# Kernel optimization log

Measured on AMD Instinct MI355X. Metric: run time of the kernel, lower is better.

Reference implementation:

```python
"""Hybrid autoregressive decoder trunk (4 post-norm DeepNorm layers), one inference step for two request groups sharing all weights.

Even layers: one combined input projection feeding three parallel head groups
  A  RWKV-7 time mixing (12 heads x 64, generalized delta rule with data-dependent decay),
  B  dilated sliding-window softmax attention (3 groups x 4 heads x 64, (window,dilation) = (128,1),(512,4),(2048,16),
     keys gathered by stride, groups merged by their softmax denominators),
  M  cross-attention into 256 memory tokens (4 heads x 128);
odd layers: combined projection feeding
  C  multi-scale retention (6 heads x 256, chunkwise recurrent form) and M.
Every branch has a SiLU gate path of its output width; gated outputs are concatenated into one output projection;
x <- LayerNorm(alpha * x + out).

Inputs: x_prompt (BATCH,SEQ,D), x_sample (DEC_BATCH,DEC_SEQ,D),
  state_rwkv (L_EVEN,DEC_BATCH,12,64,64), state_rwkv_shift (L_EVEN,DEC_BATCH,2432),
  cache_dwa_g{0,1,2} (L_EVEN,DEC_BATCH,min(W_g,PAST_LEN),2,4,64)  [k/v of the last rows, oldest first],
  state_ret (L_ODD,DEC_BATCH,6,256,256), cache_mem_kv (DEPTH,DEC_BATCH,256,2,4,128), mem_prompt (BATCH,256,D), weights.
Output tuple:
  y_prompt (BATCH,SEQ,D), y_sample (DEC_BATCH,DEC_SEQ,D),
  new_rwkv_prompt (L_EVEN,BATCH,12,64,64), new_rwkv_sample (L_EVEN,DEC_BATCH,12,64,64),
  new_shift_prompt (L_EVEN,BATCH,2432), new_shift_sample (L_EVEN,DEC_BATCH,2432),
  new_dwa_g{g}_prompt (L_EVEN,BATCH,min(W_g,SEQ),2,4,64), new_dwa_g{g}_sample (L_EVEN,DEC_BATCH,DEC_SEQ,2,4,64) for g=0,1,2,
  new_ret_prompt (L_ODD,BATCH,6,256,256), new_ret_sample (L_ODD,DEC_BATCH,6,256,256),
  new_mem_kv_prompt (DEPTH,BATCH,256,2,4,128).
"""
import jax, jax.numpy as jnp
from jax import lax
import numpy as np

D_MODEL = 2048
BATCH = 2
SEQ = 4096
DEPTH = 4
DEC_BATCH = 8
DEC_SEQ = 4
PAST_LEN = 16384

F32 = jnp.float32
L_EVEN = (DEPTH + 1) // 2
L_ODD = DEPTH // 2
ALPHA = (2 * DEPTH) ** 0.25
BETA = (8 * DEPTH) ** -0.25
LN_EPS = 1e-5
A_HEADS = 12
A_HEAD_DIM = 64
A_WIDTH = A_HEADS * A_HEAD_DIM
A_LORA_W = 64
A_LORA_A = 64
A_SHIFT_W = 3 * A_WIDTH + A_LORA_W + A_LORA_A
A_GN_EPS = 64e-5
B_CONFIGS = ((128, 1), (512, 4), (2048, 16))
B_GROUPS = 3
B_HEADS_PER_GROUP = 4
B_HEAD_DIM = 64
B_WIDTH = B_GROUPS * B_HEADS_PER_GROUP * B_HEAD_DIM
B_OUT = B_HEADS_PER_GROUP * B_HEAD_DIM
C_HEADS = 6
C_HEAD_DIM = 256
C_WIDTH = C_HEADS * C_HEAD_DIM
C_CHUNK = 128
C_ROT_BASE = 10000.0
C_NORM_EPS = 1e-6
M_TOKENS = 256
M_HEADS = 4
M_HEAD_DIM = 128
M_WIDTH = M_HEADS * M_HEAD_DIM
EVEN_IN = A_SHIFT_W + A_WIDTH + 3 * B_WIDTH + B_OUT + 2 * M_WIDTH
EVEN_OUT = A_WIDTH + B_OUT + M_WIDTH
ODD_IN = 4 * C_WIDTH + 2 * M_WIDTH
ODD_OUT = C_WIDTH + M_WIDTH


def _split(h, sizes):
    return jnp.split(h, np.cumsum(sizes)[:-1].tolist(), axis=-1)


def layer_norm(x, g, b):
    xf = x.astype(F32)
    mu = jnp.mean(xf, -1, keepdims=True)
    var = jnp.mean(jnp.square(xf - mu), -1, keepdims=True)
    return (xf - mu) * lax.rsqrt(var + LN_EPS) * g + b


def _softmax_with_lse(s, mask):
    s = jnp.where(mask, s, -jnp.inf)
    m = jnp.max(s, -1, keepdims=True)
    e = jnp.exp(s - m)
    l = jnp.sum(e, -1, keepdims=True)
    return e / l, (m + jnp.log(l))[..., 0]


def rwkv7_mix(hs, s0, w0, w_up, a0, a_up, k_k, k_a, r_k, lnx_g, lnx_b):
    bn, t, _ = hs.shape
    r, k, v, hw, ha = _split(hs, (A_WIDTH, A_WIDTH, A_WIDTH, A_LORA_W, A_LORA_A))
    w_log = -jax.nn.softplus(-(w0 + jnp.tanh(hw) @ w_up).astype(F32)) - 0.5
    decay = jnp.exp(-jnp.exp(w_log))
    a = jax.nn.sigmoid(a0 + ha @ a_up)
    heads = lambda z: z.reshape(bn, t, A_HEADS, A_HEAD_DIM).astype(F32)
    kk = heads(k * k_k)
    kk = kk * lax.rsqrt(jnp.maximum(jnp.sum(kk * kk, -1, keepdims=True), 1e-24))
    k = k * (1.0 + (a - 1.0) * k_a)
    r_h, k_h, v_h, a_h, d_h = heads(r), heads(k), heads(v), heads(a), heads(decay)

    def step(S, inp):
        r_t, d_t, k_t, v_t, kk_t, a_t = inp
        sa = jnp.einsum('bhij,bhj->bhi', S, -kk_t)
        S = S * d_t[:, :, None, :] + sa[..., None] * (kk_t * a_t)[:, :, None, :] + v_t[..., None] * k_t[:, :, None, :]
        return S, jnp.einsum('bhij,bhj->bhi', S, r_t)

    xs = tuple(jnp.swapaxes(z, 0, 1) for z in (r_h, d_h, k_h, v_h, kk, a_h))
    s_new, y = lax.scan(step, s0.astype(F32), xs)
    y = jnp.swapaxes(y, 0, 1)
    mu = jnp.mean(y, -1, keepdims=True)
    var = jnp.mean(jnp.square(y - mu), -1, keepdims=True)
    y = ((y - mu) * lax.rsqrt(var + A_GN_EPS)).reshape(bn, t, A_WIDTH) * lnx_g + lnx_b
    bonus = jnp.sum(r_h * k_h * r_k, -1, keepdims=True) * v_h
    return y + bonus.reshape(bn, t, A_WIDTH), s_new


def dilated_window_prompt(q, k, v, window, dilation):
    bn, s_len, nh, dh = q.shape
    blk = window // dilation
    unit = blk * dilation
    s_pad = -(-s_len // unit) * unit
    n_blk = s_pad // unit

    def fold(z):
        z = jnp.pad(z, ((0, 0), (0, s_pad - s_len), (0, 0), (0, 0)))
        return z.reshape(bn, n_blk, blk, dilation, nh, dh)

    qb, kb, vb = fold(q), fold(k), fold(v)
    prev = lambda z: jnp.concatenate([jnp.zeros_like(z[:, :1]), z[:, :-1]], axis=1)
    kw = jnp.concatenate([prev(kb), kb], axis=2)
    vw = jnp.concatenate([prev(vb), vb], axis=2)
    s = jnp.einsum('bnirhd,bnjrhd->bnrhij', qb, kw).astype(F32) * dh ** -0.5
    i = jnp.arange(blk)[:, None]
    j = jnp.arange(2 * blk)[None, :]
    band = (j >= i) & (j <= i + blk)
    has_prev = (jnp.arange(n_blk) > 0)[:, None, None] | (j >= blk)[None]
    mask = (band[None] & has_prev)[None, :, None, None]
    p, lse = _softmax_with_lse(s, mask)
    o = jnp.einsum('bnrhij,bnjrhd->bnirhd', p.astype(vw.dtype), vw)
    o = o.reshape(bn, s_pad, nh, dh)[:, :s_len]
    lse = jnp.transpose(lse, (0, 1, 4, 2, 3)).reshape(bn, s_pad, nh)[:, :s_len]
    return o, lse


def dilated_window_decode(q, k, v, buf, window, dilation):
    L = buf.shape[1]
    t = q.shape[1]
    dh = q.shape[-1]
    keys = jnp.concatenate([buf[:, :, 0], k.astype(buf.dtype)], axis=1)
    vals = jnp.concatenate([buf[:, :, 1], v.astype(buf.dtype)], axis=1)
    n_keys = window // dilation + 1
    idx = L + jnp.arange(t)[:, None] - dilation * jnp.arange(n_keys)[None, :]
    valid = idx >= 0
    idx = jnp.maximum(idx, 0)
    kg, vg = keys[:, idx], vals[:, idx]
    s = jnp.einsum('nthd,ntjhd->nthj', q, kg).astype(F32) * dh ** -0.5
    p, lse = _softmax_with_lse(s, valid[None, :, None, :])
    o = jnp.einsum('nthj,ntjhd->nthd', p.astype(vg.dtype), vg)
    return o, lse


def combine_by_denominator(outs, lses):
    wts = jax.nn.softmax(jnp.stack(lses, 0), axis=0)
    return jnp.sum(wts[..., None] * jnp.stack(outs, 0).astype(F32), axis=0)


def memory_attention(q, mkv):
    s = jnp.einsum('bthd,bmhd->bhtm', q, mkv[:, :, 0]).astype(F32) * M_HEAD_DIM ** -0.5
    p = jax.nn.softmax(s, axis=-1)
    return jnp.einsum('bhtm,bmhd->bthd', p.astype(mkv.dtype), mkv[:, :, 1])


def retention_rotate(z, pos):
    angle = 1.0 / (C_ROT_BASE ** jnp.linspace(0.0, 1.0, C_HEAD_DIM // 2, dtype=F32))
    ph = pos[:, None] * jnp.repeat(angle, 2)[None]
    sin, cos = jnp.sin(ph)[None, :, None], jnp.cos(ph)[None, :, None]
    rot = jnp.stack([-z[..., 1::2], z[..., 0::2]], axis=-1).reshape(z.shape)
    return z.astype(F32) * cos + rot.astype(F32) * sin


def retention_chunked(q, k, v, r0):
    bn, t, nh, dk = q.shape
    chunk = C_CHUNK if t % C_CHUNK == 0 else t
    n = t // chunk
    lg = jnp.log(1.0 - 2.0 ** (-5.0 - jnp.arange(nh, dtype=F32)))
    idx = jnp.arange(chunk, dtype=F32)
    diff = idx[:, None] - idx[None, :]
    dmat = jnp.where(diff >= 0, jnp.exp(lg[:, None, None] * jnp.maximum(diff, 0.0)), 0.0)
    xi = jnp.exp(lg[None, :] * (idx[:, None] + 1.0))
    zeta = jnp.exp(lg[None, :] * (chunk - 1.0 - idx[:, None]))
    g_chunk = jnp.exp(lg * chunk)
    to_chunks = lambda z: jnp.moveaxis(z.astype(F32).reshape(bn, n, chunk, nh, z.shape[-1]), 1, 0)

    def step(R, inp):
        qc, kc, vc = inp
        sc = jnp.einsum('bihd,bjhd->bhij', qc, kc) * dmat[None]
        o = jnp.einsum('bhij,bjhe->bihe', sc, vc) + jnp.einsum('bihd,bhde->bihe', qc, R) * xi[None, :, :, None]
        R = R * g_chunk[None, :, None, None] + jnp.einsum('bjhd,bjhe->bhde', kc * zeta[None, :, :, None], vc)
        return R, o

    r_new, o = lax.scan(step, r0.astype(F32), (to_chunks(q), to_chunks(k), to_chunks(v)))
    return jnp.moveaxis(o, 0, 1).reshape(bn, t, nh, v.shape[-1]), r_new


def even_layer(x, mkv, dwa_bufs, s0, shift0, w_in, w_out, ln_g, ln_b, mu, w0, w_up, a0, a_up, k_k, k_a, r_k, lnx_g, lnx_b):
    bn, t, _ = x.shape
    h = x @ w_in
    h_sh, gate_a, q_b, k_b, v_b, gate_b, q_m, gate_m = _split(
        h, (A_SHIFT_W, A_WIDTH, B_WIDTH, B_WIDTH, B_WIDTH, B_OUT, M_WIDTH, M_WIDTH))
    prev = jnp.concatenate([shift0[:, None].astype(h_sh.dtype), h_sh[:, :-1]], axis=1)
    y_a, s_new = rwkv7_mix(h_sh + (prev - h_sh) * mu, s0, w0, w_up, a0, a_up, k_k, k_a, r_k, lnx_g, lnx_b)
    grp = lambda z: z.reshape(bn, t, B_GROUPS, B_HEADS_PER_GROUP, B_HEAD_DIM)
    q_b, k_b, v_b = grp(q_b), grp(k_b), grp(v_b)
    outs, lses, rows = [], [], []
    for g, (win, dil) in enumerate(B_CONFIGS):
        qg, kg, vg = q_b[:, :, g], k_b[:, :, g], v_b[:, :, g]
        if dwa_bufs is None:
            o, lse = dilated_window_prompt(qg, kg, vg, win, dil)
            keep = min(win, t)
            rows.append(jnp.stack([kg[:, t - keep:], vg[:, t - keep:]], axis=2))
        else:
            o, lse = dilated_window_decode(qg, kg, vg, dwa_bufs[g], win, dil)
            rows.append(jnp.stack([kg, vg], axis=2))
        outs.append(o)
        lses.append(lse)
    y_b = combine_by_denominator(outs, lses).reshape(bn, t, B_OUT)
    y_m = memory_attention(q_m.reshape(bn, t, M_HEADS, M_HEAD_DIM), mkv).reshape(bn, t, M_WIDTH)
    u = jnp.concatenate([y_a * jax.nn.silu(gate_a), y_b * jax.nn.silu(gate_b), y_m * jax.nn.silu(gate_m)], axis=-1).astype(x.dtype)
    x = layer_norm(ALPHA * x + u @ w_out, ln_g, ln_b)
    return x, s_new, h_sh[:, -1], rows


def odd_layer(x, mkv, r0, pos0, w_in, w_out, ln_g, ln_b):
    bn, t, _ = x.shape
    h = x @ w_in
    q, k, v, g, q_m, g_m = _split(h, (C_WIDTH, C_WIDTH, C_WIDTH, C_WIDTH, M_WIDTH, M_WIDTH))
    heads = lambda z: z.reshape(bn, t, C_HEADS, C_HEAD_DIM)
    pos = jnp.arange(t, dtype=F32) + pos0
    q = retention_rotate(heads(q), pos)
    k = retention_rotate(heads(k), pos) * C_HEAD_DIM ** -0.5
    y, r_new = retention_chunked(q, k, heads(v), r0)
    y = y * lax.rsqrt(jnp.mean(y * y, -1, keepdims=True) + C_NORM_EPS)
    y_m = memory_attention(q_m.reshape(bn, t, M_HEADS, M_HEAD_DIM), mkv).reshape(bn, t, M_WIDTH)
    u = jnp.concatenate([y.reshape(bn, t, C_WIDTH) * jax.nn.silu(g), y_m * jax.nn.silu(g_m)], axis=-1).astype(x.dtype)
    x = layer_norm(ALPHA * x + u @ w_out, ln_g, ln_b)
    return x, r_new


def setup_inputs(seed: int = 0) -> dict:
    key = jax.random.key(seed)
    ks = iter(jax.random.split(key, 40))

    def nrm(shape, scale=1.0):
        return jax.random.normal(next(ks), shape, F32) * scale

    d = D_MODEL
    rows = [min(w, PAST_LEN) for w, _ in B_CONFIGS]
    return {
        'x_prompt': nrm((BATCH, SEQ, d)),
        'x_sample': nrm((DEC_BATCH, DEC_SEQ, d)),
        'state_rwkv': nrm((L_EVEN, DEC_BATCH, A_HEADS, A_HEAD_DIM, A_HEAD_DIM), 0.5),
        'state_rwkv_shift': nrm((L_EVEN, DEC_BATCH, A_SHIFT_W)),
        'cache_dwa_g0': nrm((L_EVEN, DEC_BATCH, rows[0], 2, B_HEADS_PER_GROUP, B_HEAD_DIM)),
        'cache_dwa_g1': nrm((L_EVEN, DEC_BATCH, rows[1], 2, B_HEADS_PER_GROUP, B_HEAD_DIM)),
        'cache_dwa_g2': nrm((L_EVEN, DEC_BATCH, rows[2], 2, B_HEADS_PER_GROUP, B_HEAD_DIM)),
        'state_ret': nrm((L_ODD, DEC_BATCH, C_HEADS, C_HEAD_DIM, C_HEAD_DIM), 0.5),
        'cache_mem_kv': nrm((DEPTH, DEC_BATCH, M_TOKENS, 2, M_HEADS, M_HEAD_DIM)),
        'mem_prompt': nrm((BATCH, M_TOKENS, d)),
        'w_in_even': nrm((L_EVEN, d, EVEN_IN), d ** -0.5),
        'w_out_even': nrm((L_EVEN, EVEN_OUT, d), BETA * EVEN_OUT ** -0.5),
        'w_in_odd': nrm((L_ODD, d, ODD_IN), d ** -0.5),
        'w_out_odd': nrm((L_ODD, ODD_OUT, d), BETA * ODD_OUT ** -0.5),
        'w_mem_kv': nrm((DEPTH, d, 2 * M_WIDTH), d ** -0.5),
        'ln_g': 1.0 + nrm((DEPTH, d), 0.02),
        'ln_b': nrm((DEPTH, d), 0.02),
        'rwkv_mu': jax.random.uniform(next(ks), (L_EVEN, A_SHIFT_W), F32),
        'rwkv_w0': jnp.linspace(-6.0, -1.0, A_WIDTH, dtype=F32)[None] + nrm((L_EVEN, A_WIDTH), 0.1),
        'rwkv_w_up': nrm((L_EVEN, A_LORA_W, A_WIDTH), 0.1),
        'rwkv_a0': nrm((L_EVEN, A_WIDTH), 0.1),
        'rwkv_a_up': nrm((L_EVEN, A_LORA_A, A_WIDTH), A_LORA_A ** -0.5),
        'rwkv_k_k': 0.85 + nrm((L_EVEN, A_WIDTH), 0.02),
        'rwkv_k_a': 1.0 + nrm((L_EVEN, A_WIDTH), 0.02),
        'rwkv_r_k': nrm((L_EVEN, A_HEADS, A_HEAD_DIM), 0.1),
        'rwkv_lnx_g': 1.0 + nrm((L_EVEN, A_WIDTH), 0.02),
        'rwkv_lnx_b': nrm((L_EVEN, A_WIDTH), 0.02),
    }


def reference(x_prompt, x_sample, state_rwkv, state_rwkv_shift, cache_dwa_g0, cache_dwa_g1, cache_dwa_g2, state_ret, cache_mem_kv, mem_prompt, w_in_even, w_out_even, w_in_odd, w_out_odd, w_mem_kv, ln_g, ln_b, rwkv_mu, rwkv_w0, rwkv_w_up, rwkv_a0, rwkv_a_up, rwkv_k_k, rwkv_k_a, rwkv_r_k, rwkv_lnx_g, rwkv_lnx_b):
    xp, xs = x_prompt, x_sample
    bp = xp.shape[0]
    dwa_cache = (cache_dwa_g0, cache_dwa_g1, cache_dwa_g2)
    rwkv_p, rwkv_s, shift_p, shift_s, ret_p, ret_s, mem_p = [], [], [], [], [], [], []
    dwa_p = [[] for _ in B_CONFIGS]
    dwa_s = [[] for _ in B_CONFIGS]
    for l in range(DEPTH):
        mkv_p = (mem_prompt @ w_mem_kv[l]).reshape(bp, M_TOKENS, 2, M_HEADS, M_HEAD_DIM)
        mem_p.append(mkv_p)
        mkv_s = cache_mem_kv[l]
        if l % 2 == 0:
            e = l // 2
            prm = (w_in_even[e], w_out_even[e], ln_g[l], ln_b[l], rwkv_mu[e], rwkv_w0[e], rwkv_w_up[e], rwkv_a0[e],
                   rwkv_a_up[e], rwkv_k_k[e], rwkv_k_a[e], rwkv_r_k[e], rwkv_lnx_g[e], rwkv_lnx_b[e])
            s0 = jnp.zeros((bp, A_HEADS, A_HEAD_DIM, A_HEAD_DIM), F32)
            sh0 = jnp.zeros((bp, A_SHIFT_W), xp.dtype)
            xp, st, sh, rows = even_layer(xp, mkv_p, None, s0, sh0, *prm)
            rwkv_p.append(st)
            shift_p.append(sh)
            for g in range(B_GROUPS):
                dwa_p[g].append(rows[g])
            bufs = tuple(c[e] for c in dwa_cache)
            xs, st, sh, rows = even_layer(xs, mkv_s, bufs, state_rwkv[e], state_rwkv_shift[e], *prm)
            rwkv_s.append(st)
            shift_s.append(sh)
            for g in range(B_GROUPS):
                dwa_s[g].append(rows[g])
        else:
            o = l // 2
            prm = (w_in_odd[o], w_out_odd[o], ln_g[l], ln_b[l])
            r0 = jnp.zeros((bp, C_HEADS, C_HEAD_DIM, C_HEAD_DIM), F32)
            xp, st = odd_layer(xp, mkv_p, r0, 0, *prm)
            ret_p.append(st)
            xs, st = odd_layer(xs, mkv_s, state_ret[o], PAST_LEN, *prm)
            ret_s.append(st)
    y_prompt, y_sample = xp, xs
    new_rwkv_prompt, new_rwkv_sample = jnp.stack(rwkv_p), jnp.stack(rwkv_s)
    new_shift_prompt, new_shift_sample = jnp.stack(shift_p), jnp.stack(shift_s)
    new_dwa_g0_prompt, new_dwa_g0_sample = jnp.stack(dwa_p[0]), jnp.stack(dwa_s[0])
    new_dwa_g1_prompt, new_dwa_g1_sample = jnp.stack(dwa_p[1]), jnp.stack(dwa_s[1])
    new_dwa_g2_prompt, new_dwa_g2_sample = jnp.stack(dwa_p[2]), jnp.stack(dwa_s[2])
    new_ret_prompt, new_ret_sample = jnp.stack(ret_p), jnp.stack(ret_s)
    new_mem_kv_prompt = jnp.stack(mem_p)
    return (y_prompt, y_sample, new_rwkv_prompt, new_rwkv_sample, new_shift_prompt, new_shift_sample, new_dwa_g0_prompt, new_dwa_g0_sample, new_dwa_g1_prompt, new_dwa_g1_sample, new_dwa_g2_prompt, new_dwa_g2_sample, new_ret_prompt, new_ret_sample, new_mem_kv_prompt)
```

## Files before the change

### kernel.hip

```cpp
#include <hip/hip_runtime.h>
#include <hip/hip_cooperative_groups.h>
#include <cstdio>
#include <cstdint>
namespace cg = cooperative_groups;
#ifndef DIS
#define DIS 0
#endif
#ifndef REPE
#define REPE 1
#endif
#ifndef REPD
#define REPD 1
#endif
#ifndef REPM
#define REPM 1
#endif
#ifndef REPC
#define REPC 1
#endif
#ifndef REPS
#define REPS 1
#endif
#ifndef REP9
#define REP9 1
#endif
#ifndef REP3
#define REP3 1
#endif
#ifndef REP8
#define REP8 1
#endif
#ifndef REP1
#define REP1 1
#endif
#ifndef DUP
#define DUP 0
#endif
#ifndef USE_CG
#define USE_CG 0
#endif
#ifndef ONE_LAUNCH
#define ONE_LAUNCH 1
#endif
namespace pg8 {
#define PG8_LAS __attribute__((address_space(3)))
typedef unsigned short bf16_t;
typedef short bf16x8 __attribute__((ext_vector_type(8)));
typedef float f32x4 __attribute__((ext_vector_type(4)));
typedef unsigned u32x4 __attribute__((ext_vector_type(4)));
constexpr int BM = 256, BK = 64, HALF = 128, HTB = HALF * BK * 2  , STAGE_BYTES = 8 * HTB, NXCD = 8, WGM = 8;

__host__ __device__ __forceinline__ int lds_byte(int r, int c) { const int st = (r >> 4) * 2 + (c >> 5), rr = r & 15, cc = c & 31, ob = rr * 64 + cc * 2; return st * 1024 + (ob ^ (((ob >> 9) & 1) << 5)); }
__host__ __device__ __forceinline__ void stage_rc(int b, int& R, int& C) { const int st = b / 1024, sb = b % 1024, swz = sb ^ (((sb >> 9) & 1) << 5); R = (st >> 1) * 16 + swz / 64; C = (st & 1) * 32 + (swz % 64) / 2; }
__host__ __device__ __forceinline__ int perm32(int rho) { const int n = rho >> 4, i = rho & 15; return 8 * (i >> 2) + 4 * n + (i & 3); }

struct Unit { int pm, pn; };
struct Gemm { const bf16_t* A; const bf16_t* Bt; int M, N, K; };

struct StaticOrder {
    int nM, nN, nwg, G, c, skip_from, skip_n, ex_n, ex_pm0, ex_pn;
    __host__ __device__ void init(int M, int N, int G_, int c_, int sf = 1 << 30, int sn = 0) { nM = M / BM; nN = N / BM; nwg = nM * nN; G = G_; c = c_; skip_from = sf; skip_n = sn; ex_n = 0; ex_pm0 = 0; ex_pn = 0; }
    __host__ __device__ bool next(int i, Unit& u) const {
        const long L = (long)i * G + c; if (L >= nwg + ex_n) return false;
        if (L >= nwg) { u.pm = ex_pm0 + (int)(L - nwg); u.pn = ex_pn; return true; }
        int wgid = (int)L; { const int q = nwg / NXCD, r = nwg % NXCD, xcd = wgid % NXCD, off = wgid / NXCD; wgid = (xcd < r ? xcd * (q + 1) : r * (q + 1) + (xcd - r) * q) + off; }
        const int nig = WGM * nN, gid = wgid / nig, fm = gid * WGM, gsz = (nM - fm) < WGM ? (nM - fm) : WGM;
        u.pm = fm + ((wgid % nig) % gsz); u.pn = (wgid % nig) / gsz; if (u.pn >= skip_from) u.pn += skip_n; return true;
    }
    __device__ __forceinline__ void a_ready(const Unit&) const {}
    __device__ __forceinline__ void done(const Unit&) const {}
};

__device__ __forceinline__ unsigned cvt_pk_bf16(float lo, float hi) { unsigned r; asm volatile("v_cvt_pk_bf16_f32 %0, %1, %2" : "=v"(r) : "v"(lo), "v"(hi)); return r; }
typedef float f32x2 __attribute__((ext_vector_type(2)));
__device__ __forceinline__ f32x2 gelu_pk(f32x2 v) {
    const f32x2 av = __builtin_elementwise_abs(v), d = av * 0.2316418882f + 1.0f;
    f32x2 t; t.x = __builtin_amdgcn_rcpf(d.x); t.y = __builtin_amdgcn_rcpf(d.y);
    f32x2 q = t * 0.5307027145f + (-0.7265760135f); q = q * t + 0.7107068705f; q = q * t + (-0.142248368f); q = q * t + 0.127414796f; q = q * t;
    const f32x2 s = (v * v) * (-0.72134752044f);
    f32x2 e; e.x = __builtin_amdgcn_exp2f(s.x); e.y = __builtin_amdgcn_exp2f(s.y);
    const f32x2 m = v * (q * e), r = v - m;
    f32x2 o; o.x = v.x < 0.f ? m.x : r.x; o.y = v.y < 0.f ? m.y : r.y; return o;
}

template <int ACT  > struct EpiBf16 {
    static constexpr bool PERM = true, AFTER_DRAIN = false; static_assert(ACT == 0 || ACT == 1, "EpiBf16: ACT is 0 (none) or 1 (gelu_pk)");
    bf16_t* O; int ldc; const float* bias; int split_cols; size_t split_stride; float scale0;
    __device__ __forceinline__ void operator()(const f32x4 (&acc)[2][2][4][2], const Unit& u, int wr, int wc, int fr, int fq) const {
        const int row0 = u.pm * BM + wr * 64 + fr; int colt = u.pn * BM; bf16_t* base = O;
        float sc = 1.f; if (split_cols) { const int t = colt / split_cols; base += (size_t)t * split_stride; colt -= t * split_cols; if (t == 0) sc = scale0; }
        const int col0 = colt + wc * 32 + 8 * fq, bcol0 = u.pn * BM + wc * 32 + 8 * fq;
        f32x4 bv[2][2];
#pragma unroll
        for (int bj = 0; bj < 2; ++bj)
#pragma unroll
            for (int n = 0; n < 2; ++n) bv[bj][n] = bias ? *(const f32x4*)(bias + bcol0 + bj * HALF + 4 * n) : (f32x4){0.f, 0.f, 0.f, 0.f};
#pragma unroll
        for (int ai = 0; ai < 2; ++ai)
#pragma unroll
            for (int m = 0; m < 4; ++m) { bf16_t* rowp = base + (size_t)(row0 + ai * HALF + m * 16) * ldc + col0;
#pragma unroll
                for (int bj = 0; bj < 2; ++bj) { f32x4 v0 = acc[ai][bj][m][0] + bv[bj][0], v1 = acc[ai][bj][m][1] + bv[bj][1];
                    if (ACT == 1) { f32x2 a = gelu_pk((f32x2){v0[0], v0[1]}), b = gelu_pk((f32x2){v0[2], v0[3]}), c = gelu_pk((f32x2){v1[0], v1[1]}), d = gelu_pk((f32x2){v1[2], v1[3]});
                        v0 = (f32x4){a.x, a.y, b.x, b.y}; v1 = (f32x4){c.x, c.y, d.x, d.y}; }
                    v0 = v0 * sc; v1 = v1 * sc; u32x4 w; w.x = cvt_pk_bf16(v0[0], v0[1]); w.y = cvt_pk_bf16(v0[2], v0[3]); w.z = cvt_pk_bf16(v1[0], v1[1]); w.w = cvt_pk_bf16(v1[2], v1[3]);
                    *(u32x4*)(rowp + bj * HALF) = w; } }
    }
};
struct EpiF32Split {
    static constexpr bool PERM = false, AFTER_DRAIN = false;
    float* C; int ldc; int split_cols; size_t split_stride; bf16_t* MB;
    __device__ __forceinline__ void operator()(const f32x4 (&acc)[2][2][4][2], const Unit& u, int wr, int wc, int fr, int fq) const {
        typedef unsigned u32x2v __attribute__((ext_vector_type(2)));
        int colt = u.pn * BM; float* base = C; bf16_t* mb = MB;
        if (split_cols) { const int t = colt / split_cols; base += (size_t)t * split_stride; mb += (size_t)t * split_stride; colt -= t * split_cols; }
        const int row0 = u.pm * BM + wr * 64 + fr, col0 = colt + wc * 32 + 4 * fq;
#pragma unroll
        for (int ai = 0; ai < 2; ++ai)
#pragma unroll
            for (int m = 0; m < 4; ++m) { float* rowp = base + (size_t)(row0 + ai * HALF + m * 16) * ldc + col0; bf16_t* rowb = mb + (size_t)(row0 + ai * HALF + m * 16) * ldc + col0;
#pragma unroll
                for (int bj = 0; bj < 2; ++bj)
#pragma unroll
                    for (int n = 0; n < 2; ++n) { const f32x4 v = acc[ai][bj][m][n]; *(f32x4*)(rowp + bj * HALF + n * 16) = v;
                        u32x2v w; w.x = cvt_pk_bf16(v[0], v[1]); w.y = cvt_pk_bf16(v[2], v[3]); *(u32x2v*)(rowb + bj * HALF + n * 16) = w; } }
    }
};
struct EpiBf16NP {
    static constexpr bool PERM = true, AFTER_DRAIN = false;
    bf16_t* O; int ldc; const float* TAB; int rot_cols, kcol0;
    __device__ __forceinline__ void operator()(const f32x4 (&acc)[2][2][4][2], const Unit& u, int wr, int wc, int fr, int fq) const {
        const int row0 = u.pm * BM + wr * 64 + fr, col0 = u.pn * BM + wc * 32 + 8 * fq;
        const bool rot = u.pn * BM < rot_cols; const float scl = (u.pn * BM >= kcol0) ? 0.0625f : 1.0f;
#pragma unroll
        for (int ai = 0; ai < 2; ++ai)
#pragma unroll
            for (int m = 0; m < 4; ++m) { const int row = row0 + ai * HALF + m * 16; bf16_t* rowp = O + (size_t)row * ldc + col0;
                const int p = row < 8192 ? (row & 4095) : (row < 8224 ? 4096 + ((row - 8192) & 3) : 0);
                const float* tb = TAB + ((size_t)p * 128 + ((col0 & 255) >> 1)) * 2;
#pragma unroll
                for (int bj = 0; bj < 2; ++bj) { f32x4 v0 = acc[ai][bj][m][0], v1 = acc[ai][bj][m][1];
                    if (rot) { const f32x4 c0 = *(const f32x4*)(tb + bj * HALF), c1 = *(const f32x4*)(tb + bj * HALF + 4);
                        v0 = (f32x4){(v0[0] * c0[0] - v0[1] * c0[1]) * scl, (v0[1] * c0[0] + v0[0] * c0[1]) * scl, (v0[2] * c0[2] - v0[3] * c0[3]) * scl, (v0[3] * c0[2] + v0[2] * c0[3]) * scl};
                        v1 = (f32x4){(v1[0] * c1[0] - v1[1] * c1[1]) * scl, (v1[1] * c1[0] + v1[0] * c1[1]) * scl, (v1[2] * c1[2] - v1[3] * c1[3]) * scl, (v1[3] * c1[2] + v1[2] * c1[3]) * scl}; }
                    u32x4 w; w.x = cvt_pk_bf16(v0[0], v0[1]); w.y = cvt_pk_bf16(v0[2], v0[3]); w.z = cvt_pk_bf16(v1[0], v1[1]); w.w = cvt_pk_bf16(v1[2], v1[3]);
                    *(u32x4*)(rowp + bj * HALF) = w; } }
    }
};
struct EpiResid {
    static constexpr bool PERM = false, AFTER_DRAIN = false;
    const float* __restrict__ X; float* __restrict__ Z; int ldc; float alpha;
    __device__ __forceinline__ void operator()(const f32x4 (&acc)[2][2][4][2], const Unit& u, int wr, int wc, int fr, int fq) const {
        const int row0 = u.pm * BM + wr * 64 + fr, col0 = u.pn * BM + wc * 32 + 4 * fq;
#pragma unroll
        for (int ai = 0; ai < 2; ++ai)
#pragma unroll
            for (int mp = 0; mp < 2; ++mp) { f32x4 xv[2][2][2];
#pragma unroll
                for (int mm = 0; mm < 2; ++mm) { const float* rowp = X + (size_t)(row0 + ai * HALF + (2 * mp + mm) * 16) * ldc + col0;
#pragma unroll
                    for (int bj = 0; bj < 2; ++bj)
#pragma unroll
                        for (int n = 0; n < 2; ++n) xv[mm][bj][n] = *(const f32x4*)(rowp + bj * HALF + n * 16); }
#pragma unroll
                for (int mm = 0; mm < 2; ++mm) { float* rowz = Z + (size_t)(row0 + ai * HALF + (2 * mp + mm) * 16) * ldc + col0;
#pragma unroll
                    for (int bj = 0; bj < 2; ++bj)
#pragma unroll
                        for (int n = 0; n < 2; ++n) *(f32x4*)(rowz + bj * HALF + n * 16) = xv[mm][bj][n] * alpha + acc[ai][bj][2 * mp + mm][n]; } }
    }
};
template <class Epi, class Sched, bool ALIGN_EPI = false, bool SP2 = false>
__device__ __forceinline__ void gemm_phase(PG8_LAS unsigned char* lds, const Gemm g, const Sched& S, const Epi& E) {
    int tid_ = threadIdx.x; asm volatile("" : "+v"(tid_));
    const int tid = tid_, wid = __builtin_amdgcn_readfirstlane(tid >> 6), lane = tid & 63, wr = wid >> 2, wc = wid & 3, fr = lane & 15, fq = lane >> 4;
    const int K = g.K, nt = K / BK;
    unsigned voffA[2], voffB[2];
#pragma unroll
    for (int i = 0; i < 2; ++i) { int R, C; stage_rc(tid * 16 + i * 8192, R, C); const int Rb = Epi::PERM ? ((R & ~31) + perm32(R & 31)) : R;
        voffA[i] = (unsigned)(R * K + C) * 2u; voffB[i] = (unsigned)(Rb * K + C) * 2u; }
    const size_t kstep = (size_t)(BK * 2);
    const size_t hstep = (size_t)HALF * K * 2;
    const size_t tstep = 2 * hstep;
    const unsigned ldsw = (unsigned)wid * 1024u;
    const int aoff = lds_byte(wr * 64 + fr, fq * 8), boff = lds_byte(wc * 32 + fr, fq * 8);
#define PG8_SA(b, h) (((b) * 2 + (h)) * HTB)
#define PG8_SB(b, h) ((4 + (b) * 2 + (h)) * HTB)
#define PG8_STAGE(bufoff, gbase, voff) do { _Pragma("unroll") for (int _i = 0; _i < 2; ++_i) \
        __builtin_amdgcn_global_load_lds((const unsigned*)((const char*)(gbase) + (voff)[_i]), (PG8_LAS unsigned*)(lds + (bufoff) + ldsw + _i * 8192), 16, 0, 0); } while (0)
#define PG8_LDA(dst, b, h) do { _Pragma("unroll") for (int m = 0; m < 4; ++m) _Pragma("unroll") for (int k = 0; k < 2; ++k) dst[m][k] = *(const PG8_LAS bf16x8*)(lds + PG8_SA(b, h) + aoff + m * 2048 + k * 1024); } while (0)
#define PG8_LDB(dst, b, h) do { _Pragma("unroll") for (int n = 0; n < 2; ++n) _Pragma("unroll") for (int k = 0; k < 2; ++k) dst[n][k] = *(const PG8_LAS bf16x8*)(lds + PG8_SB(b, h) + boff + n * 2048 + k * 1024); } while (0)
#define PG8_MMA(ai, bj, At, Bt) do { __builtin_amdgcn_s_setprio(1); _Pragma("unroll") for (int m = 0; m < 4; ++m) _Pragma("unroll") for (int n = 0; n < 2; ++n) _Pragma("unroll") for (int k = 0; k < 2; ++k) \
        acc[ai][bj][m][n] = __builtin_amdgcn_mfma_f32_16x16x32_bf16(Bt[n][k], At[m][k], acc[ai][bj][m][n], 0, 0, 0); __builtin_amdgcn_s_setprio(0); } while (0)
#define PG8_WAIT_V(n) asm volatile("s_waitcnt vmcnt(" #n ")" ::: "memory")
#define PG8_WAIT_L(n) asm volatile("s_waitcnt lgkmcnt(" #n ")" ::: "memory")
#define PG8_BAR __builtin_amdgcn_s_barrier()
#define PG8_SCHED __builtin_amdgcn_sched_barrier(0)
    Unit cur, nxt; int ui = 0;
    if (!S.next(0, cur)) return;
    f32x4 acc[2][2][4][2];
#pragma unroll
    for (int a = 0; a < 2; ++a)
#pragma unroll
        for (int b = 0; b < 2; ++b)
#pragma unroll
            for (int m = 0; m < 4; ++m)
#pragma unroll
                for (int n = 0; n < 2; ++n) acc[a][b][m][n] = (f32x4){0.f, 0.f, 0.f, 0.f};
    bf16x8 At[4][2], B0[2][2], B1[2][2];
    const char* cA = (const char*)g.A + (size_t)cur.pm * tstep; const char* cB = (const char*)g.Bt + (size_t)cur.pn * tstep;
    S.a_ready(cur);
    if constexpr (SP2) {
        PG8_STAGE(PG8_SB(0, 0), cB, voffB); PG8_STAGE(PG8_SB(0, 1), cB + hstep, voffB); PG8_STAGE(PG8_SA(0, 0), cA, voffA); PG8_STAGE(PG8_SA(0, 1), cA + hstep, voffA);
        if (wr == 1) PG8_BAR;
        PG8_WAIT_V(2); PG8_BAR;
        PG8_STAGE(PG8_SB(1, 0), cB + kstep, voffB); PG8_STAGE(PG8_SA(1, 0), cA + kstep, voffA); PG8_STAGE(PG8_SB(1, 1), cB + hstep + kstep, voffB);
        PG8_WAIT_V(6); PG8_BAR;
    } else {
        PG8_STAGE(PG8_SB(0, 0), cB, voffB); PG8_STAGE(PG8_SA(0, 0), cA, voffA); PG8_STAGE(PG8_SB(0, 1), cB + hstep, voffB); PG8_STAGE(PG8_SA(0, 1), cA + hstep, voffA);
        if (wr == 1) PG8_BAR;
        PG8_WAIT_V(4); PG8_BAR;
        PG8_STAGE(PG8_SB(1, 0), cB + kstep, voffB); PG8_STAGE(PG8_SA(1, 0), cA + kstep, voffA); PG8_STAGE(PG8_SB(1, 1), cB + hstep + kstep, voffB);
        PG8_WAIT_V(6); PG8_BAR;
    }
    for (;;) {
        const bool has_next = S.next(ui + 1, nxt);
        const char* nA = has_next ? (const char*)g.A + (size_t)nxt.pm * tstep : cA; const char* nB = has_next ? (const char*)g.Bt + (size_t)nxt.pn * tstep : cB;
        for (int t = 0; t < nt; t += 2) {
            const bool last = (t == nt - 2);
            const char* a1 = cA + (size_t)(t + 1) * kstep;
            const char* a2 = last ? nA : cA + (size_t)(t + 2) * kstep; const char* b2 = last ? nB : cB + (size_t)(t + 2) * kstep;
            const char* a3 = a2 + kstep; const char* b3 = b2 + kstep;
            if (last && has_next) S.a_ready(nxt);
            if constexpr (SP2) {
            PG8_LDB(B0, 0, 0); PG8_LDB(B1, 0, 1); PG8_SCHED; PG8_LDA(At, 0, 0); PG8_STAGE(PG8_SA(1, 1), a1 + hstep, voffA);
            PG8_WAIT_V(8); PG8_WAIT_L(0); PG8_BAR; PG8_MMA(0, 0, At, B0); PG8_MMA(0, 1, At, B1); PG8_BAR; PG8_SCHED;
            PG8_LDA(At, 0, 1); PG8_STAGE(PG8_SB(0, 0), b2, voffB); PG8_STAGE(PG8_SB(0, 1), b2 + hstep, voffB); PG8_STAGE(PG8_SA(0, 0), a2, voffA);
            PG8_WAIT_V(8); PG8_WAIT_L(0); PG8_BAR; PG8_MMA(1, 0, At, B0); PG8_MMA(1, 1, At, B1); PG8_BAR; PG8_SCHED;
            PG8_LDB(B0, 1, 0); PG8_LDB(B1, 1, 1); PG8_SCHED; PG8_LDA(At, 1, 0); PG8_STAGE(PG8_SA(0, 1), a2 + hstep, voffA);
            PG8_WAIT_V(8); PG8_WAIT_L(0); PG8_BAR; PG8_MMA(0, 0, At, B0); PG8_MMA(0, 1, At, B1); PG8_BAR; PG8_SCHED;
            PG8_LDA(At, 1, 1); PG8_STAGE(PG8_SB(1, 0), b3, voffB); PG8_STAGE(PG8_SB(1, 1), b3 + hstep, voffB); PG8_STAGE(PG8_SA(1, 0), a3, voffA);
            PG8_WAIT_V(8); PG8_WAIT_L(0); PG8_BAR; PG8_MMA(1, 0, At, B0); PG8_MMA(1, 1, At, B1); PG8_BAR; PG8_SCHED;
            } else {
            PG8_LDB(B0, 0, 0); PG8_SCHED; PG8_LDA(At, 0, 0); PG8_STAGE(PG8_SA(1, 1), a1 + hstep, voffA);
            PG8_WAIT_L(8); PG8_BAR; PG8_WAIT_L(0); PG8_MMA(0, 0, At, B0); PG8_BAR; PG8_SCHED;
            PG8_LDB(B1, 0, 1); PG8_STAGE(PG8_SB(0, 0), b2, voffB);
            PG8_BAR; PG8_WAIT_L(0); PG8_MMA(0, 1, At, B1); PG8_BAR;
            PG8_LDA(At, 0, 1); PG8_STAGE(PG8_SA(0, 0), a2, voffA);
            PG8_BAR; PG8_WAIT_L(0); PG8_MMA(1, 0, At, B0); PG8_BAR; PG8_SCHED;
            PG8_STAGE(PG8_SB(0, 1), b2 + hstep, voffB);
            PG8_WAIT_V(6); PG8_BAR; PG8_MMA(1, 1, At, B1); PG8_BAR;
            PG8_LDB(B0, 1, 0); PG8_SCHED; PG8_LDA(At, 1, 0); PG8_STAGE(PG8_SA(0, 1), a2 + hstep, voffA);
            PG8_WAIT_L(8); PG8_BAR; PG8_WAIT_L(0); PG8_MMA(0, 0, At, B0); PG8_BAR; PG8_SCHED;
            PG8_LDB(B1, 1, 1); PG8_STAGE(PG8_SB(1, 0), b3, voffB);
            PG8_BAR; PG8_WAIT_L(0); PG8_MMA(0, 1, At, B1); PG8_BAR;
            PG8_LDA(At, 1, 1); PG8_STAGE(PG8_SA(1, 0), a3, voffA);
            PG8_BAR; PG8_WAIT_L(0); PG8_MMA(1, 0, At, B0); PG8_BAR; PG8_SCHED;
            PG8_STAGE(PG8_SB(1, 1), b3 + hstep, voffB);
            PG8_WAIT_V(6); PG8_BAR; PG8_MMA(1, 1, At, B1); PG8_BAR;
            }
        }
        if constexpr (ALIGN_EPI) { if (wr == 0) PG8_BAR; }
        if constexpr (!Epi::AFTER_DRAIN) { for (int rpe_ = 0; rpe_ < REPE; ++rpe_) { E(acc, cur, wr, wc, fr, fq); asm volatile("" ::: "memory"); } S.done(cur); }
        if (!has_next) break;
#pragma unroll
        for (int a = 0; a < 2; ++a)
#pragma unroll
            for (int b = 0; b < 2; ++b)
#pragma unroll
                for (int m = 0; m < 4; ++m)
#pragma unroll
                    for (int n = 0; n < 2; ++n) acc[a][b][m][n] = (f32x4){0.f, 0.f, 0.f, 0.f};
        cur = nxt; cA = nA; cB = nB; ++ui;
        if constexpr (ALIGN_EPI) { if (wr == 1) PG8_BAR; }
    }
    PG8_WAIT_V(0);
    if constexpr (!ALIGN_EPI) { if (wr == 0) PG8_BAR; }
    PG8_BAR;
    if constexpr (Epi::AFTER_DRAIN) { E.fused(acc, cur, wr, wc, fr, fq, lds, wid, lane); S.done(cur); }
#undef PG8_SA
#undef PG8_SB
#undef PG8_STAGE
#undef PG8_LDA
#undef PG8_LDB
#undef PG8_MMA
#undef PG8_WAIT_V
#undef PG8_WAIT_L
#undef PG8_BAR
#undef PG8_SCHED
}
}
constexpr int DM = 2048, SEQ = 4096, TP = 8192, TS = 32, TT = TP + TS, MPAD = 8448;
constexpr int EVEN_IN = 6784, EVEN_INP = 6912, ODD_IN = 7168, LDH = 7168;
constexpr int EVEN_OUT = 1536, ODD_OUT = 2048;
constexpr float ALPHA = 1.6817928305074292f;
constexpr float LN_EPS = 1e-5f;
constexpr int EC_R = 0, EC_K = 768, EC_V = 1536, EC_HW = 2304, EC_HA = 2368, EC_GA = 2432, EC_QB = 3200, EC_KB = 3968, EC_VB = 4736, EC_GB = 5504, EC_QM = 5760, EC_GM = 6272;
constexpr int OC_Q = 0, OC_K = 1536, OC_V = 3072, OC_G = 4608, OC_QM = 6144, OC_GM = 6656;
constexpr size_t O_YP = 0, O_YS = 16777216, O_RWKV_P = O_YS + 65536, O_RWKV_S = O_RWKV_P + 196608, O_SH_P = O_RWKV_S + 786432, O_SH_S = O_SH_P + 9728,
    O_G0P = O_SH_S + 38912, O_G0S = O_G0P + 262144, O_G1P = O_G0S + 32768, O_G1S = O_G1P + 1048576, O_G2P = O_G1S + 32768, O_G2S = O_G2P + 4194304,
    O_RET_P = O_G2S + 32768, O_RET_S = O_RET_P + 1572864, O_MEM = O_RET_S + 6291456, O_END = O_MEM + 2097152;
constexpr size_t MiB = 1u << 20;
constexpr size_t WS_CTL = 0, WS_WTIN = 1 * MiB, WS_WTOUT = 29 * MiB, WS_WTMEM = 37 * MiB, WS_MEMB = 53 * MiB, WS_TAB = 55 * MiB, WS_XB = 60 * MiB, WS_XZ = 93 * MiB,
    WS_HB = 159 * MiB, WS_U = 275 * MiB, WS_YA = 308 * MiB, WS_PREP = 333 * MiB, WS_OG = 478 * MiB, WS_LSE = 478 * MiB + 49 * MiB / 2, WS_MKVB = 503 * MiB, WS_VT = 507 * MiB, WS_WTOUT2 = 509 * MiB, WS_END = 517 * MiB;
constexpr int LDS_BYTES = 147456;

#define LAS __attribute__((address_space(3)))
typedef unsigned short bf16;
typedef float f32x4 __attribute__((ext_vector_type(4)));
typedef short bf16x8 __attribute__((ext_vector_type(8)));
typedef unsigned u32x4 __attribute__((ext_vector_type(4)));
typedef unsigned u32x2 __attribute__((ext_vector_type(2)));

__device__ const double ANG[128] = {
1.0, 0.9300449458481392, 0.8649836012976682, 0.8044736266284181, 0.7481966305138833, 0.6958564947100448, 0.6471778159406796, 0.6019044567806663, 0.5597981979123284, 0.5206374846632574, 0.48421626123015066, 0.45034288645458387, 0.41883912544574814, 0.3895392117442728, 0.362288975092429, 0.336945030221216, 0.31337402238589046, 0.29145192568009903, 0.2710633904364836, 0.2521011362799124, 0.23446538763970548, 0.21806334875063282, 0.20280871538024622, 0.18862122071335174, 0.17542621300415914, 0.1631542627737973, 0.15174079748634942, 0.14112576178114528, 0.13125330147352265, 0.12207146966133185, 0.11353195339077617, 0.10558981944335787, 0.09820327790631257, 0.09133346228248625, 0.08494422498263796, 0.07900194712408967, 0.07347536163492155, 0.06833538873292307, 0.06355498291362295, 0.059108990642279875, 0.05497401800103736, 0.05112830759482943, 0.04755162406834012, 0.04422514763163046, 0.04113137503418572, 0.03825402746632876, 0.03557796490339495, 0.03308910644196496, 0.030774356208980617, 0.02862153445389273, 0.026619313461261302, 0.024757157946593413, 0.023025269621793302, 0.02141453563853956, 0.019916480638308563, 0.018523222156741202, 0.017227429147699425, 0.01602228340877477, 0.014901443705277463, 0.013859012403933875, 0.01288950444072537, 0.01198781845958378, 0.011149209970080915, 0.01036926638287344, 0.009643883791544459, 0.008969245378672715, 0.008341801332506338, 0.007758250168566794, 0.007215521357901014, 0.006710759170575141, 0.006241307649397462, 0.00580469663480544, 0.005398628767382501, 0.005020967399614466, 0.004669725353279709, 0.0043430544633167095, 0.0040392358531509045, 0.003756670890311596, 0.0034938727747491297, 0.0032494587155918425, 0.0030221426551783792, 0.002810728502080728, 0.002614103837511492, 0.002431234061999789, 0.002261156951536743, 0.002102977594546134, 0.0019558636830395095, 0.0018190411331788228, 0.0016917900122028363, 0.0015734407502856099, 0.0014633706173946357, 0.0013610004466105522, 0.001265791586667203, 0.001177243067676929, 0.001094888965127687, 0.0010182959482819048, 0.0009470610000772239, 0.0008808092965317064, 0.0008191922344953685, 0.0007618855973704613, 0.0007085878491488872, 0.0006590185477903263, 0.0006129168695925734, 0.0005700402367896359, 0.0005301630411562774, 0.000493075456902875, 0.00045858233661428085, 0.00042650218442334204, 0.0003966662010161199, 0.00036891739544382435, 0.0003431097590679882, 0.0003191074972923552, 0.00029678431503900375, 0.0002760227522090274, 0.00025671356563109924, 0.00023875515424585844, 0.00022205302450155334, 0.00020651929314796272, 0.00019207222481239299, 0.0001786358019245737, 0.00016613932472747905, 0.0001545170392694147, 0.0001437077914199376, 0.00013365470508911156, 0.00012430488295695166, 0.00011560912813835741, 0.00010752168531898921, 0.0001};
__device__ const float LG2G[6] = {-0.04580368961312479f, -0.02272007650008353f, -0.011315313227834146f, -0.005646563141142063f, -0.0028205190623786626f, -0.0014095702546713536f};

__device__ __forceinline__ float bf2f(unsigned b) { return __uint_as_float(b << 16); }
typedef __bf16 bf16x2_t __attribute__((ext_vector_type(2)));
typedef float f32x2_t __attribute__((ext_vector_type(2)));
__device__ __forceinline__ unsigned f2bf(float f) { return (unsigned)__builtin_bit_cast(unsigned short, (__bf16)f); }
__device__ __forceinline__ unsigned pk2(float lo, float hi) { const f32x2_t v = {lo, hi}; return __builtin_bit_cast(unsigned, __builtin_convertvector(v, bf16x2_t)); }
__device__ __forceinline__ void unpk4(u32x2 w, float (&x)[4]) { x[0] = __uint_as_float(w.x << 16); x[1] = __uint_as_float(w.x & 0xffff0000u); x[2] = __uint_as_float(w.y << 16); x[3] = __uint_as_float(w.y & 0xffff0000u); }
__device__ __forceinline__ void unpk8(u32x4 w, float (&x)[8]) {
    x[0] = __uint_as_float(w.x << 16); x[1] = __uint_as_float(w.x & 0xffff0000u); x[2] = __uint_as_float(w.y << 16); x[3] = __uint_as_float(w.y & 0xffff0000u);
    x[4] = __uint_as_float(w.z << 16); x[5] = __uint_as_float(w.z & 0xffff0000u); x[6] = __uint_as_float(w.w << 16); x[7] = __uint_as_float(w.w & 0xffff0000u); }
template <int CTRL> __device__ __forceinline__ float dppf(float x) { return __builtin_bit_cast(float, __builtin_amdgcn_update_dpp(0, __builtin_bit_cast(int, x), CTRL, 0xF, 0xF, true)); }
__device__ __forceinline__ float red16(float x) { x += dppf<0xB1>(x); x += dppf<0x4E>(x); x += dppf<0x141>(x); x += dppf<0x140>(x); return x; }
__device__ __forceinline__ float wave_sum(float x) { x = red16(x); x += __shfl_xor(x, 16); x += __shfl_xor(x, 32); return x; }
__device__ __forceinline__ float sigmoidf_(float x) { return 1.0f / (1.0f + __expf(-x)); }
__device__ __forceinline__ float siluf_(float x) { return x / (1.0f + __expf(-x)); }
#define LDS_WAIT() asm volatile("s_waitcnt lgkmcnt(0)" ::: "memory")

struct Args { const float* in[27]; float* out; unsigned char* ws; int ph_lo, ph_hi; };
typedef const __attribute__((address_space(4))) Args* ArgsP;
struct Ctx {
    ArgsP ap;
    LAS unsigned char* lds;
    int tid, lane, wave, bid, G;
};
#define C_IN(k) (c.ap->in[k])
#define C_OUT (c.ap->out)
#define C_WTIN_L(l_) (((l_) & 1) ? (bf16*)(c.ap->out + O_YP) : (bf16*)(c.ap->ws + WS_WTIN))
#define C_WTOUT_L(l_) ((bf16*)(c.ap->ws + (((l_) & 1) ? WS_WTOUT2 : WS_WTOUT)))
#define C_WTMEM ((bf16*)(c.ap->ws + WS_WTMEM))
#define C_MEMB ((bf16*)(c.ap->ws + WS_MEMB))
#define C_XB ((bf16*)(c.ap->ws + WS_XB))
#define C_HB ((bf16*)(c.ap->ws + WS_HB))
#define C_U ((bf16*)(c.ap->ws + WS_U))
#define C_TAB ((float*)(c.ap->ws + WS_TAB))
#define C_XZ ((float*)(c.ap->ws + WS_XZ))
#define C_YA ((float*)(c.ap->ws + WS_YA))
#define C_PREP ((float*)(c.ap->ws + WS_PREP))
#define C_CHK ((unsigned char*)(c.ap->ws + WS_PREP))
#define C_PREPS ((float*)(c.ap->ws + WS_PREP + 120 * MiB))
#define C_BONUS ((float*)(c.ap->ws + WS_PREP + 125 * MiB))
#define C_WUT ((bf16*)(c.ap->ws + WS_PREP + 126 * MiB))
#define C_AUT ((bf16*)(c.ap->ws + WS_PREP + 126 * MiB) + 2 * 768 * 64)
constexpr int CHK_BYTES = 40960, CK_A = 0, CK_RQ = 9216, CK_GT = 13824, CK_YVT = 31232;
#define C_YR ((float*)(c.ap->ws + WS_PREP))
#define C_Z ((float*)(c.ap->ws + WS_HB))
#define C_OG ((float*)(c.ap->ws + WS_OG))
#define C_LSE ((float*)(c.ap->ws + WS_LSE))
#define C_MKVB ((bf16*)(c.ap->ws + WS_MKVB))
#define C_VT ((bf16*)(c.ap->ws + WS_VT))

__device__ __forceinline__ void transpose_item(const float* W, int K, int N, bf16* WT, int row_off, LAS float* scr, int item, int lane) {
    const int nblk = N / 32, kb = item / nblk, nb = item % nblk, k0 = 64 * kb, n0 = 32 * nb;
    f32x4 wv[8];
#pragma unroll
    for (int i = 0; i < 8; ++i) { const int kk = 8 * i + (lane >> 3), c4 = 4 * (lane & 7); wv[i] = *(const f32x4*)(W + (size_t)(k0 + kk) * N + n0 + c4); }
#pragma unroll
    for (int i = 0; i < 8; ++i) { const int kk = 8 * i + (lane >> 3), c4 = 4 * (lane & 7); const f32x4 w4 = wv[i];
        scr[kk * 33 + c4] = w4.x; scr[kk * 33 + c4 + 1] = w4.y; scr[kk * 33 + c4 + 2] = w4.z; scr[kk * 33 + c4 + 3] = w4.w; }
    LDS_WAIT(); asm volatile("" ::: "memory");
    const int c = lane & 7;
#pragma unroll
    for (int j = 0; j < 4; ++j) { const int n = (lane >> 3) + 8 * j; const LAS float* s = scr + (8 * c) * 33 + n;
        u32x4 o; o.x = pk2(s[0 * 33], s[1 * 33]); o.y = pk2(s[2 * 33], s[3 * 33]); o.z = pk2(s[4 * 33], s[5 * 33]); o.w = pk2(s[6 * 33], s[7 * 33]);
        *(u32x4*)(WT + (size_t)(row_off + n0 + n) * K + k0 + 8 * c) = o; }
    LDS_WAIT(); asm volatile("" ::: "memory");
}
__device__ __forceinline__ void transpose_matrix(const Ctx& c, const float* W, int K, int N, bf16* WT, int row_off) {
    LAS float* scr = (LAS float*)(c.lds + c.wave * 16384);
    const int gw = c.bid * 8 + c.wave, NGW = c.G * 8, nitems = (K / 64) * (N / 32);
    for (int it = gw; it < nitems; it += NGW) transpose_item(W, K, N, WT, row_off, scr, it, c.lane);
}
__device__ __forceinline__ void convert_layer_weights(const Ctx& c, int l) {
    if ((l & 1) == 0) { const int e = l >> 1;
        transpose_matrix(c, C_IN(10) + (size_t)e * DM * EVEN_IN, DM, EVEN_IN, C_WTIN_L(l), 0);
        transpose_matrix(c, C_IN(11) + (size_t)e * EVEN_OUT * DM, EVEN_OUT, DM, C_WTOUT_L(l), 0);
        const int n16 = (EVEN_INP - EVEN_IN) * DM * 2 / 16; u32x4* p = (u32x4*)(C_WTIN_L(l) + (size_t)EVEN_IN * DM);
        for (int i = c.bid * 512 + c.tid; i < n16; i += c.G * 512) p[i] = (u32x4){0u, 0u, 0u, 0u};
    } else { const int o = l >> 1;
        transpose_matrix(c, C_IN(12) + (size_t)o * DM * ODD_IN, DM, ODD_IN, C_WTIN_L(l), 0);
        transpose_matrix(c, C_IN(13) + (size_t)o * ODD_OUT * DM, ODD_OUT, DM, C_WTOUT_L(l), 0);
    }
}

__device__ __forceinline__ void phase_prologue(const Ctx& c) {
    for (int l = 0; l < 4; ++l) transpose_matrix(c, C_IN(14) + (size_t)l * DM * 1024, DM, 1024, C_WTMEM, l * 1024);
    convert_layer_weights(c, 0);
    const int gt = c.bid * 512 + c.tid, NT = c.G * 512;
    for (int i = gt; i < 2 * 768 * 64; i += NT) { const int e = i / (768 * 64), rem = i % (768 * 64), col = rem >> 6, k = rem & 63;
        C_WUT[i] = (bf16)f2bf(C_IN(19)[((size_t)e * 64 + k) * 768 + col]); C_AUT[i] = (bf16)f2bf(C_IN(21)[((size_t)e * 64 + k) * 768 + col]); }
    for (int i = gt; i < 512 * DM / 4; i += NT) { const f32x4 v = ((const f32x4*)C_IN(9))[i]; ((u32x2*)C_MEMB)[i] = (u32x2){pk2(v.x, v.y), pk2(v.z, v.w)}; }
    for (int i0 = gt; i0 < MPAD * DM / 4; i0 += 8 * NT) {
        f32x4 v[8];
#pragma unroll
        for (int k = 0; k < 8; ++k) { const int i = i0 + k * NT, row = i / (DM / 4); v[k] = (f32x4){0.f, 0.f, 0.f, 0.f};
            if (i < MPAD * DM / 4) { if (row < TP) v[k] = ((const f32x4*)C_IN(0))[i]; else if (row < TT) v[k] = ((const f32x4*)C_IN(1))[i - TP * (DM / 4)]; } }
#pragma unroll
        for (int k = 0; k < 8; ++k) { const int i = i0 + k * NT; if (i < MPAD * DM / 4) ((u32x2*)C_XB)[i] = (u32x2){pk2(v[k].x, v[k].y), pk2(v[k].z, v[k].w)}; }
    }
    for (int i = gt; i < 4100 * 128; i += NT) {
        const int p = i >> 7, ci = i & 127; const double pos = (double)(p < 4096 ? p : 16384 + (p - 4096));
        double ph = pos * ANG[ci];
        const double k = __builtin_rint(ph * 0.15915494309189535); ph = __builtin_fma(-k, 6.283185307179586, ph); ph = __builtin_fma(-k, 2.4492935982947064e-16, ph);
        const double q = __builtin_rint(ph * 0.6366197723675814); const double y = __builtin_fma(-q, 1.5707963267948966, ph) - q * 6.123233995736766e-17;
        const double y2 = y * y;
        const double sn = y * (1.0 + y2 * (-1.0 / 6 + y2 * (1.0 / 120 + y2 * (-1.0 / 5040 + y2 * (1.0 / 362880 + y2 * (-1.0 / 39916800 + y2 * (1.0 / 6227020800.0)))))));
        const double cs = 1.0 + y2 * (-0.5 + y2 * (1.0 / 24 + y2 * (-1.0 / 720 + y2 * (1.0 / 40320 + y2 * (-1.0 / 3628800 + y2 * (1.0 / 479001600.0 + y2 * (-1.0 / 87178291200.0)))))));
        const int qi = ((int)q) & 3; double co, si;
        if (qi == 0) { co = cs; si = sn; } else if (qi == 1) { co = -sn; si = cs; } else if (qi == 2) { co = -cs; si = -sn; } else { co = sn; si = -cs; }
        C_TAB[2 * i] = (float)co; C_TAB[2 * i + 1] = (float)si;
    }
}

__device__ __forceinline__ void rwkv_prep_item(const Ctx& c, int it, int e) {
    LAS float* lw = (LAS float*)c.lds;
    LAS float* la = lw + 16 * 64;
    const float* mu = C_IN(17) + e * 2432; const float* shift = C_IN(3) + (size_t)e * 8 * 2432;
    const int R0 = it * 16;
    for (int i = c.tid; i < 16 * 128; i += 512) {
        const int tk = i >> 7, cc = i & 127, R = R0 + tk; float val = 0.f;
        if (R < TT) { const int col = EC_HW + cc; const float hcur = bf2f(C_HB[(size_t)R * LDH + col]);
            float hprev;
            if (R < TP) hprev = ((R & (SEQ - 1)) == 0) ? 0.f : bf2f(C_HB[(size_t)(R - 1) * LDH + col]);
            else { const int n = (R - TP) >> 2, t = (R - TP) & 3; hprev = (t == 0) ? shift[n * 2432 + col] : bf2f(C_HB[(size_t)(R - 1) * LDH + col]); }
            const float hs = hcur + (hprev - hcur) * mu[col];
            val = (cc < 64) ? tanhf(hs) : hs; }
        if (cc < 64) lw[tk * 64 + cc] = val; else la[tk * 64 + (cc - 64)] = val;
    }
    __syncthreads();
    const int tl = c.tid & 255, tg = c.tid >> 8;
    const float* w_up = C_IN(19) + (size_t)e * 64 * 768; const float* a_up = C_IN(21) + (size_t)e * 64 * 768;
    const float* w0 = C_IN(18) + e * 768; const float* a0 = C_IN(20) + e * 768; const float* k_k = C_IN(22) + e * 768; const float* k_a = C_IN(23) + e * 768;
#pragma unroll 1
    for (int m = 0; m < 3; ++m) {
        const int col = tl + 256 * m, h = col >> 6, ci = col & 63;
        float xw[8], xa[8];
#pragma unroll
        for (int t = 0; t < 8; ++t) { xw[t] = 0.f; xa[t] = 0.f; }
#pragma unroll 4
        for (int kk = 0; kk < 64; ++kk) { const float wu = w_up[kk * 768 + col], au = a_up[kk * 768 + col];
#pragma unroll
            for (int t = 0; t < 8; ++t) { xw[t] += lw[(tg * 8 + t) * 64 + kk] * wu; xa[t] += la[(tg * 8 + t) * 64 + kk] * au; } }
        const float w0c = w0[col], a0c = a0[col], kkc = k_k[col], kac = k_a[col], mur = mu[EC_R + col], muk = mu[EC_K + col], muv = mu[EC_V + col];
#pragma unroll
        for (int t = 0; t < 8; ++t) {
            const int R = R0 + tg * 8 + t;
            if (R >= TT || R < TP) continue;
            const bf16* hc = C_HB + (size_t)R * LDH; float pr, pk, pv;
            const float cr = bf2f(hc[EC_R + col]), ck = bf2f(hc[EC_K + col]), cv = bf2f(hc[EC_V + col]);
            bool has_prev_row; int n = 0;
            if (R < TP) has_prev_row = (R & (SEQ - 1)) != 0; else { n = (R - TP) >> 2; has_prev_row = ((R - TP) & 3) != 0; }
            if (has_prev_row) { const bf16* hp = hc - LDH; pr = bf2f(hp[EC_R + col]); pk = bf2f(hp[EC_K + col]); pv = bf2f(hp[EC_V + col]); }
            else if (R < TP) { pr = 0.f; pk = 0.f; pv = 0.f; }
            else { const float* sp = shift + n * 2432; pr = sp[EC_R + col]; pk = sp[EC_K + col]; pv = sp[EC_V + col]; }
            const float r = cr + (pr - cr) * mur, k = ck + (pk - ck) * muk, v = cv + (pv - cv) * muv;
            const float decay = __expf(-0.6065306597126334f * sigmoidf_(w0c + xw[t]));
            const float a = sigmoidf_(a0c + xa[t]);
            float kk = k * kkc; const float ss = wave_sum(kk * kk); kk *= rsqrtf(fmaxf(ss, 1e-24f));
            const float k2 = k * (1.0f + (a - 1.0f) * kac);
            float* dst = C_PREPS + ((size_t)(R - TP) * 12 + h) * 384 + ci;
            dst[0] = r; dst[64] = decay; dst[128] = k2; dst[192] = v; dst[256] = -kk; dst[320] = kk * a;
        }
    }
    __syncthreads();
}

__device__ __forceinline__ void dil_attn_item(const Ctx& c, int R, int hh, int e) {
    const int lane = c.lane, kg = lane >> 4, dl = lane & 15;
    float m = -1e30f, l = 0.f, acc[4] = {0.f, 0.f, 0.f, 0.f};
    const bool is_p = R < TP; const int t = is_p ? (R & (SEQ - 1)) : ((R - TP) & 3); const int n = is_p ? 0 : ((R - TP) >> 2);
    const size_t rowbase = is_p ? (size_t)(R - t) : (size_t)(TP + n * 4);
#pragma unroll
    for (int g = 0; g < 3; ++g) {
        const int dil = (g == 0) ? 1 : (g == 1 ? 4 : 16), W = 128 * dil;
        float q[4]; { const u32x2 w = *(const u32x2*)(C_HB + (size_t)R * LDH + EC_QB + g * 256 + hh * 64 + 4 * dl); unpk4(w, q); }
#pragma unroll
        for (int i = 0; i < 4; ++i) q[i] *= 0.125f;
        const float* cache = ((g == 0) ? C_IN(4) : (g == 1 ? C_IN(5) : C_IN(6))) + ((size_t)(e * 8 + n) * W) * 512;
#pragma unroll 1
        for (int j0 = 0; j0 < 129; j0 += 4) {
            const int j = j0 + kg; bool valid = j < 129; float kf[4] = {0.f, 0.f, 0.f, 0.f}, vf[4] = {0.f, 0.f, 0.f, 0.f};
            if (is_p) { const int pos = t - dil * j; valid = valid && pos >= 0;
                if (valid) { const bf16* kp = C_HB + (rowbase + pos) * LDH + g * 256 + hh * 64 + 4 * dl; unpk4(*(const u32x2*)(kp + EC_KB), kf); unpk4(*(const u32x2*)(kp + EC_VB), vf); } }
            else if (valid) { const int idx = W + t - dil * j;
                if (idx >= W) { const bf16* kp = C_HB + (rowbase + (idx - W)) * LDH + g * 256 + hh * 64 + 4 * dl; unpk4(*(const u32x2*)(kp + EC_KB), kf); unpk4(*(const u32x2*)(kp + EC_VB), vf); }
                else { const float* kp = cache + (size_t)idx * 512 + hh * 64 + 4 * dl; const f32x4 k4 = *(const f32x4*)kp, v4 = *(const f32x4*)(kp + 256);
                    kf[0] = k4.x; kf[1] = k4.y; kf[2] = k4.z; kf[3] = k4.w; vf[0] = v4.x; vf[1] = v4.y; vf[2] = v4.z; vf[3] = v4.w; } }
            float s = q[0] * kf[0] + q[1] * kf[1] + q[2] * kf[2] + q[3] * kf[3];
            s = red16(s);
            if (valid) { const float mn = fmaxf(m, s), sc = __expf(m - mn), p = __expf(s - mn);
                l = l * sc + p;
#pragma unroll
                for (int i = 0; i < 4; ++i) acc[i] = acc[i] * sc + p * vf[i];
                m = mn; }
        }
    }
#pragma unroll
    for (int off = 16; off <= 32; off <<= 1) {
        const float m2 = __shfl_xor(m, off), l2 = __shfl_xor(l, off); float a2[4];
#pragma unroll
        for (int i = 0; i < 4; ++i) a2[i] = __shfl_xor(acc[i], off);
        const float mn = fmaxf(m, m2), s1 = __expf(m - mn), s2 = __expf(m2 - mn);
        l = l * s1 + l2 * s2;
#pragma unroll
        for (int i = 0; i < 4; ++i) acc[i] = acc[i] * s1 + a2[i] * s2;
        m = mn;
    }
    if (kg == 0) { float gt[4]; unpk4(*(const u32x2*)(C_HB + (size_t)R * LDH + EC_GB + hh * 64 + 4 * dl), gt);
        const float inv = 1.0f / l; float o[4];
#pragma unroll
        for (int i = 0; i < 4; ++i) o[i] = acc[i] * inv * siluf_(gt[i]);
        *(u32x2*)(C_U + (size_t)R * EVEN_OUT + 768 + hh * 64 + 4 * dl) = (u32x2){pk2(o[0], o[1]), pk2(o[2], o[3])}; }
}

__device__ __forceinline__ void mem_attn_item(const Ctx& c, int R, int mh, int l, int qcol, int gcol, int ucol, int ldu) {
    const int lane = c.lane, kg = lane >> 5, dl = lane & 31;
    const float* mkv;
    if (R < TP) mkv = C_OUT + O_MEM + ((size_t)l * 512 + (R >> 12) * 256) * 1024; else mkv = C_IN(8) + ((size_t)l * 8 + ((R - TP) >> 2)) * 256 * 1024;
    float q[4]; unpk4(*(const u32x2*)(C_HB + (size_t)R * LDH + qcol + mh * 128 + 4 * dl), q);
#pragma unroll
    for (int i = 0; i < 4; ++i) q[i] *= 0.08838834764831845f;
    float m = -1e30f, lsum = 0.f, acc[4] = {0.f, 0.f, 0.f, 0.f};
#pragma unroll 8
    for (int j0 = 0; j0 < 256; j0 += 2) {
        const float* kp = mkv + (size_t)(j0 + kg) * 1024 + mh * 128 + 4 * dl; const f32x4 k4 = *(const f32x4*)kp, v4 = *(const f32x4*)(kp + 512);
        float s = q[0] * k4.x + q[1] * k4.y + q[2] * k4.z + q[3] * k4.w;
        s = red16(s); s += __shfl_xor(s, 16);
        const float mn = fmaxf(m, s), sc = __expf(m - mn), p = __expf(s - mn);
        lsum = lsum * sc + p; acc[0] = acc[0] * sc + p * v4.x; acc[1] = acc[1] * sc + p * v4.y; acc[2] = acc[2] * sc + p * v4.z; acc[3] = acc[3] * sc + p * v4.w; m = mn;
    }
    { const float m2 = __shfl_xor(m, 32), l2 = __shfl_xor(lsum, 32); float a2[4];
#pragma unroll
        for (int i = 0; i < 4; ++i) a2[i] = __shfl_xor(acc[i], 32);
        const float mn = fmaxf(m, m2), s1 = __expf(m - mn), s2 = __expf(m2 - mn);
        lsum = lsum * s1 + l2 * s2;
#pragma unroll
        for (int i = 0; i < 4; ++i) acc[i] = acc[i] * s1 + a2[i] * s2; }
    if (kg == 0) { float gt[4]; unpk4(*(const u32x2*)(C_HB + (size_t)R * LDH + gcol + mh * 128 + 4 * dl), gt);
        const float inv = 1.0f / lsum; float o[4];
#pragma unroll
        for (int i = 0; i < 4; ++i) o[i] = acc[i] * inv * siluf_(gt[i]);
        *(u32x2*)(C_U + (size_t)R * ldu + ucol + mh * 128 + 4 * dl) = (u32x2){pk2(o[0], o[1]), pk2(o[2], o[3])}; }
}


typedef float f32x16 __attribute__((ext_vector_type(16)));
__device__ __forceinline__ f32x16 mfma32(bf16x8 a, bf16x8 b, f32x16 cacc) { return __builtin_amdgcn_mfma_f32_32x32x16_bf16(a, b, cacc, 0, 0, 0); }
__device__ __forceinline__ void mem_attn_mfma_item(const Ctx& c, int item, int l, int qcol, int gcol, int ucol, int ldu) {
    const int blk = item >> 2, mh = item & 3, R0 = blk * 32, b = R0 >> 12;
    const int lane = c.lane, r = lane & 31, hh = lane >> 5;
    const bf16* Kb = C_MKVB + ((size_t)l * 512 + b * 256) * 1024 + mh * 128 + 8 * hh;
    const bf16* Vt = C_VT + ((size_t)l * 512 + mh * 128) * 512 + b * 256 + 4 * hh;
    bf16x8 Qf[8];
    { const bf16* qp = C_HB + (size_t)(R0 + r) * LDH + qcol + mh * 128 + 8 * hh;
#pragma unroll
        for (int ks = 0; ks < 8; ++ks) Qf[ks] = *(const bf16x8*)(qp + 16 * ks); }
    f32x16 O[4];
#pragma unroll
    for (int dt = 0; dt < 4; ++dt)
#pragma unroll
        for (int i = 0; i < 16; ++i) O[dt][i] = 0.f;
    float m = -1e30f, lsum = 0.f;
    const float cs = 0.08838834764831845f * 1.4426950408889634f;
#pragma unroll 1
    for (int half = 0; half < 2; ++half) {
        f32x16 S[4];
#pragma unroll
        for (int kt = 0; kt < 4; ++kt) {
#pragma unroll
            for (int i = 0; i < 16; ++i) S[kt][i] = 0.f;
            const bf16* kp = Kb + (size_t)(128 * half + 32 * kt + r) * 1024;
#pragma unroll
            for (int ks = 0; ks < 8; ++ks) S[kt] = mfma32(*(const bf16x8*)(kp + 16 * ks), Qf[ks], S[kt]);
        }
        float mx = -1e30f;
#pragma unroll
        for (int kt = 0; kt < 4; ++kt)
#pragma unroll
            for (int i = 0; i < 16; ++i) mx = fmaxf(mx, S[kt][i]);
        mx = fmaxf(mx, __shfl_xor(mx, 32));
        const float mn = fmaxf(m, mx), sc = __builtin_amdgcn_exp2f((m - mn) * cs); m = mn;
        lsum *= sc;
#pragma unroll
        for (int dt = 0; dt < 4; ++dt)
#pragma unroll
            for (int i = 0; i < 16; ++i) O[dt][i] *= sc;
        float ps = 0.f;
#pragma unroll
        for (int kt = 0; kt < 4; ++kt)
#pragma unroll
            for (int i = 0; i < 16; ++i) { const float p = __builtin_amdgcn_exp2f((S[kt][i] - mn) * cs); S[kt][i] = p; ps += p; }
        lsum += ps;
#pragma unroll
        for (int kt = 0; kt < 4; ++kt)
#pragma unroll
            for (int s2 = 0; s2 < 2; ++s2) {
                const u32x4 pw = (u32x4){pk2(S[kt][8 * s2 + 0], S[kt][8 * s2 + 1]), pk2(S[kt][8 * s2 + 2], S[kt][8 * s2 + 3]), pk2(S[kt][8 * s2 + 4], S[kt][8 * s2 + 5]), pk2(S[kt][8 * s2 + 6], S[kt][8 * s2 + 7])};
                const bf16x8 Pf = __builtin_bit_cast(bf16x8, pw);
                const int kb = 128 * half + 32 * kt + 16 * s2;
#pragma unroll
                for (int dt = 0; dt < 4; ++dt) { const bf16* vp = Vt + (size_t)(32 * dt + r) * 512 + kb;
                    const u32x2 v0 = *(const u32x2*)vp, v1 = *(const u32x2*)(vp + 8); const u32x4 vw = (u32x4){v0.x, v0.y, v1.x, v1.y};
                    O[dt] = mfma32(__builtin_bit_cast(bf16x8, vw), Pf, O[dt]); }
            }
    }
    lsum += __shfl_xor(lsum, 32); const float inv = 1.0f / lsum;
    const bf16* gp = C_HB + (size_t)(R0 + r) * LDH + gcol + mh * 128 + 4 * hh; bf16* up = C_U + (size_t)(R0 + r) * ldu + ucol + mh * 128 + 4 * hh;
#pragma unroll
    for (int dt = 0; dt < 4; ++dt)
#pragma unroll
        for (int g4 = 0; g4 < 4; ++g4) { float gt[4]; unpk4(*(const u32x2*)(gp + 32 * dt + 8 * g4), gt);
            const float o0 = O[dt][4 * g4 + 0] * inv * siluf_(gt[0]), o1 = O[dt][4 * g4 + 1] * inv * siluf_(gt[1]), o2 = O[dt][4 * g4 + 2] * inv * siluf_(gt[2]), o3 = O[dt][4 * g4 + 3] * inv * siluf_(gt[3]);
            *(u32x2*)(up + 32 * dt + 8 * g4) = (u32x2){pk2(o0, o1), pk2(o2, o3)}; }
}
__device__ __forceinline__ void mem_attn_sample_block(const Ctx& c, int item, int l, int qcol, int gcol, int ucol, int ldu);
__device__ __forceinline__ void mem_attn_all(const Ctx& c, int l, int qcol, int gcol, int ucol, int ldu) {
    constexpr int NM = (TP / 32) * 4;
    { const int x = c.bid & 7, nbx = (c.G + 7 - x) >> 3, lb = c.bid >> 3, bb = x >> 2, mh = x & 3;
        for (int r = lb * 8 + c.wave; r < 128; r += nbx * 8) mem_attn_mfma_item(c, ((bb * 128 + r) << 2) | mh, l, qcol, gcol, ucol, ldu); }
    for (int it = c.bid; it < TS * 4; it += c.G) mem_attn_sample_block(c, it, l, qcol, gcol, ucol, ldu);
}

typedef short s16x4 __attribute__((ext_vector_type(4)));
__device__ __forceinline__ f32x4 mfma16(bf16x8 a, bf16x8 b, f32x4 cacc) { return __builtin_amdgcn_mfma_f32_16x16x32_bf16(a, b, cacc, 0, 0, 0); }
__device__ __forceinline__ bf16x8 tr_frag(const LAS bf16* p, int rowstride4) {
    const s16x4 a0 = __builtin_amdgcn_ds_read_tr16_b64_v4i16((LAS s16x4*)p), a1 = __builtin_amdgcn_ds_read_tr16_b64_v4i16((LAS s16x4*)(p + rowstride4));
    return (bf16x8){a0[0], a0[1], a0[2], a0[3], a1[0], a1[1], a1[2], a1[3]};
}
__device__ __forceinline__ void dil_attn_mfma_item(const Ctx& c, int item) {
    const int bh = item / 48, rem = item % 48, b = bh >> 2, hh = bh & 3, g = rem >> 4, idx16 = rem & 15;
    const int dil = 1 << (2 * g), nub = 16 >> (2 * g), rho = idx16 / nub, ub = idx16 % nub;
    LAS bf16* Kl = (LAS bf16*)c.lds;
    LAS bf16* Vl = Kl + 384 * 72;
    const int tid = c.tid, lane = c.lane, wave = c.wave, r = lane & 31, hl = lane >> 5;
    const int ubase = ub * 256 - 128;
    const bf16* hb = C_HB + (size_t)b * SEQ * LDH + g * 256 + hh * 64;
    u32x4 kwv[6], vwv[6];
#pragma unroll
    for (int pass = 0; pass < 6; ++pass) { const int kl = pass * 64 + (tid >> 3), part = tid & 7; int up = ubase + kl; up = up < 0 ? 0 : up;
        const bf16* src = hb + (size_t)(rho + dil * up) * LDH + 8 * part;
        kwv[pass] = *(const u32x4*)(src + EC_KB); vwv[pass] = *(const u32x4*)(src + EC_VB); }
    const int u0 = ub * 256 + 32 * wave;
    bf16x8 Qf[4];
    { const bf16* qp = hb + (size_t)(rho + dil * (u0 + r)) * LDH + EC_QB + 8 * hl;
#pragma unroll
        for (int ks = 0; ks < 4; ++ks) Qf[ks] = *(const bf16x8*)(qp + 16 * ks); }
#pragma unroll
    for (int pass = 0; pass < 6; ++pass) { const int kl = pass * 64 + (tid >> 3), part = tid & 7; *(LAS u32x4*)(Kl + kl * 72 + 8 * part) = kwv[pass]; *(LAS u32x4*)(Vl + kl * 72 + 8 * part) = vwv[pass]; }
    __syncthreads();
    f32x16 S[5];
#pragma unroll
    for (int kt = 0; kt < 5; ++kt) {
#pragma unroll
        for (int i = 0; i < 16; ++i) S[kt][i] = 0.f;
        const LAS bf16* kp = Kl + (32 * wave + 32 * kt + r) * 72 + 8 * hl;
#pragma unroll
        for (int ks = 0; ks < 4; ++ks) S[kt] = mfma32(*(const LAS bf16x8*)(kp + 16 * ks), Qf[ks], S[kt]);
    }
    float mx = -1e30f;
#pragma unroll
    for (int kt = 0; kt < 5; ++kt)
#pragma unroll
        for (int i = 0; i < 16; ++i) { const int kl = 32 * kt + (i & 3) + 8 * (i >> 2) + 4 * hl;
            const bool valid = (kl >= r) && (kl - 128 <= r) && (u0 - 128 + kl >= 0);
            const float sv = valid ? S[kt][i] : -1e30f; S[kt][i] = sv; mx = fmaxf(mx, sv); }
    mx = fmaxf(mx, __shfl_xor(mx, 32));
    const float cs = 0.125f * 1.4426950408889634f;
    float lsum = 0.f;
#pragma unroll
    for (int kt = 0; kt < 5; ++kt)
#pragma unroll
        for (int i = 0; i < 16; ++i) { const float p = __builtin_amdgcn_exp2f((S[kt][i] - mx) * cs); S[kt][i] = p; lsum += p; }
    lsum += __shfl_xor(lsum, 32);
    f32x16 O[2];
#pragma unroll
    for (int dt = 0; dt < 2; ++dt)
#pragma unroll
        for (int i = 0; i < 16; ++i) O[dt][i] = 0.f;
    const LAS bf16* vbase = Vl + (32 * wave + 4 * hl + ((lane & 15) >> 2)) * 72 + 16 * ((lane >> 4) & 1) + 4 * (lane & 3);
#pragma unroll
    for (int kt = 0; kt < 5; ++kt)
#pragma unroll
        for (int s2 = 0; s2 < 2; ++s2) {
            const u32x4 pw = (u32x4){pk2(S[kt][8 * s2 + 0], S[kt][8 * s2 + 1]), pk2(S[kt][8 * s2 + 2], S[kt][8 * s2 + 3]), pk2(S[kt][8 * s2 + 4], S[kt][8 * s2 + 5]), pk2(S[kt][8 * s2 + 6], S[kt][8 * s2 + 7])};
            const bf16x8 Pf = __builtin_bit_cast(bf16x8, pw);
#pragma unroll
            for (int dt = 0; dt < 2; ++dt) { const LAS bf16* vp = vbase + (32 * kt + 16 * s2) * 72 + 32 * dt;
                const s16x4 a0 = __builtin_amdgcn_ds_read_tr16_b64_v4i16((LAS s16x4*)vp), a1 = __builtin_amdgcn_ds_read_tr16_b64_v4i16((LAS s16x4*)(vp + 8 * 72));
                const bf16x8 Af = (bf16x8){a0[0], a0[1], a0[2], a0[3], a1[0], a1[1], a1[2], a1[3]};
                O[dt] = mfma32(Af, Pf, O[dt]); }
        }
    const float inv = 1.0f / lsum; const size_t R = (size_t)b * SEQ + rho + dil * (u0 + r);
    float* og = C_OG + ((size_t)g * TT + R) * 256 + hh * 64 + 4 * hl;
#pragma unroll
    for (int dt = 0; dt < 2; ++dt)
#pragma unroll
        for (int g4 = 0; g4 < 4; ++g4) *(f32x4*)(og + 32 * dt + 8 * g4) = (f32x4){O[dt][4 * g4 + 0] * inv, O[dt][4 * g4 + 1] * inv, O[dt][4 * g4 + 2] * inv, O[dt][4 * g4 + 3] * inv};
    if (hl == 0) C_LSE[((size_t)g * TT + R) * 4 + hh] = mx * 0.125f + __logf(lsum);
    __syncthreads();
}
__device__ __forceinline__ void dil_attn_sample_item(const Ctx& c, int sr, int hh, int e) {
    const int lane = c.lane, kg = lane >> 4, dl = lane & 15, R = TP + sr, n = sr >> 2, t = sr & 3;
    float m = -1e30f, l = 0.f, acc[4] = {0.f, 0.f, 0.f, 0.f};
#pragma unroll
    for (int g = 0; g < 3; ++g) {
        const int dil = (g == 0) ? 1 : (g == 1 ? 4 : 16), W = 128 * dil, jn = t / dil;
        float q[4]; unpk4(*(const u32x2*)(C_HB + (size_t)R * LDH + EC_QB + g * 256 + hh * 64 + 4 * dl), q);
#pragma unroll
        for (int i = 0; i < 4; ++i) q[i] *= 0.125f;
        { const int j = kg; const bool valid = j <= jn; const int tt = valid ? t - dil * j : t;
            const bf16* kp = C_HB + (size_t)(TP + n * 4 + tt) * LDH + g * 256 + hh * 64 + 4 * dl; float kf[4], vf[4]; unpk4(*(const u32x2*)(kp + EC_KB), kf); unpk4(*(const u32x2*)(kp + EC_VB), vf);
            float s = red16(q[0] * kf[0] + q[1] * kf[1] + q[2] * kf[2] + q[3] * kf[3]);
            if (valid) { const float mn = fmaxf(m, s), sc = __expf(m - mn), p = __expf(s - mn); l = l * sc + p;
#pragma unroll
                for (int i = 0; i < 4; ++i) acc[i] = acc[i] * sc + p * vf[i];
                m = mn; } }
        const float* cache = ((g == 0) ? C_IN(4) : (g == 1 ? C_IN(5) : C_IN(6))) + ((size_t)(e * 8 + n) * W) * 512 + hh * 64 + 4 * dl;
#pragma unroll 11
        for (int j0 = 0; j0 < 132; j0 += 4) { const int j = j0 + kg; const bool valid = (j > jn) && (j <= 128); const int idx = valid ? W + t - dil * j : 0;
            const float* kp = cache + (size_t)idx * 512; const f32x4 k4 = *(const f32x4*)kp, v4 = *(const f32x4*)(kp + 256);
            const float s = red16(q[0] * k4.x + q[1] * k4.y + q[2] * k4.z + q[3] * k4.w);
            if (valid) { const float mn = fmaxf(m, s), sc = __expf(m - mn), p = __expf(s - mn); l = l * sc + p;
                acc[0] = acc[0] * sc + p * v4.x; acc[1] = acc[1] * sc + p * v4.y; acc[2] = acc[2] * sc + p * v4.z; acc[3] = acc[3] * sc + p * v4.w; m = mn; } }
    }
#pragma unroll
    for (int off = 16; off <= 32; off <<= 1) {
        const float m2 = __shfl_xor(m, off), l2 = __shfl_xor(l, off); float a2[4];
#pragma unroll
        for (int i = 0; i < 4; ++i) a2[i] = __shfl_xor(acc[i], off);
        const float mn = fmaxf(m, m2), s1 = __expf(m - mn), s2 = __expf(m2 - mn);
        l = l * s1 + l2 * s2;
#pragma unroll
        for (int i = 0; i < 4; ++i) acc[i] = acc[i] * s1 + a2[i] * s2;
        m = mn;
    }
    if (kg == 0) { float gt[4]; unpk4(*(const u32x2*)(C_HB + (size_t)R * LDH + EC_GB + hh * 64 + 4 * dl), gt);
        const float inv = 1.0f / l; float o[4];
#pragma unroll
        for (int i = 0; i < 4; ++i) o[i] = acc[i] * inv * siluf_(gt[i]);
        *(u32x2*)(C_U + (size_t)R * EVEN_OUT + 768 + hh * 64 + 4 * dl) = (u32x2){pk2(o[0], o[1]), pk2(o[2], o[3])}; }
}


__device__ __forceinline__ void mem_attn_sample_block(const Ctx& c, int item, int l, int qcol, int gcol, int ucol, int ldu) {
    const int sr = item >> 2, mh = item & 3, R = TP + sr, lane = c.lane, kg = lane >> 5, dl = lane & 31, wave = c.wave;
    const float* mkv = C_IN(8) + ((size_t)l * 8 + (sr >> 2)) * 256 * 1024 + mh * 128 + 4 * dl;
    float q[4]; unpk4(*(const u32x2*)(C_HB + (size_t)R * LDH + qcol + mh * 128 + 4 * dl), q);
#pragma unroll
    for (int i = 0; i < 4; ++i) q[i] *= 0.08838834764831845f;
    float m = -1e30f, lsum = 0.f, acc[4] = {0.f, 0.f, 0.f, 0.f};
    f32x4 kv[16], vv[16];
#pragma unroll
    for (int jr = 0; jr < 16; ++jr) { const float* kp = mkv + (size_t)(32 * wave + 2 * jr + kg) * 1024; kv[jr] = *(const f32x4*)kp; vv[jr] = *(const f32x4*)(kp + 512); }
#pragma unroll
    for (int jr = 0; jr < 16; ++jr) { const f32x4 k4 = kv[jr], v4 = vv[jr];
        float s = q[0] * k4.x + q[1] * k4.y + q[2] * k4.z + q[3] * k4.w;
        s = red16(s); s += __shfl_xor(s, 16);
        const float mn = fmaxf(m, s), sc = __expf(m - mn), p = __expf(s - mn);
        lsum = lsum * sc + p; acc[0] = acc[0] * sc + p * v4.x; acc[1] = acc[1] * sc + p * v4.y; acc[2] = acc[2] * sc + p * v4.z; acc[3] = acc[3] * sc + p * v4.w; m = mn; }
    { const float m2 = __shfl_xor(m, 32), l2 = __shfl_xor(lsum, 32); float a2[4];
#pragma unroll
        for (int i = 0; i < 4; ++i) a2[i] = __shfl_xor(acc[i], 32);
        const float mn = fmaxf(m, m2), s1 = __expf(m - mn), s2 = __expf(m2 - mn);
        lsum = lsum * s1 + l2 * s2; m = mn;
#pragma unroll
        for (int i = 0; i < 4; ++i) acc[i] = acc[i] * s1 + a2[i] * s2; }
    LAS float* part = (LAS float*)c.lds;
    if (kg == 0) { LAS float* pp = part + (wave * 32 + dl) * 6; pp[0] = m; pp[1] = lsum; pp[2] = acc[0]; pp[3] = acc[1]; pp[4] = acc[2]; pp[5] = acc[3]; }
    __syncthreads();
    if (wave == 0 && kg == 0) {
        float M = -1e30f, Lr = 0.f, A[4] = {0.f, 0.f, 0.f, 0.f};
#pragma unroll
        for (int w = 0; w < 8; ++w) { const LAS float* pp = part + (w * 32 + dl) * 6; const float m2 = pp[0], mn = fmaxf(M, m2), s1 = __expf(M - mn), s2 = __expf(m2 - mn);
            Lr = Lr * s1 + pp[1] * s2; A[0] = A[0] * s1 + pp[2] * s2; A[1] = A[1] * s1 + pp[3] * s2; A[2] = A[2] * s1 + pp[4] * s2; A[3] = A[3] * s1 + pp[5] * s2; M = mn; }
        float gt[4]; unpk4(*(const u32x2*)(C_HB + (size_t)R * LDH + gcol + mh * 128 + 4 * dl), gt);
        const float inv = 1.0f / Lr;
        *(u32x2*)(C_U + (size_t)R * ldu + ucol + mh * 128 + 4 * dl) = (u32x2){pk2(A[0] * inv * siluf_(gt[0]), A[1] * inv * siluf_(gt[1])), pk2(A[2] * inv * siluf_(gt[2]), A[3] * inv * siluf_(gt[3]))}; }
    __syncthreads();
}
__device__ __forceinline__ void dil_attn_sample_block(const Ctx& c, int item, int e) {
    const int sr = item >> 2, hh = item & 3, lane = c.lane, kg = lane >> 4, dl = lane & 15, wave = c.wave, R = TP + sr, n = sr >> 2, t = sr & 3;
    float m = -1e30f, l = 0.f, acc[4] = {0.f, 0.f, 0.f, 0.f};
#pragma unroll
    for (int g = 0; g < 3; ++g) {
        const int dil = (g == 0) ? 1 : (g == 1 ? 4 : 16), W = 128 * dil, jn = t / dil;
        float q[4]; unpk4(*(const u32x2*)(C_HB + (size_t)R * LDH + EC_QB + g * 256 + hh * 64 + 4 * dl), q);
#pragma unroll
        for (int i = 0; i < 4; ++i) q[i] *= 0.125f;
        if (wave == 0) { const int j = kg; const bool valid = j <= jn; const int tt = valid ? t - dil * j : t;
            const bf16* kp = C_HB + (size_t)(TP + n * 4 + tt) * LDH + g * 256 + hh * 64 + 4 * dl; float kf[4], vf[4]; unpk4(*(const u32x2*)(kp + EC_KB), kf); unpk4(*(const u32x2*)(kp + EC_VB), vf);
            float s = red16(q[0] * kf[0] + q[1] * kf[1] + q[2] * kf[2] + q[3] * kf[3]);
            if (valid) { const float mn = fmaxf(m, s), sc = __expf(m - mn), p = __expf(s - mn); l = l * sc + p;
#pragma unroll
                for (int i = 0; i < 4; ++i) acc[i] = acc[i] * sc + p * vf[i];
                m = mn; } }
        const float* cache = ((g == 0) ? C_IN(4) : (g == 1 ? C_IN(5) : C_IN(6))) + ((size_t)(e * 8 + n) * W) * 512 + hh * 64 + 4 * dl;
        f32x4 kv[5], vv[5]; bool ok[5];
#pragma unroll
        for (int jr = 0; jr < 5; ++jr) { const int jo = 4 * jr + kg, j = 17 * wave + jo; ok[jr] = (jo < 17) && (j > jn) && (j <= 128); const int idx = ok[jr] ? W + t - dil * j : 0;
            const float* kp = cache + (size_t)idx * 512; kv[jr] = *(const f32x4*)kp; vv[jr] = *(const f32x4*)(kp + 256); }
#pragma unroll
        for (int jr = 0; jr < 5; ++jr) { const f32x4 k4 = kv[jr], v4 = vv[jr];
            const float s = red16(q[0] * k4.x + q[1] * k4.y + q[2] * k4.z + q[3] * k4.w);
            if (ok[jr]) { const float mn = fmaxf(m, s), sc = __expf(m - mn), p = __expf(s - mn); l = l * sc + p;
                acc[0] = acc[0] * sc + p * v4.x; acc[1] = acc[1] * sc + p * v4.y; acc[2] = acc[2] * sc + p * v4.z; acc[3] = acc[3] * sc + p * v4.w; m = mn; } }
    }
#pragma unroll
    for (int off = 16; off <= 32; off <<= 1) {
        const float m2 = __shfl_xor(m, off), l2 = __shfl_xor(l, off); float a2[4];
#pragma unroll
        for (int i = 0; i < 4; ++i) a2[i] = __shfl_xor(acc[i], off);
        const float mn = fmaxf(m, m2), s1 = __expf(m - mn), s2 = __expf(m2 - mn);
        l = l * s1 + l2 * s2;
#pragma unroll
        for (int i = 0; i < 4; ++i) acc[i] = acc[i] * s1 + a2[i] * s2;
        m = mn;
    }
    LAS float* part = (LAS float*)c.lds;
    if (kg == 0) { LAS float* pp = part + (wave * 16 + dl) * 6; pp[0] = m; pp[1] = l; pp[2] = acc[0]; pp[3] = acc[1]; pp[4] = acc[2]; pp[5] = acc[3]; }
    __syncthreads();
    if (wave == 0 && kg == 0) {
        float M = -1e30f, Lr = 0.f, A[4] = {0.f, 0.f, 0.f, 0.f};
#pragma unroll
        for (int w = 0; w < 8; ++w) { const LAS float* pp = part + (w * 16 + dl) * 6; const float m2 = pp[0], mn = fmaxf(M, m2), s1 = __expf(M - mn), s2 = __expf(m2 - mn);
            Lr = Lr * s1 + pp[1] * s2; A[0] = A[0] * s1 + pp[2] * s2; A[1] = A[1] * s1 + pp[3] * s2; A[2] = A[2] * s1 + pp[4] * s2; A[3] = A[3] * s1 + pp[5] * s2; M = mn; }
        float gt[4]; unpk4(*(const u32x2*)(C_HB + (size_t)R * LDH + EC_GB + hh * 64 + 4 * dl), gt);
        const float inv = 1.0f / Lr;
        *(u32x2*)(C_U + (size_t)R * EVEN_OUT + 768 + hh * 64 + 4 * dl) = (u32x2){pk2(A[0] * inv * siluf_(gt[0]), A[1] * inv * siluf_(gt[1])), pk2(A[2] * inv * siluf_(gt[2]), A[3] * inv * siluf_(gt[3]))}; }
    __syncthreads();
}

__device__ __forceinline__ void even_copies(const Ctx& c, int e) {
    const int gt = c.bid * 512 + c.tid, NT = c.G * 512;
    for (int i = gt; i < 10 * 304; i += NT) { const int rw = i / 304, c8 = 8 * (i % 304);
        const size_t src = (rw < 2) ? (size_t)(rw * SEQ + SEQ - 1) : (size_t)(TP + (rw - 2) * 4 + 3);
        float x[8]; unpk8(*(const u32x4*)(C_HB + src * LDH + c8), x);
        float* dst = (rw < 2) ? C_OUT + O_SH_P + ((size_t)e * 2 + rw) * 2432 + c8 : C_OUT + O_SH_S + ((size_t)e * 8 + (rw - 2)) * 2432 + c8;
        *(f32x4*)dst = (f32x4){x[0], x[1], x[2], x[3]}; *(f32x4*)(dst + 4) = (f32x4){x[4], x[5], x[6], x[7]}; }
#pragma unroll 1
    for (int g = 0; g < 3; ++g) {
        const int keep = 128 << (2 * g); const size_t op = (g == 0) ? O_G0P : (g == 1 ? O_G1P : O_G2P), os = (g == 0) ? O_G0S : (g == 1 ? O_G1S : O_G2S);
        for (int i0 = gt; i0 < 2 * keep * 64; i0 += 4 * NT) { u32x4 w[4];
#pragma unroll
            for (int k = 0; k < 4; ++k) { const int i = (i0 + k * NT < 2 * keep * 64) ? i0 + k * NT : i0; const int pc = i & 63, r = (i >> 6) % keep, b = (i >> 6) / keep;
                const int col = ((pc & 32) ? EC_VB : EC_KB) + g * 256 + 8 * (pc & 31); w[k] = *(const u32x4*)(C_HB + (size_t)(b * SEQ + SEQ - keep + r) * LDH + col); }
#pragma unroll
            for (int k = 0; k < 4; ++k) { const int i = i0 + k * NT; if (i < 2 * keep * 64) { const int pc = i & 63, r = (i >> 6) % keep, b = (i >> 6) / keep;
                float x[8]; unpk8(w[k], x); float* dst = C_OUT + op + ((size_t)e * 2 * keep + (size_t)b * keep + r) * 512 + 8 * pc;
                *(f32x4*)dst = (f32x4){x[0], x[1], x[2], x[3]}; *(f32x4*)(dst + 4) = (f32x4){x[4], x[5], x[6], x[7]}; } } }
        for (int i = gt; i < 8 * 4 * 64; i += NT) { const int pc = i & 63, row = i >> 6;
            const int col = ((pc & 32) ? EC_VB : EC_KB) + g * 256 + 8 * (pc & 31);
            float x[8]; unpk8(*(const u32x4*)(C_HB + (size_t)(TP + row) * LDH + col), x);
            float* dst = C_OUT + os + ((size_t)e * 32 + row) * 512 + 8 * pc;
            *(f32x4*)dst = (f32x4){x[0], x[1], x[2], x[3]}; *(f32x4*)(dst + 4) = (f32x4){x[4], x[5], x[6], x[7]}; }
    }
}

#define LAUNDER_C(c) do { asm volatile("" : "+s"((c).ap), "+v"((c).tid), "+s"((c).bid), "+s"((c).G)); (c).lane = (c).tid & 63; (c).wave = __builtin_amdgcn_readfirstlane((c).tid >> 6); } while (0)
__device__ __forceinline__ void phase_even_tok_pre(Ctx c, int l);
__device__ __forceinline__ void even_helper_work(Ctx c, int l) {
    const int e = l >> 1;
    for (int rp = 0; rp < REPD; ++rp) { for (int it = c.bid; it < 384; it += c.G) dil_attn_mfma_item(c, it);
    LAUNDER_C(c); }
    for (int it = c.G - 1 - c.bid; it < TS * 4; it += c.G) dil_attn_sample_block(c, it, e);
    LAUNDER_C(c);
    for (int rp = 0; rp < REPM; ++rp) { mem_attn_all(c, l, EC_QM, EC_GM, 1024, EVEN_OUT);
    LAUNDER_C(c); }
    even_copies(c, e);
    LAUNDER_C(c);
    for (int rp = 0; rp < REPC; ++rp) { if (l < 3) convert_layer_weights(c, l + 1); LAUNDER_C(c); }
}

__device__ __forceinline__ void rwkv_scan_item(const Ctx& c, int item, int e) {
    constexpr int CH = 32;
    LAS float* buf = (LAS float*)c.lds;
    LAS float* ybuf = buf + 2 * CH * 384;
    const bool is_p = item < 48; const int st = is_p ? (item >> 1) : ((item - 48) >> 1), half = item & 1;
    const int h = st % 12, bn = st / 12; const int T = is_p ? SEQ : 4; const size_t tok0 = is_p ? (size_t)bn * SEQ : (size_t)(TP + bn * 4);
    const int lane = c.lane, rw = lane >> 4, cgp = lane & 15, il = 4 * c.wave + rw, i = 32 * half + il;
    float s[4];
    if (is_p) { s[0] = s[1] = s[2] = s[3] = 0.f; }
    else { const f32x4 v = *(const f32x4*)(C_IN(2) + ((((size_t)e * 8 + bn) * 12 + h) * 64 + i) * 64 + 4 * cgp); s[0] = v.x; s[1] = v.y; s[2] = v.z; s[3] = v.w; }
    const int nch = (T + CH - 1) / CH;
    f32x4 pre[6];
#define SCAN_GLOAD(ch_) do { _Pragma("unroll") for (int k = 0; k < 6; ++k) { const int idx = c.tid + 512 * k, tl_ = idx / 96, f4 = idx % 96; const int tk = (ch_) * CH + tl_; \
            pre[k] = (tk < T) ? *(const f32x4*)(C_PREPS + ((tok0 - TP + tk) * 12 + h) * 384 + 4 * f4) : (f32x4){0.f, 0.f, 0.f, 0.f}; } } while (0)
#define SCAN_LSTORE(bi_) do { _Pragma("unroll") for (int k = 0; k < 6; ++k) { const int idx = c.tid + 512 * k; *(LAS f32x4*)(buf + (bi_) * CH * 384 + 4 * idx) = pre[k]; } } while (0)
    SCAN_GLOAD(0); SCAN_LSTORE(0); __syncthreads();
#pragma unroll 1
    for (int ch = 0; ch < nch; ++ch) {
        if (ch + 1 < nch) SCAN_GLOAD(ch + 1);
        const LAS float* bb = buf + (ch & 1) * CH * 384;
        const int nt = (T - ch * CH) < CH ? (T - ch * CH) : CH;
#pragma unroll 2
        for (int tl = 0; tl < nt; ++tl) {
            const LAS float* p = bb + tl * 384;
            const f32x4 r4 = *(const LAS f32x4*)(p + 4 * cgp), d4 = *(const LAS f32x4*)(p + 64 + 4 * cgp), k4 = *(const LAS f32x4*)(p + 128 + 4 * cgp),
                        kk4 = *(const LAS f32x4*)(p + 256 + 4 * cgp), b4 = *(const LAS f32x4*)(p + 320 + 4 * cgp);
            const float vi = p[192 + i];
            float sa = s[0] * kk4.x + s[1] * kk4.y + s[2] * kk4.z + s[3] * kk4.w;
            sa = red16(sa);
            s[0] = s[0] * d4.x + (sa * b4.x + vi * k4.x); s[1] = s[1] * d4.y + (sa * b4.y + vi * k4.y);
            s[2] = s[2] * d4.z + (sa * b4.z + vi * k4.z); s[3] = s[3] * d4.w + (sa * b4.w + vi * k4.w);
            float y = s[0] * r4.x + s[1] * r4.y + s[2] * r4.z + s[3] * r4.w;
            y = red16(y);
            if (cgp == 0) ybuf[tl * 32 + il] = y;
        }
        __syncthreads();
        if (ch + 1 < nch) SCAN_LSTORE((ch + 1) & 1);
        for (int idx = c.tid; idx < nt * 32; idx += 512) { const int tl = idx >> 5, r = idx & 31; C_YA[(tok0 + ch * CH + tl) * 768 + h * 64 + 32 * half + r] = ybuf[idx]; }
        __syncthreads();
    }
    float* so = C_OUT + (is_p ? O_RWKV_P + (((size_t)e * 2 + bn) * 12 + h) * 4096 : O_RWKV_S + (((size_t)e * 8 + bn) * 12 + h) * 4096) + (size_t)i * 64 + 4 * cgp;
    *(f32x4*)so = (f32x4){s[0], s[1], s[2], s[3]};
}

typedef float f32x2 __attribute__((ext_vector_type(2)));
__device__ __forceinline__ void rwkv_scan_prompt(const Ctx& c, int item, int e) {
    constexpr int CH = 32, NCH = SEQ / CH;
    LAS float* buf = (LAS float*)c.lds;
    LAS float* ybuf = buf + 2 * CH * 384;
    const int st = item >> 1, half = item & 1, h = st % 12, bn = st / 12; const size_t tok0 = (size_t)bn * SEQ;
    const int lane = c.lane, rw = lane >> 4, cgp = lane & 15, il = 4 * c.wave + rw, i = 32 * half + il;
    f32x2 s01 = (f32x2){0.f, 0.f}, s23 = (f32x2){0.f, 0.f};
    const float* src = C_PREP + (tok0 * 12 + h) * 384;
    float* ya = C_YA + tok0 * 768 + h * 64 + 32 * half;
    f32x4 pre[6];
#define SP_GLOAD(ch_) do { _Pragma("unroll") for (int k = 0; k < 6; ++k) { const int idx = c.tid + 512 * k, tl_ = idx / 96, f4 = idx % 96; \
        pre[k] = *(const f32x4*)(src + (size_t)((ch_) * CH + tl_) * (12 * 384) + 4 * f4); } } while (0)
#define SP_LSTORE(bi_) do { _Pragma("unroll") for (int k = 0; k < 6; ++k) { const int idx = c.tid + 512 * k; *(LAS f32x4*)(buf + (bi_) * CH * 384 + 4 * idx) = pre[k]; } } while (0)
#define SP_YOUT(ch_) do { for (int idx = c.tid; idx < CH * 32; idx += 512) { const int tl_ = idx >> 5, r_ = idx & 31; ya[(size_t)((ch_) * CH + tl_) * 768 + r_] = ybuf[((ch_) & 1) * CH * 32 + idx]; } } while (0)
    SP_GLOAD(0); SP_LSTORE(0); SP_GLOAD(1); __syncthreads();
#pragma unroll 1
    for (int ch = 0; ch < NCH; ++ch) {
        if (ch + 1 < NCH) SP_LSTORE((ch + 1) & 1);
        if (ch + 2 < NCH) SP_GLOAD(ch + 2);
        if (ch > 0) SP_YOUT(ch - 1);
        const LAS float* bb = buf + (ch & 1) * CH * 384 + 4 * cgp; const LAS float* vb = buf + (ch & 1) * CH * 384 + 192 + i;
        LAS float* yw = (cgp == 0) ? (ybuf + (ch & 1) * CH * 32 + il) : (ybuf + 2 * CH * 32 + lane);
        f32x4 r4 = *(const LAS f32x4*)bb, d4 = *(const LAS f32x4*)(bb + 64), k4 = *(const LAS f32x4*)(bb + 128), n4 = *(const LAS f32x4*)(bb + 256), b4 = *(const LAS f32x4*)(bb + 320); float vi = vb[0];
        float sa;
        { f32x2 p = s01 * (f32x2){n4.x, n4.y}; p = s23 * (f32x2){n4.z, n4.w} + p; sa = red16(p.x + p.y); }
#pragma unroll 4
        for (int tl = 0; tl < CH; ++tl) {
            const int tn = (tl + 1 < CH) ? tl + 1 : tl;
            const f32x4 r4n = *(const LAS f32x4*)(bb + tn * 384), d4n = *(const LAS f32x4*)(bb + tn * 384 + 64), k4n = *(const LAS f32x4*)(bb + tn * 384 + 128),
                        n4n = *(const LAS f32x4*)(bb + tn * 384 + 256), b4n = *(const LAS f32x4*)(bb + tn * 384 + 320); const float vin = vb[tn * 384];
            const f32x2 vi2 = (f32x2){vi, vi}, sa2 = (f32x2){sa, sa};
            const f32x2 u01 = s01 * (f32x2){d4.x, d4.y} + vi2 * (f32x2){k4.x, k4.y}, u23 = s23 * (f32x2){d4.z, d4.w} + vi2 * (f32x2){k4.z, k4.w};
            s01 = sa2 * (f32x2){b4.x, b4.y} + u01; s23 = sa2 * (f32x2){b4.z, b4.w} + u23;
            f32x2 yp = s01 * (f32x2){r4.x, r4.y}; yp = s23 * (f32x2){r4.z, r4.w} + yp;
            f32x2 pn = s01 * (f32x2){n4n.x, n4n.y}; pn = s23 * (f32x2){n4n.z, n4n.w} + pn;
            float ya_ = yp.x + yp.y, sb_ = pn.x + pn.y;
            sb_ += dppf<0xB1>(sb_); ya_ += dppf<0xB1>(ya_); sb_ += dppf<0x4E>(sb_); ya_ += dppf<0x4E>(ya_);
            sb_ += dppf<0x141>(sb_); ya_ += dppf<0x141>(ya_); sb_ += dppf<0x140>(sb_); ya_ += dppf<0x140>(ya_);
            sa = sb_;
            yw[tl * 32] = ya_;
            r4 = r4n; d4 = d4n; k4 = k4n; n4 = n4n; b4 = b4n; vi = vin;
        }
        __syncthreads();
    }
    SP_YOUT(NCH - 1);
    float* so = C_OUT + O_RWKV_P + (((size_t)e * 2 + bn) * 12 + h) * 4096 + (size_t)i * 64 + 4 * cgp;
    *(f32x4*)so = (f32x4){s01.x, s01.y, s23.x, s23.y};
    __syncthreads();
#undef SP_GLOAD
#undef SP_LSTORE
#undef SP_YOUT
}

struct PreIn { u32x2 cr, ck, cv, pr, pk, pv; float hcur[8], hprv[8]; };
__device__ __forceinline__ void rwkv_chunk_preload(const Ctx& c, int item, int e, PreIn& P) {
    const bool is_s = item >= 3072; const int sidx = item - 3072;
    const int bh = item >> 7, n = is_s ? 1 : (item & 127), b = bh / 12, h = is_s ? (sidx % 12) : (bh % 12), ns = sidx / 12;
    const size_t R0 = is_s ? (size_t)(TP + 4 * ns) : (size_t)b * SEQ + 32 * n;
    const float* shift = C_IN(3) + ((size_t)e * 8 + ns) * 2432;
    const int tid = c.tid, t_ = tid >> 4, c4 = 4 * (tid & 15), col = h * 64 + c4;
    const bf16* hc = C_HB + (R0 + t_) * LDH + col; const bool hasprev = is_s ? (t_ != 0) : ((32 * n + t_) != 0);
    const u32x2 z2 = (u32x2){0u, 0u};
    P.cr = *(const u32x2*)(hc + EC_R); P.ck = *(const u32x2*)(hc + EC_K); P.cv = *(const u32x2*)(hc + EC_V);
    P.pr = hasprev ? *(const u32x2*)(hc - LDH + EC_R) : z2; P.pk = hasprev ? *(const u32x2*)(hc - LDH + EC_K) : z2; P.pv = hasprev ? *(const u32x2*)(hc - LDH + EC_V) : z2;
    const int cc = tid & 127, cl = EC_HW + cc, tb = tid >> 7;
#pragma unroll
    for (int k = 0; k < 8; ++k) { const int t = tb + 4 * k; P.hcur[k] = bf2f(C_HB[(R0 + t) * LDH + cl]);
        P.hprv[k] = is_s ? (t != 0 ? bf2f(C_HB[(R0 + t - 1) * LDH + cl]) : shift[cl]) : (((32 * n + t) != 0) ? bf2f(C_HB[(R0 + t - 1) * LDH + cl]) : 0.f); }
}
__device__ __forceinline__ void rwkv_chunk_precompute(const Ctx& c, int item, int e, const PreIn& P) {
    const bool is_s = item >= 3072; const int sidx = item - 3072;
    const int bh = item >> 7, n = is_s ? 1 : (item & 127), b = bh / 12, h = is_s ? (sidx % 12) : (bh % 12), ns = sidx / 12, ntok = is_s ? 4 : 32;
    const size_t R0 = is_s ? (size_t)(TP + 4 * ns) : (size_t)b * SEQ + 32 * n;
    const float* shift = C_IN(3) + ((size_t)e * 8 + ns) * 2432;
    LAS unsigned char* L = c.lds;
    LAS float* XW = (LAS float*)(L + 0); LAS float* XA = (LAS float*)(L + 8192);
    LAS bf16* LW = (LAS bf16*)(L + 16384); LAS bf16* LA = (LAS bf16*)(L + 20992);
    LAS float* PS = (LAS float*)(L + 25600);
    LAS bf16* KKt = (LAS bf16*)(L + 33792); LAS bf16* Bt = (LAS bf16*)(L + 38400); LAS bf16* Kt = (LAS bf16*)(L + 43008); LAS bf16* Rt = (LAS bf16*)(L + 47616);
    LAS bf16* Bh = (LAS bf16*)(L + 52224); LAS bf16* Kh = (LAS bf16*)(L + 56832); LAS bf16* Vb = (LAS bf16*)(L + 61440);
    LAS float* LB = (LAS float*)(L + 66048);
    LAS bf16* Lk = (LAS bf16*)(L + 70144); LAS bf16* Mb = (LAS bf16*)(L + 72704); LAS bf16* Mk = (LAS bf16*)(L + 75264);
    LAS float* SOL = (LAS float*)(L + 77824);
    LAS bf16* KTb = (LAS bf16*)(L + 94208); LAS bf16* UVb = (LAS bf16*)(L + 98816);
    LAS float* RTf = (LAS float*)(L + 103424); LAS float* c31 = (LAS float*)(L + 111616);
    const int tid = c.tid, lane = c.lane, wave = c.wave, fr = lane & 15, fq = lane >> 4, trow = (lane & 15) >> 2, tcol = 4 * (lane & 3);
    const int t_ = tid >> 4, c4 = 4 * (tid & 15), col = h * 64 + c4;
    const float* mu = C_IN(17) + e * 2432;
    const bf16* hc = C_HB + (R0 + t_) * LDH + col; const bool hasprev = is_s ? (t_ != 0) : ((32 * n + t_) != 0);
    const u32x2 cr = P.cr, ck = P.ck, cv = P.cv, pr = P.pr, pk = P.pk, pv = P.pv;
    f32x4 sh_r = (f32x4){0.f, 0.f, 0.f, 0.f}, sh_k = sh_r, sh_v = sh_r;
    if (is_s && t_ == 0) { sh_r = *(const f32x4*)(shift + EC_R + col); sh_k = *(const f32x4*)(shift + EC_K + col); sh_v = *(const f32x4*)(shift + EC_V + col); }
    { const int cc = tid & 127, cl = EC_HW + cc, tb = tid >> 7; const float muc = mu[cl];
#pragma unroll
        for (int k = 0; k < 8; ++k) { const int t = tb + 4 * k; const float hs = P.hcur[k] + (P.hprv[k] - P.hcur[k]) * muc;
            if (cc < 64) LW[t * 72 + cc] = (bf16)f2bf(1.0f - 2.0f / (1.0f + __expf(2.0f * hs))); else LA[t * 72 + cc - 64] = (bf16)f2bf(hs); } }
    __syncthreads();
    { const int p = wave >> 2, tt = (wave >> 1) & 1; const LAS bf16* As = p ? LA : LW; const bf16* WT = (p ? C_AUT : C_WUT) + ((size_t)e * 768 + h * 64) * 64; LAS float* X = p ? XA : XW;
#pragma unroll
        for (int cc = 0; cc < 2; ++cc) { const int ct = 2 * (wave & 1) + cc; f32x4 acc = (f32x4){0.f, 0.f, 0.f, 0.f};
#pragma unroll
            for (int ks = 0; ks < 2; ++ks) acc = mfma16(*(const LAS bf16x8*)(As + (16 * tt + fr) * 72 + 32 * ks + 8 * fq), *(const bf16x8*)(WT + (size_t)(16 * ct + fr) * 64 + 32 * ks + 8 * fq), acc);
#pragma unroll
            for (int r = 0; r < 4; ++r) X[(16 * tt + 4 * fq + r) * 64 + 16 * ct + fr] = acc[r]; } }
    __syncthreads();
    float rr[4], k2[4], vv[4], kkv[4], bb[4];
    for (int rep3 = 0; rep3 < REP3; ++rep3) { asm volatile("" ::: "memory");
    { const f32x4 xw4 = *(const LAS f32x4*)(XW + t_ * 64 + c4), xa4 = *(const LAS f32x4*)(XA + t_ * 64 + c4);
        const f32x4 w04 = *(const f32x4*)(C_IN(18) + e * 768 + col), a04 = *(const f32x4*)(C_IN(20) + e * 768 + col), kk4 = *(const f32x4*)(C_IN(22) + e * 768 + col), ka4 = *(const f32x4*)(C_IN(23) + e * 768 + col),
                    rk4 = *(const f32x4*)(C_IN(24) + e * 768 + col), mr4 = *(const f32x4*)(mu + EC_R + col), mk4 = *(const f32x4*)(mu + EC_K + col), mv4 = *(const f32x4*)(mu + EC_V + col);
        float crf[4], ckf[4], cvf[4], prf[4], pkf[4], pvf[4]; unpk4(cr, crf); unpk4(ck, ckf); unpk4(cv, cvf); unpk4(pr, prf); unpk4(pk, pkf); unpk4(pv, pvf);
        const bool tok_ok = t_ < ntok;
#pragma unroll
        for (int i = 0; i < 4; ++i) { prf[i] += sh_r[i]; pkf[i] += sh_k[i]; pvf[i] += sh_v[i]; }
        float wl[4], av[4], ssum = 0.f, bsum = 0.f;
#pragma unroll
        for (int i = 0; i < 4; ++i) { const float r = crf[i] + (prf[i] - crf[i]) * mr4[i], k = ckf[i] + (pkf[i] - ckf[i]) * mk4[i], v = cvf[i] + (pvf[i] - cvf[i]) * mv4[i];
            wl[i] = -0.6065306597126334f * sigmoidf_(w04[i] + xw4[i]); av[i] = sigmoidf_(a04[i] + xa4[i]);
            const float kk = tok_ok ? k * kk4[i] : 0.f; ssum += kk * kk; kkv[i] = kk; k2[i] = tok_ok ? k * (1.0f + (av[i] - 1.0f) * ka4[i]) : 0.f; rr[i] = tok_ok ? r : 0.f; vv[i] = tok_ok ? v : 0.f; bsum += rr[i] * k2[i] * rk4[i];
            if (!tok_ok) wl[i] = 0.f; }
        ssum = red16(ssum); bsum = red16(bsum); const float inv = rsqrtf(fmaxf(ssum, 1e-24f));
#pragma unroll
        for (int i = 0; i < 4; ++i) { kkv[i] *= inv; bb[i] = kkv[i] * av[i]; }
        if ((tid & 15) == 0 && tok_ok) C_BONUS[(R0 + t_) * 12 + h] = bsum;
        *(LAS f32x4*)(PS + t_ * 64 + c4) = (f32x4){wl[0], wl[1], wl[2], wl[3]}; }
    __syncthreads();
    if (tid < 64) { float run = 0.f;
#pragma unroll 8
        for (int t = 0; t < 32; ++t) { run += PS[t * 64 + tid]; PS[t * 64 + tid] = run; } }
    __syncthreads();
    { const f32x4 pt = *(const LAS f32x4*)(PS + t_ * 64 + c4), pe = *(const LAS f32x4*)(PS + 31 * 64 + c4); const f32x4 pp = (t_ > 0) ? *(const LAS f32x4*)(PS + (t_ - 1) * 64 + c4) : (f32x4){0.f, 0.f, 0.f, 0.f};
        float o_kk[4], o_b[4], o_k[4], o_r[4], o_bh[4], o_kh[4];
#pragma unroll
        for (int i = 0; i < 4; ++i) { const float ct = __expf(pt[i]), cp = __expf(pp[i]), ci = __expf(-pt[i]), chh = __expf(pe[i] - pt[i]);
            o_kk[i] = kkv[i] * cp; o_b[i] = bb[i] * ci; o_k[i] = k2[i] * ci; o_r[i] = rr[i] * ct; o_bh[i] = bb[i] * chh; o_kh[i] = k2[i] * chh; }
        *(LAS u32x2*)(KKt + t_ * 72 + c4) = (u32x2){pk2(o_kk[0], o_kk[1]), pk2(o_kk[2], o_kk[3])}; *(LAS u32x2*)(Bt + t_ * 72 + c4) = (u32x2){pk2(o_b[0], o_b[1]), pk2(o_b[2], o_b[3])};
        *(LAS u32x2*)(Kt + t_ * 72 + c4) = (u32x2){pk2(o_k[0], o_k[1]), pk2(o_k[2], o_k[3])}; *(LAS u32x2*)(Rt + t_ * 72 + c4) = (u32x2){pk2(o_r[0], o_r[1]), pk2(o_r[2], o_r[3])};
        *(LAS u32x2*)(Bh + t_ * 72 + c4) = (u32x2){pk2(o_bh[0], o_bh[1]), pk2(o_bh[2], o_bh[3])}; *(LAS u32x2*)(Kh + t_ * 72 + c4) = (u32x2){pk2(o_kh[0], o_kh[1]), pk2(o_kh[2], o_kh[3])};
        *(LAS u32x2*)(Vb + t_ * 72 + c4) = (u32x2){pk2(vv[0], vv[1]), pk2(vv[2], vv[3])};
        *(LAS f32x4*)(RTf + t_ * 64 + c4) = (f32x4){o_r[0], o_r[1], o_r[2], o_r[3]}; *(LAS f32x4*)(SOL + t_ * 128 + c4) = (f32x4){o_kk[0], o_kk[1], o_kk[2], o_kk[3]};
        if (t_ == 31) *(LAS f32x4*)(c31 + c4) = (f32x4){__expf(pt[0]), __expf(pt[1]), __expf(pt[2]), __expf(pt[3])}; }
    __syncthreads(); }
    { const int m = wave >> 1, tt = wave & 1; const LAS bf16* X = (m < 2) ? KKt : Rt; const LAS bf16* Yv = (m & 1) ? Kt : Bt;
#pragma unroll
        for (int st = 0; st < 2; ++st) { f32x4 acc = (f32x4){0.f, 0.f, 0.f, 0.f};
            if (st <= tt) {
#pragma unroll
                for (int ks = 0; ks < 2; ++ks) acc = mfma16(*(const LAS bf16x8*)(X + (16 * tt + fr) * 72 + 32 * ks + 8 * fq), *(const LAS bf16x8*)(Yv + (16 * st + fr) * 72 + 32 * ks + 8 * fq), acc); }
#pragma unroll
            for (int r = 0; r < 4; ++r) { const int t = 16 * tt + 4 * fq + r, s_ = 16 * st + fr; const bool keep = (m < 2) ? (s_ < t) : (s_ <= t); const float val = keep ? acc[r] : 0.f;
                if (m == 0) LB[t * 32 + (s_ & 3) * 8 + (s_ >> 2)] = val; else if (m == 1) Lk[t * 40 + s_] = (bf16)f2bf(val); else if (m == 2) Mb[t * 40 + s_] = (bf16)f2bf(val); else Mk[t * 40 + s_] = (bf16)f2bf(val); } } }
    __syncthreads();
    { const int tt = wave >> 2, ict = wave & 3;
        const f32x4 acc = mfma16(*(const LAS bf16x8*)(Lk + (16 * tt + fr) * 40 + 8 * fq), tr_frag(Vb + (8 * fq + trow) * 72 + 16 * ict + tcol, 4 * 72), (f32x4){0.f, 0.f, 0.f, 0.f});
#pragma unroll
        for (int r = 0; r < 4; ++r) SOL[(16 * tt + 4 * fq + r) * 128 + 64 + 16 * ict + fr] = acc[r]; }
    __syncthreads();
    { const int cidx = tid >> 2, q = tid & 3; float xq[8];
#pragma unroll
        for (int u = 0; u < 8; ++u) xq[u] = 0.f;
#pragma unroll
        for (int t = 0; t < 32; ++t) { float part = 0.f;
            if (t > 0) { const f32x4 la = *(const LAS f32x4*)(LB + t * 32 + q * 8); part = la[0] * xq[0];
                if (t > 4) part += la[1] * xq[1]; if (t > 8) part += la[2] * xq[2]; if (t > 12) part += la[3] * xq[3];
                if (t > 16) { const f32x4 lb = *(const LAS f32x4*)(LB + t * 32 + q * 8 + 4); part += lb[0] * xq[4];
                    if (t > 20) part += lb[1] * xq[5]; if (t > 24) part += lb[2] * xq[6]; if (t > 28) part += lb[3] * xq[7]; }
                part += dppf<0xB1>(part); part += dppf<0x4E>(part); }
            const float xt = SOL[t * 128 + cidx] - part;
            if (q == (t & 3)) { xq[t >> 2] = xt;
                if (cidx < 64) KTb[t * 72 + cidx] = (bf16)f2bf(xt); else UVb[t * 72 + cidx - 64] = (bf16)f2bf(-xt); } } }
    __syncthreads();
    for (int rep9 = 0; rep9 < REP9; ++rep9) { asm volatile("" ::: "memory");
    unsigned char* chk = C_CHK + (size_t)item * CHK_BYTES; bf16* Ag = (bf16*)(chk + CK_A); bf16* RQg = (bf16*)(chk + CK_RQ); float* GTg = (float*)(chk + CK_GT); float* YVTg = (float*)(chk + CK_YVT);
    const f32x4 z4 = (f32x4){0.f, 0.f, 0.f, 0.f};
    { const int jt = wave >> 1;
        const bf16x8 BhT = tr_frag(Bh + (8 * fq + trow) * 72 + 16 * jt + tcol, 4 * 72), KhT = tr_frag(Kh + (8 * fq + trow) * 72 + 16 * jt + tcol, 4 * 72);
#pragma unroll
        for (int cc = 0; cc < 2; ++cc) { const int ct = 2 * (wave & 1) + cc;
            const f32x4 aA = mfma16(BhT, tr_frag(KTb + (8 * fq + trow) * 72 + 16 * ct + tcol, 4 * 72), z4);
            f32x4 aG = mfma16(BhT, tr_frag(UVb + (8 * fq + trow) * 72 + 16 * ct + tcol, 4 * 72), z4); aG = mfma16(KhT, tr_frag(Vb + (8 * fq + trow) * 72 + 16 * ct + tcol, 4 * 72), aG);
#pragma unroll
            for (int r = 0; r < 4; ++r) { const int j = 16 * jt + 4 * fq + r, jp = 16 * ct + fr; Ag[j * 72 + jp] = (bf16)f2bf(((j == jp) ? c31[j] : 0.f) - aA[r]); }
            *(f32x4*)(GTg + (16 * ct + fr) * 68 + 16 * jt + 4 * fq) = aG; } }
    { const int tt = wave >> 2, jt2 = wave & 3; const bf16x8 MbF = *(const LAS bf16x8*)(Mb + (16 * tt + fr) * 40 + 8 * fq);
        const f32x4 a = mfma16(MbF, tr_frag(KTb + (8 * fq + trow) * 72 + 16 * jt2 + tcol, 4 * 72), z4);
#pragma unroll
        for (int r = 0; r < 4; ++r) { const int t = 16 * tt + 4 * fq + r, j = 16 * jt2 + fr; RQg[t * 72 + j] = (bf16)f2bf(RTf[t * 64 + j] - a[r]); }
        f32x4 y = mfma16(MbF, tr_frag(UVb + (8 * fq + trow) * 72 + 16 * jt2 + tcol, 4 * 72), z4);
        y = mfma16(*(const LAS bf16x8*)(Mk + (16 * tt + fr) * 40 + 8 * fq), tr_frag(Vb + (8 * fq + trow) * 72 + 16 * jt2 + tcol, 4 * 72), y);
        *(f32x4*)(YVTg + (16 * jt2 + fr) * 36 + 16 * tt + 4 * fq) = y; }
    __syncthreads(); }
}
__device__ __forceinline__ void rwkv_stream(const Ctx& c, int bh, int it, int e) {
    const int b = bh / 12, h = bh % 12, lane = c.lane, fr = lane & 15, fq = lane >> 4;
    LAS bf16* Sl = (LAS bf16*)c.lds + c.wave * (16 * 72);
    const unsigned char* chk0 = C_CHK + (size_t)bh * 128 * CHK_BYTES;
    float* ya = C_YA + ((size_t)b * SEQ) * 768 + h * 64 + 16 * it + fr;
    f32x4 S[4];
#pragma unroll
    for (int jt = 0; jt < 4; ++jt) S[jt] = (f32x4){0.f, 0.f, 0.f, 0.f};
    bf16x8 A0[4][2], R0f[2][2], A1[4][2], R1f[2][2]; f32x4 G0[4], Y0[2], G1[4], Y1[2];
#define ST_LOAD(AF, RF, GV, YV, n_) do { const unsigned char* base_ = chk0 + (size_t)(n_) * CHK_BYTES; \
        _Pragma("unroll") for (int jt = 0; jt < 4; ++jt) { _Pragma("unroll") for (int ks = 0; ks < 2; ++ks) AF[jt][ks] = *(const bf16x8*)((const bf16*)(base_ + CK_A) + (16 * jt + fr) * 72 + 32 * ks + 8 * fq); \
            GV[jt] = *(const f32x4*)((const float*)(base_ + CK_GT) + (16 * it + fr) * 68 + 16 * jt + 4 * fq); } \
        _Pragma("unroll") for (int tt = 0; tt < 2; ++tt) { _Pragma("unroll") for (int ks = 0; ks < 2; ++ks) RF[tt][ks] = *(const bf16x8*)((const bf16*)(base_ + CK_RQ) + (16 * tt + fr) * 72 + 32 * ks + 8 * fq); \
            YV[tt] = *(const f32x4*)((const float*)(base_ + CK_YVT) + (16 * it + fr) * 36 + 16 * tt + 4 * fq); } } while (0)
#define ST_STEP(AF, RF, GV, YV, n_, tmax_) do { \
        _Pragma("unroll") for (int jt = 0; jt < 4; ++jt) *(LAS u32x2*)(Sl + fr * 72 + 16 * jt + 4 * fq) = (u32x2){pk2(S[jt][0], S[jt][1]), pk2(S[jt][2], S[jt][3])}; \
        asm volatile("s_waitcnt lgkmcnt(0)" ::: "memory"); \
        const bf16x8 Sf0 = *(const LAS bf16x8*)(Sl + fr * 72 + 8 * fq), Sf1 = *(const LAS bf16x8*)(Sl + fr * 72 + 32 + 8 * fq); \
        asm volatile("s_waitcnt lgkmcnt(0)" ::: "memory"); \
        _Pragma("unroll") for (int tt = 0; tt < 2; ++tt) { f32x4 y_ = mfma16(RF[tt][0], Sf0, YV[tt]); y_ = mfma16(RF[tt][1], Sf1, y_); \
            _Pragma("unroll") for (int r = 0; r < 4; ++r) if (16 * tt + 4 * fq + r < (tmax_)) ya[(size_t)(32 * (n_) + 16 * tt + 4 * fq + r) * 768] = y_[r]; } \
        _Pragma("unroll") for (int jt = 0; jt < 4; ++jt) { f32x4 a_ = mfma16(AF[jt][0], Sf0, GV[jt]); S[jt] = mfma16(AF[jt][1], Sf1, a_); } } while (0)
    ST_LOAD(A0, R0f, G0, Y0, 0);
#pragma unroll 1
    for (int n = 0; n < 128; n += 2) {
        ST_LOAD(A1, R1f, G1, Y1, n + 1);
        ST_STEP(A0, R0f, G0, Y0, n, 32);
        if (n + 2 < 128) ST_LOAD(A0, R0f, G0, Y0, n + 2);
        ST_STEP(A1, R1f, G1, Y1, n + 1, 32);
    }
    float* so = C_OUT + O_RWKV_P + (((size_t)e * 2 + b) * 12 + h) * 4096 + (size_t)(16 * it + fr) * 64 + 4 * fq;
#pragma unroll
    for (int jt = 0; jt < 4; ++jt) *(f32x4*)(so + 16 * jt) = S[jt];
}
__device__ __forceinline__ void rwkv_stream_block(const Ctx& c, int sb, int e) {
    const int bh = sb >> 1, ih = sb & 1, b = bh / 12, h = bh % 12, tid = c.tid, lane = c.lane, wave = c.wave, fr = lane & 15, fq = lane >> 4, il = wave >> 2, jt = wave & 3, it = 2 * ih + il;
    constexpr int SLOT = 13824 + 2 * 4352 + 2 * 2304;
    LAS unsigned char* slots = c.lds;
    LAS bf16* Sl = (LAS bf16*)(c.lds + 2 * SLOT) + il * (2 * 16 * 72);
    const unsigned char* rec0 = C_CHK + (size_t)bh * 128 * CHK_BYTES;
    int soff[4];
#pragma unroll
    for (int k = 0; k < 4; ++k) { const int p = tid + 512 * k; soff[k] = (p < 864) ? 16 * p : (p < 864 + 544) ? CK_GT + ih * 8704 + 16 * (p - 864) : CK_YVT + ih * 4608 + 16 * (p - 1408); }
    const bool has3 = (tid + 1536) < SLOT / 16;
    float* ya = C_YA + ((size_t)b * SEQ + 16 * jt + 4 * fq) * 768 + h * 64 + 16 * it + fr;
    f32x4 S1 = (f32x4){0.f, 0.f, 0.f, 0.f};
    *(LAS u32x2*)(Sl + fr * 72 + 16 * jt + 4 * fq) = (u32x2){0u, 0u};
    u32x4 P0[4], P1[4], P2[4], P3[4];
#define SB_GLOAD(P, n_) do { const int nn_ = (n_) < 128 ? (n_) : 127; const unsigned char* r_ = rec0 + (size_t)nn_ * CHK_BYTES; \
        _Pragma("unroll") for (int k = 0; k < 3; ++k) P[k] = *(const u32x4*)(r_ + soff[k]); P[3] = *(const u32x4*)(r_ + (has3 ? soff[3] : soff[0])); } while (0)
#define SB_LWRITE(P, s_) do { _Pragma("unroll") for (int k = 0; k < 3; ++k) *(LAS u32x4*)(slots + (s_) * SLOT + tid * 16 + k * 8192) = P[k]; if (has3) *(LAS u32x4*)(slots + (s_) * SLOT + tid * 16 + 3 * 8192) = P[3]; } while (0)
#define SB_STEP(s_, n_) do { const LAS unsigned char* sb_ = slots + (s_) * SLOT; const LAS bf16* si_ = Sl + (s_) * (16 * 72) + fr * 72 + 8 * fq; \
        const LAS bf16* a_ = (const LAS bf16*)sb_ + (16 * jt + fr) * 72 + 8 * fq; const bf16x8 af0 = *(const LAS bf16x8*)a_, af1 = *(const LAS bf16x8*)(a_ + 32); \
        const f32x4 gv_ = *(const LAS f32x4*)((const LAS float*)(sb_ + 13824) + (16 * il + fr) * 68 + 16 * jt + 4 * fq); \
        const LAS bf16* rq_ = (const LAS bf16*)(sb_ + CK_RQ) + (16 * (jt & 1) + fr) * 72 + 8 * fq; const bf16x8 rf0 = *(const LAS bf16x8*)rq_, rf1 = *(const LAS bf16x8*)(rq_ + 32); \
        const f32x4 yv_ = *(const LAS f32x4*)((const LAS float*)(sb_ + 13824 + 8704) + (16 * il + fr) * 36 + 16 * (jt & 1) + 4 * fq); \
        const bf16x8 Sf0 = *(const LAS bf16x8*)si_, Sf1 = *(const LAS bf16x8*)(si_ + 32); \
        asm volatile("s_waitcnt lgkmcnt(0)" ::: "memory"); __builtin_amdgcn_sched_barrier(0); \
        { f32x4 t_ = mfma16(af0, Sf0, gv_); S1 = mfma16(af1, Sf1, t_); } \
        if (jt < 2) { f32x4 y_ = mfma16(rf0, Sf0, yv_); y_ = mfma16(rf1, Sf1, y_); \
            _Pragma("unroll") for (int r = 0; r < 4; ++r) ya[(size_t)(32 * (n_) + r) * 768] = y_[r]; } \
        *(LAS u32x2*)(Sl + ((s_) ^ 1) * (16 * 72) + fr * 72 + 16 * jt + 4 * fq) = (u32x2){pk2(S1[0], S1[1]), pk2(S1[2], S1[3])}; \
        } while (0)
    SB_GLOAD(P0, 0); SB_GLOAD(P1, 1); SB_GLOAD(P2, 2); SB_GLOAD(P3, 3);
    SB_LWRITE(P0, 0); __syncthreads();
#pragma unroll 1
    for (int n = 0; n < 128; n += 4) {
        SB_LWRITE(P1, 1); SB_GLOAD(P0, n + 4); SB_STEP(0, n); __syncthreads();
        SB_LWRITE(P2, 0); SB_GLOAD(P1, n + 5); SB_STEP(1, n + 1); __syncthreads();
        SB_LWRITE(P3, 1); SB_GLOAD(P2, n + 6); SB_STEP(0, n + 2); __syncthreads();
        SB_LWRITE(P0, 0); SB_GLOAD(P3, n + 7); SB_STEP(1, n + 3); __syncthreads();
    }
#undef SB_GLOAD
#undef SB_LWRITE
#undef SB_STEP
    *(f32x4*)(C_OUT + O_RWKV_P + (((size_t)e * 2 + b) * 12 + h) * 4096 + (size_t)(16 * it + fr) * 64 + 16 * jt + 4 * fq) = S1;
}
__device__ __forceinline__ void rwkv_stream_sample(const Ctx& c, int sidx, int it, int e) {
    const int ns = sidx / 12, h = sidx % 12, lane = c.lane, fr = lane & 15, fq = lane >> 4;
    LAS bf16* Sl = (LAS bf16*)c.lds + c.wave * (16 * 72);
    const unsigned char* chk0 = C_CHK + (size_t)(3072 + sidx) * CHK_BYTES;
    float* ya = C_YA + ((size_t)(TP + 4 * ns)) * 768 + h * 64 + 16 * it + fr;
    const float* si = C_IN(2) + (((size_t)e * 8 + ns) * 12 + h) * 4096 + (size_t)(16 * it + fr) * 64 + 4 * fq;
    f32x4 S[4];
#pragma unroll
    for (int jt = 0; jt < 4; ++jt) S[jt] = *(const f32x4*)(si + 16 * jt);
    bf16x8 A0[4][2], R0f[2][2]; f32x4 G0[4], Y0[2];
    ST_LOAD(A0, R0f, G0, Y0, 0);
    ST_STEP(A0, R0f, G0, Y0, 0, 4);
    float* so = C_OUT + O_RWKV_S + (((size_t)e * 8 + ns) * 12 + h) * 4096 + (size_t)(16 * it + fr) * 64 + 4 * fq;
#pragma unroll
    for (int jt = 0; jt < 4; ++jt) *(f32x4*)(so + 16 * jt) = S[jt];
}
#undef ST_LOAD
#undef ST_STEP
__device__ __forceinline__ void phase_even_tok_pre(Ctx c, int l) {
    const int e = l >> 1;
    constexpr int NI = 3072 + 96;
    PreIn A; if (c.bid < NI) rwkv_chunk_preload(c, c.bid, e, A);
    for (int it = c.bid; it < NI; it += c.G) { PreIn B; const int nx = (it + c.G < NI) ? it + c.G : it;
        rwkv_chunk_preload(c, nx, e, B); rwkv_chunk_precompute(c, it, e, A); A = B; }
}
__device__ __forceinline__ void phase_even_scan(Ctx c, int l) {
    const int e = l >> 1;
    if (c.G >= 240) {
        if (c.bid < 48) { for (int rp = 0; rp < REPS; ++rp) { rwkv_stream_block(c, 6 * (c.bid & 7) + (c.bid >> 3), e); __syncthreads(); LAUNDER_C(c); } }
        else { Ctx h = c; h.bid = c.bid - 48; h.G = c.G - 48; LAUNDER_C(h);
            if (h.bid < 96) { if (h.wave < 4) rwkv_stream_sample(h, h.bid, h.wave, e); __syncthreads(); }
            even_helper_work(h, l); }
    } else {
        for (int it = c.bid; it < 48; it += c.G) { rwkv_stream_block(c, it, e); __syncthreads(); }
        for (int it = c.bid; it < 96; it += c.G) { if (c.wave < 4) rwkv_stream_sample(c, it, c.wave, e); __syncthreads(); }
        LAUNDER_C(c);
        even_helper_work(c, l);
    }
}
__device__ __forceinline__ void phase_even_ubuild(const Ctx& c, int l) {
    const int e = l >> 1; const float* r_k = C_IN(24) + e * 768; const float* lg = C_IN(25) + e * 768; const float* lb = C_IN(26) + e * 768; const float* muv = C_IN(17) + e * 2432 + EC_V;
    for (int R = c.bid * 8 + c.wave; R < TT; R += c.G * 8) {
        const bool hasprev = (R < TP) ? ((R & (SEQ - 1)) != 0) : (((R - TP) & 3) != 0);
        const float* shiftv = C_IN(3) + ((size_t)e * 8 + ((R >= TP) ? ((R - TP) >> 2) : 0)) * 2432 + EC_V;
        const bf16* hrow = C_HB + (size_t)R * LDH;
#pragma unroll 1
        for (int hb = 0; hb < 12; hb += 4) {
            float y[4], gate[4], cvv[4], pvv[4], bon[4], lgv[4], lbv[4], mv[4];
#pragma unroll
            for (int k = 0; k < 4; ++k) { const int col = (hb + k) * 64 + c.lane;
                y[k] = C_YA[(size_t)R * 768 + col]; gate[k] = bf2f(hrow[EC_GA + col]); cvv[k] = bf2f(hrow[EC_V + col]);
                pvv[k] = hasprev ? bf2f(hrow[EC_V + col - LDH]) : ((R < TP) ? 0.f : shiftv[col]);
                bon[k] = C_BONUS[(size_t)R * 12 + hb + k]; lgv[k] = lg[col]; lbv[k] = lb[col]; mv[k] = muv[col]; }
#pragma unroll
            for (int k = 0; k < 4; ++k) { const int col = (hb + k) * 64 + c.lane;
                const float mean = wave_sum(y[k]) * (1.0f / 64.0f); const float dlt = y[k] - mean; const float var = wave_sum(dlt * dlt) * (1.0f / 64.0f);
                const float yn = dlt * rsqrtf(var + 64e-5f) * lgv[k] + lbv[k];
                const float bonus = bon[k] * (cvv[k] + (pvv[k] - cvv[k]) * mv[k]);
                C_U[(size_t)R * EVEN_OUT + col] = (bf16)f2bf((yn + bonus) * siluf_(gate[k])); }
        }
    }
}

__device__ __forceinline__ void even_combine_dil(const Ctx& c) {
    const int hh = c.lane >> 4, d4 = 4 * (c.lane & 15);
    for (int R0 = c.bid * 8 + c.wave; R0 < TP; R0 += 2 * c.G * 8) {
        const int R1 = (R0 + c.G * 8 < TP) ? R0 + c.G * 8 : R0;
        float ls[2][3]; f32x4 og[2][3]; u32x2 gw[2];
#pragma unroll
        for (int k = 0; k < 2; ++k) { const int R = k ? R1 : R0;
#pragma unroll
            for (int g = 0; g < 3; ++g) { ls[k][g] = C_LSE[((size_t)g * TT + R) * 4 + hh]; og[k][g] = *(const f32x4*)(C_OG + ((size_t)g * TT + R) * 256 + hh * 64 + d4); }
            gw[k] = *(const u32x2*)(C_HB + (size_t)R * LDH + EC_GB + hh * 64 + d4); }
#pragma unroll
        for (int k = 0; k < 2; ++k) { const int R = k ? R1 : R0;
            const float mx = fmaxf(ls[k][0], fmaxf(ls[k][1], ls[k][2])); const float w0 = __expf(ls[k][0] - mx), w1 = __expf(ls[k][1] - mx), w2 = __expf(ls[k][2] - mx); const float inv = 1.0f / (w0 + w1 + w2);
            const f32x4 y = (og[k][0] * w0 + og[k][1] * w1 + og[k][2] * w2) * inv;
            float gt[4]; unpk4(gw[k], gt);
            *(u32x2*)(C_U + (size_t)R * EVEN_OUT + 768 + hh * 64 + d4) = (u32x2){pk2(y.x * siluf_(gt[0]), y.y * siluf_(gt[1])), pk2(y.z * siluf_(gt[2]), y.w * siluf_(gt[3]))}; }
    }
}
__device__ __forceinline__ void rot8(u32x4 w, const float* tb, float scale, float (&y)[8]) {
    float x[8]; unpk8(w, x); const f32x4 t0 = *(const f32x4*)tb, t1 = *(const f32x4*)(tb + 4);
    const float cs[8] = {t0.x, t0.y, t0.z, t0.w, t1.x, t1.y, t1.z, t1.w};
#pragma unroll
    for (int p = 0; p < 4; ++p) { const float co = cs[2 * p], si = cs[2 * p + 1], x0 = x[2 * p], x1 = x[2 * p + 1]; y[2 * p] = (x0 * co - x1 * si) * scale; y[2 * p + 1] = (x1 * co + x0 * si) * scale; }
}
#define C_SB ((bf16*)(c.ap->ws + WS_OG))
__device__ __forceinline__ void ret_s_prepass_item(const Ctx& c, int item) {
    const int bh = item >> 6, ch = item & 63, b = bh / 6, h = bh % 6;
    LAS bf16* Qc = (LAS bf16*)c.lds;
    LAS bf16* Kc = Qc + 64 * 264;
    const float lg = LG2G[h];
    const int tid = c.tid, lane = c.lane, wave = c.wave, fr = lane & 15, fq = lane >> 4, it = wave >> 1, jt0 = (wave & 1) * 2;
    const bf16* g0 = C_HB + ((size_t)b * SEQ + ch * 64) * LDH + h * 256;
    u32x4 tq[4], tk[4];
#pragma unroll
    for (int q = 0; q < 4; ++q) { const int p = tid + 512 * q, row = p >> 5, c8 = (p & 31) * 8; tq[q] = *(const u32x4*)(g0 + (size_t)row * LDH + OC_Q + c8); tk[q] = *(const u32x4*)(g0 + (size_t)row * LDH + OC_K + c8); }
#pragma unroll
    for (int q = 0; q < 4; ++q) { const int p = tid + 512 * q, row = p >> 5, c8 = (p & 31) * 8; *(LAS u32x4*)(Qc + row * 264 + c8) = tq[q]; *(LAS u32x4*)(Kc + row * 264 + c8) = tk[q]; }
    __syncthreads();
    f32x4 accS[2];
#pragma unroll
    for (int q = 0; q < 2; ++q) accS[q] = (f32x4){0.f, 0.f, 0.f, 0.f};
#pragma unroll
    for (int kp = 0; kp < 4; ++kp) { bf16x8 Qf2[2], Kf2[2][2];
#pragma unroll
        for (int kk = 0; kk < 2; ++kk) { const int ks = 2 * kp + kk; Qf2[kk] = *(const LAS bf16x8*)(Qc + (16 * it + fr) * 264 + 32 * ks + 8 * fq);
#pragma unroll
            for (int q = 0; q < 2; ++q) Kf2[kk][q] = *(const LAS bf16x8*)(Kc + (16 * (jt0 + q) + fr) * 264 + 32 * ks + 8 * fq); }
        asm volatile("s_waitcnt lgkmcnt(0)" ::: "memory"); __builtin_amdgcn_sched_barrier(0);
#pragma unroll
        for (int kk = 0; kk < 2; ++kk)
#pragma unroll
            for (int q = 0; q < 2; ++q) accS[q] = mfma16(Qf2[kk], Kf2[kk][q], accS[q]); }
    bf16* sb = C_SB + (size_t)item * 4096;
#pragma unroll
    for (int jj = 0; jj < 2; ++jj) { const int jt = jt0 + jj;
#pragma unroll
        for (int r = 0; r < 4; ++r) { const int i = 16 * it + 4 * fq + r, j = 16 * jt + fr; const float val = (i >= j) ? accS[jj][r] * exp2f(lg * (float)(i - j)) : 0.f; sb[i * 64 + j] = (bf16)f2bf(val); } }
    __syncthreads();
}
__device__ __forceinline__ void ret_prompt_unit(const Ctx& c, int unit, int o) {
    const int b = unit / 48, h = (unit >> 3) % 6, es = unit & 7;
    LAS bf16* Qc = (LAS bf16*)c.lds;
    LAS bf16* Kc = Qc + 64 * 264;
    LAS bf16* Vc = Kc + 64 * 264;
    LAS bf16* Vz = Vc + 64 * 40;
    LAS bf16* Rt = Vz + 64 * 40;
    const float lg = LG2G[h];
    const int tid = c.tid, lane = c.lane, wave = c.wave, fr = lane & 15, fq = lane >> 4, it = wave >> 1, eto = wave & 1;
    f32x4 Racc[2][2];
#pragma unroll
    for (int a = 0; a < 2; ++a)
#pragma unroll
        for (int q = 0; q < 2; ++q) Racc[a][q] = (f32x4){0.f, 0.f, 0.f, 0.f};
    for (int i = tid; i < 32 * 264 / 2; i += 512) ((LAS unsigned*)Rt)[i] = 0u;
    const float g64 = exp2f(lg * 64.f);
    const int vj = (tid & 255) >> 2, vp = tid & 3; const float zeta = exp2f(lg * (float)(63 - vj));
    const bf16* g0 = C_HB + ((size_t)b * SEQ) * LDH + h * 256;
    const bf16* gv = C_HB + ((size_t)b * SEQ + vj) * LDH + OC_V + h * 256 + es * 32 + vp * 8;
    const bf16* gs = C_SB + (size_t)((b * 6 + h) * 64) * 4096 + (16 * it + fr) * 64 + 8 * fq;
    u32x4 pq[4], pk[4], pv; bf16x8 sfn[2];
#pragma unroll
    for (int q = 0; q < 4; ++q) { const int p = tid + 512 * q, row = p >> 5, c8 = (p & 31) * 8; pq[q] = *(const u32x4*)(g0 + (size_t)row * LDH + OC_Q + c8); pk[q] = *(const u32x4*)(g0 + (size_t)row * LDH + OC_K + c8); }
    pv = *(const u32x4*)gv; sfn[0] = *(const bf16x8*)gs; sfn[1] = *(const bf16x8*)(gs + 32);
    const int trow = (lane & 15) >> 2, tcol = 4 * (lane & 3);
#pragma unroll 1
    for (int ch = 0; ch < 64; ++ch) {
        const size_t row0 = (size_t)b * SEQ + ch * 64;
#pragma unroll
        for (int q = 0; q < 4; ++q) { const int p = tid + 512 * q, row = p >> 5, c8 = (p & 31) * 8; *(LAS u32x4*)(Qc + row * 264 + c8) = pq[q]; *(LAS u32x4*)(Kc + row * 264 + c8) = pk[q]; }
        if (wave < 4) { *(LAS u32x4*)(Vc + vj * 40 + vp * 8) = pv; float x[8]; unpk8(pv, x);
            *(LAS u32x4*)(Vz + vj * 40 + vp * 8) = (u32x4){pk2(x[0] * zeta, x[1] * zeta), pk2(x[2] * zeta, x[3] * zeta), pk2(x[4] * zeta, x[5] * zeta), pk2(x[6] * zeta, x[7] * zeta)}; }
        const bf16x8 Sf0 = sfn[0], Sf1 = sfn[1];
        { const int cn = (ch + 1 < 64) ? ch + 1 : 63; const size_t adv = (size_t)cn * 64 * LDH;
#pragma unroll
            for (int q = 0; q < 4; ++q) { const int p = tid + 512 * q, row = p >> 5, c8 = (p & 31) * 8; pq[q] = *(const u32x4*)(g0 + adv + (size_t)row * LDH + OC_Q + c8); pk[q] = *(const u32x4*)(g0 + adv + (size_t)row * LDH + OC_K + c8); }
            pv = *(const u32x4*)(gv + adv); sfn[0] = *(const bf16x8*)(gs + (size_t)cn * 4096); sfn[1] = *(const bf16x8*)(gs + (size_t)cn * 4096 + 32); }
        __syncthreads();
        f32x4 accQ = (f32x4){0.f, 0.f, 0.f, 0.f};
        { bf16x8 Qf[8], Rf[8];
#pragma unroll
            for (int ks = 0; ks < 8; ++ks) { Qf[ks] = *(const LAS bf16x8*)(Qc + (16 * it + fr) * 264 + 32 * ks + 8 * fq); Rf[ks] = *(const LAS bf16x8*)(Rt + (16 * eto + fr) * 264 + 32 * ks + 8 * fq); }
            asm volatile("s_waitcnt lgkmcnt(0)" ::: "memory"); __builtin_amdgcn_sched_barrier(0);
#pragma unroll
            for (int ks = 0; ks < 8; ++ks) accQ = mfma16(Qf[ks], Rf[ks], accQ); }
        { bf16x8 Vfr[2], Kfr[2][2], Zfr[2][2];
#pragma unroll
            for (int k2 = 0; k2 < 2; ++k2) { Vfr[k2] = tr_frag(Vc + (32 * k2 + 8 * fq + trow) * 40 + 16 * eto + tcol, 4 * 40);
#pragma unroll
                for (int dd = 0; dd < 2; ++dd) Kfr[dd][k2] = tr_frag(Kc + (32 * k2 + 8 * fq + trow) * 264 + 16 * (2 * wave + dd) + tcol, 4 * 264);
#pragma unroll
                for (int et = 0; et < 2; ++et) Zfr[et][k2] = tr_frag(Vz + (32 * k2 + 8 * fq + trow) * 40 + 16 * et + tcol, 4 * 40); }
            asm volatile("s_waitcnt lgkmcnt(0)" ::: "memory"); __builtin_amdgcn_sched_barrier(0);
            { f32x4 a2 = mfma16(Sf0, Vfr[0], (f32x4){0.f, 0.f, 0.f, 0.f}); a2 = mfma16(Sf1, Vfr[1], a2);
#pragma unroll
                for (int r = 0; r < 4; ++r) { const int i = 16 * it + 4 * fq + r; C_YR[(row0 + i) * 1536 + h * 256 + es * 32 + 16 * eto + fr] = a2[r] + accQ[r] * exp2f(lg * (float)(i + 1)); } }
#pragma unroll
            for (int dd = 0; dd < 2; ++dd)
#pragma unroll
                for (int et = 0; et < 2; ++et) { f32x4 a = Racc[dd][et] * g64; a = mfma16(Kfr[dd][0], Zfr[et][0], a); Racc[dd][et] = mfma16(Kfr[dd][1], Zfr[et][1], a); } }
        __syncthreads();
#pragma unroll
        for (int dd = 0; dd < 2; ++dd)
#pragma unroll
            for (int et = 0; et < 2; ++et) { const f32x4 a = Racc[dd][et]; const int dt = 2 * wave + dd;
                *(LAS u32x2*)(Rt + (16 * et + fr) * 264 + 16 * dt + 4 * fq) = (u32x2){pk2(a[0], a[1]), pk2(a[2], a[3])}; }
    }
    int fq_l = fq; asm volatile("" : "+v"(fq_l));
    float* ro = C_OUT + O_RET_P + ((((size_t)o * 2 + b) * 6 + h) * 256) * 256 + es * 32;
#pragma unroll
    for (int dd = 0; dd < 2; ++dd)
#pragma unroll
        for (int et = 0; et < 2; ++et)
#pragma unroll
            for (int r = 0; r < 4; ++r) ro[(size_t)(16 * (2 * wave + dd) + 4 * fq_l + r) * 256 + 16 * et + fr] = Racc[dd][et][r];
    __syncthreads();
}
__device__ __forceinline__ void ret_sample_unit(const Ctx& c, int unit, int o) {
    const int n = unit / 6, h = unit % 6, tid = c.tid;
    LAS float* qs = (LAS float*)c.lds; LAS float* ks = qs + 1024; LAS float* vs = ks + 1024; LAS float* red = vs + 1024; LAS float* sc = red + 2048;
    const float lg = LG2G[h];
    for (int idx = tid; idx < 4 * 256; idx += 512) { const int t = idx >> 8, dd = idx & 255; const bf16* hr = C_HB + (size_t)(TP + n * 4 + t) * LDH + h * 256 + dd; qs[idx] = bf2f(hr[OC_Q]); ks[idx] = bf2f(hr[OC_K]); }
    for (int idx = tid; idx < 4 * 256; idx += 512) { const int t = idx >> 8, ee = idx & 255; vs[idx] = bf2f(C_HB[(size_t)(TP + n * 4 + t) * LDH + OC_V + h * 256 + ee]); }
    __syncthreads();
    if (tid < 16) { const int i = tid >> 2, j = tid & 3; float a = 0.f; for (int d = 0; d < 256; ++d) a += qs[i * 256 + d] * ks[j * 256 + d]; sc[tid] = (j <= i) ? a * exp2f(lg * (float)(i - j)) : 0.f; }
    __syncthreads();
    const int ee = tid & 255, dh = tid >> 8;
    const float* R0 = C_IN(7) + ((((size_t)o * 8 + n) * 6 + h) * 256) * 256; float* Rn = C_OUT + O_RET_S + ((((size_t)o * 8 + n) * 6 + h) * 256) * 256;
    const float g4 = exp2f(lg * 4.f), z0 = exp2f(lg * 3.f), z1 = exp2f(lg * 2.f), z2 = exp2f(lg), z3 = 1.0f;
    const float v0 = vs[ee] * z0, v1 = vs[256 + ee] * z1, v2 = vs[512 + ee] * z2, v3 = vs[768 + ee] * z3;
    float acc[4] = {0.f, 0.f, 0.f, 0.f};
#pragma unroll 1
    for (int d0 = dh * 128; d0 < dh * 128 + 128; d0 += 16) { float rv[16];
#pragma unroll
        for (int u = 0; u < 16; ++u) rv[u] = R0[(size_t)(d0 + u) * 256 + ee];
#pragma unroll
        for (int u = 0; u < 16; ++u) { const int d = d0 + u; const float r0 = rv[u];
            acc[0] += qs[d] * r0; acc[1] += qs[256 + d] * r0; acc[2] += qs[512 + d] * r0; acc[3] += qs[768 + d] * r0;
            Rn[(size_t)d * 256 + ee] = g4 * r0 + ks[d] * v0 + ks[256 + d] * v1 + ks[512 + d] * v2 + ks[768 + d] * v3; } }
#pragma unroll
    for (int i = 0; i < 4; ++i) red[(dh * 4 + i) * 256 + ee] = acc[i];
    __syncthreads();
    if (dh == 0) {
#pragma unroll
        for (int i = 0; i < 4; ++i) { float ov = (red[i * 256 + ee] + red[(4 + i) * 256 + ee]) * exp2f(lg * (float)(i + 1));
            for (int j = 0; j <= i; ++j) ov += sc[i * 4 + j] * vs[j * 256 + ee];
            C_YR[(size_t)(TP + n * 4 + i) * 1536 + h * 256 + ee] = ov; } }
    __syncthreads();
}
__device__ __forceinline__ void odd_helper_work(Ctx c, int l) {
    { pg8::Gemm g{C_XB, C_WTIN_L(l), MPAD, 4 * 256, DM}; pg8::StaticOrder S; S.init(MPAD, 4 * 256, c.G, c.bid, 0, 18); S.ex_n = 24; S.ex_pm0 = 0; S.ex_pn = 22;
        pg8::EpiBf16NP E{C_HB, LDH, C_TAB, 0, 1536};
        pg8::gemm_phase<pg8::EpiBf16NP, pg8::StaticOrder, true, true>(c.lds, g, S, E); }
    LAUNDER_C(c);
    mem_attn_all(c, l, OC_QM, OC_GM, 1536, ODD_OUT);
    LAUNDER_C(c);
    if (l < 3) convert_layer_weights(c, l + 1);
}
__device__ __forceinline__ void phase_odd_tok(Ctx c, int l) {
    const int o = l >> 1;
    if (c.G >= 256) {
        if (c.bid < 96) ret_prompt_unit(c, 12 * (c.bid & 7) + (c.bid >> 3), o);
        else { if (c.bid < 144) ret_sample_unit(c, c.bid - 96, o);
            Ctx h = c; h.bid = c.bid - 96; h.G = c.G - 96; LAUNDER_C(h); odd_helper_work(h, l); }
    } else {
        for (int it = c.bid; it < 144; it += c.G) { if (it < 96) ret_prompt_unit(c, it, o); else ret_sample_unit(c, it - 96, o); }
        LAUNDER_C(c);
        odd_helper_work(c, l);
    }
}
__device__ __forceinline__ void phase_odd_ubuild(const Ctx& c) {
    for (int R = c.bid * 8 + c.wave; R < TT; R += c.G * 8) {
#pragma unroll 1
        for (int hb = 0; hb < 6; hb += 3) {
            f32x4 ov[3]; u32x2 gw[3];
#pragma unroll
            for (int k = 0; k < 3; ++k) { const int col = (hb + k) * 256 + 4 * c.lane; ov[k] = *(const f32x4*)(C_YR + (size_t)R * 1536 + col); gw[k] = *(const u32x2*)(C_HB + (size_t)R * LDH + OC_G + col); }
#pragma unroll
            for (int k = 0; k < 3; ++k) { const int col = (hb + k) * 256 + 4 * c.lane; const f32x4 o = ov[k];
                const float ss = wave_sum(o.x * o.x + o.y * o.y + o.z * o.z + o.w * o.w); const float scl = rsqrtf(ss * (1.0f / 256.0f) + 1e-6f);
                float g[4]; unpk4(gw[k], g);
                *(u32x2*)(C_U + (size_t)R * DM + col) = (u32x2){pk2(o.x * scl * siluf_(g[0]), o.y * scl * siluf_(g[1])), pk2(o.z * scl * siluf_(g[2]), o.w * scl * siluf_(g[3]))}; }
        }
    }
}
__device__ __forceinline__ void small_outproj(const Ctx& c, int wt, int K, int l) {
    const int lane = c.lane, r = lane & 31, hl = lane >> 5, nks = K / 128;
    const bf16* ap = C_U + (size_t)(TP + r) * K + 8 * hl + c.wave * nks * 16; const bf16* bp = C_WTOUT_L(l) + (size_t)(32 * wt + r) * K + 8 * hl + c.wave * nks * 16;
    f32x16 acc;
#pragma unroll
    for (int i = 0; i < 16; ++i) acc[i] = 0.f;
    if (nks == 16) {
#pragma unroll
        for (int ks = 0; ks < 16; ++ks) acc = mfma32(*(const bf16x8*)(ap + 16 * ks), *(const bf16x8*)(bp + 16 * ks), acc);
    } else {
#pragma unroll
        for (int ks = 0; ks < 12; ++ks) acc = mfma32(*(const bf16x8*)(ap + 16 * ks), *(const bf16x8*)(bp + 16 * ks), acc);
    }
    LAS float* part = (LAS float*)c.lds;
#pragma unroll
    for (int i = 0; i < 16; ++i) part[(c.wave * 16 + i) * 64 + lane] = acc[i];
    __syncthreads();
    for (int idx = c.tid; idx < 1024; idx += 512) { float sum = 0.f;
#pragma unroll
        for (int w = 0; w < 8; ++w) sum += part[w * 1024 + idx];
        const int i = idx >> 6, ln = idx & 63, row = TP + (i & 3) + 8 * (i >> 2) + 4 * (ln >> 5), col = 32 * wt + (ln & 31);
        const float xres = (l == 0) ? C_IN(1)[(size_t)(row - TP) * DM + col] : C_XZ[(size_t)row * DM + col];
        C_Z[(size_t)row * DM + col] = xres * ALPHA + sum; }
    __syncthreads();
}
__device__ __forceinline__ void phase_ln(const Ctx& c, int l) {
    const float* g = C_IN(15) + l * DM; const float* bta = C_IN(16) + l * DM;
    f32x4 gg[8], bb[8];
#pragma unroll
    for (int j = 0; j < 8; ++j) { const int col = 4 * c.lane + 256 * j; gg[j] = *(const f32x4*)(g + col); bb[j] = *(const f32x4*)(bta + col); }
    for (int R0 = c.bid * 8 + c.wave; R0 < TT; R0 += 2 * c.G * 8) {
        const int R1 = R0 + c.G * 8; const bool has1 = R1 < TT; const int R1c = has1 ? R1 : R0;
        f32x4 v0[8], v1[8]; float s0 = 0.f, s1 = 0.f;
        { const f32x4* z0 = (const f32x4*)(C_Z + (size_t)R0 * DM) + c.lane; const f32x4* z1 = (const f32x4*)(C_Z + (size_t)R1c * DM) + c.lane;
#pragma unroll
            for (int j = 0; j < 8; ++j) { v0[j] = z0[64 * j]; v1[j] = z1[64 * j]; } }
#pragma unroll
        for (int j = 0; j < 8; ++j) { s0 += (v0[j].x + v0[j].y) + (v0[j].z + v0[j].w); s1 += (v1[j].x + v1[j].y) + (v1[j].z + v1[j].w); }
        const float m0 = wave_sum(s0) * (1.0f / DM), m1 = wave_sum(s1) * (1.0f / DM); float q0 = 0.f, q1 = 0.f;
#pragma unroll
        for (int j = 0; j < 8; ++j) { v0[j] = v0[j] - m0; v1[j] = v1[j] - m1; q0 += (v0[j].x * v0[j].x + v0[j].y * v0[j].y) + (v0[j].z * v0[j].z + v0[j].w * v0[j].w); q1 += (v1[j].x * v1[j].x + v1[j].y * v1[j].y) + (v1[j].z * v1[j].z + v1[j].w * v1[j].w); }
        const float r0 = rsqrtf(wave_sum(q0) * (1.0f / DM) + LN_EPS), r1 = rsqrtf(wave_sum(q1) * (1.0f / DM) + LN_EPS);
        float* d0 = (l == 3) ? (R0 < TP ? C_OUT + O_YP + (size_t)R0 * DM : C_OUT + O_YS + (size_t)(R0 - TP) * DM) : C_XZ + (size_t)R0 * DM;
        float* d1 = (l == 3) ? (R1c < TP ? C_OUT + O_YP + (size_t)R1c * DM : C_OUT + O_YS + (size_t)(R1c - TP) * DM) : C_XZ + (size_t)R1c * DM;
#pragma unroll
        for (int j = 0; j < 8; ++j) { const int col = 4 * c.lane + 256 * j;
            const f32x4 x0 = v0[j] * r0 * gg[j] + bb[j]; *(f32x4*)(d0 + col) = x0; if (l != 3) *(u32x2*)(C_XB + (size_t)R0 * DM + col) = (u32x2){pk2(x0.x, x0.y), pk2(x0.z, x0.w)};
            if (has1) { const f32x4 x1 = v1[j] * r1 * gg[j] + bb[j]; *(f32x4*)(d1 + col) = x1; if (l != 3) *(u32x2*)(C_XB + (size_t)R1 * DM + col) = (u32x2){pk2(x1.x, x1.y), pk2(x1.z, x1.w)}; } }
    }
}

#define XB_TMO      128
#define XB_XCNT(j)  (256  + 64 * (j))
#define XB_XSUB(j)  (1280 + 64 * (j))
#define XB_XGEN(j)  (2304 + 64 * (j))
#define XB_TOP      3328
#define XB_TOPGEN   3392
#define XCD_BAR_WORDS 3456
#define XB_SPIN_CAP (1u << 18)

__device__ __forceinline__ unsigned xb_ld(unsigned* p)              { return __hip_atomic_load(p, __ATOMIC_RELAXED, __HIP_MEMORY_SCOPE_AGENT); }
__device__ __forceinline__ unsigned xb_add(unsigned* p, unsigned v) { return __hip_atomic_fetch_add(p, v, __ATOMIC_RELAXED, __HIP_MEMORY_SCOPE_AGENT); }
__device__ __forceinline__ unsigned xb_xcc_id() { return (unsigned)__builtin_amdgcn_s_getreg((3 << 11) | 20) & 0xFu; }
#define XB_SPIN(cond, bar) do { unsigned _sp = 0; while (cond) { __builtin_amdgcn_s_sleep(1); \
    if ((++_sp & 255u) == 0u) { if (xb_ld(&(bar)[XB_TMO])) break; if (_sp > XB_SPIN_CAP) { atomicAdd(&(bar)[XB_TMO], 1u); break; } } } } while (0)

struct XcdBarrier {
    unsigned* bar; unsigned x;
    volatile LAS unsigned* st;
};

__device__ __forceinline__ XcdBarrier xcd_barrier_post(unsigned* bar, volatile LAS unsigned* st) {
    XcdBarrier b; b.bar = bar; b.x = xb_xcc_id(); b.st = st;
    if (threadIdx.x == 0) (void)xb_add(&bar[XB_XCNT(b.x)], 1u);
    return b;
}
__device__ __forceinline__ void xcd_barrier_complete(unsigned* bar, unsigned x, unsigned& nloc, unsigned& nx) {
    const unsigned G = gridDim.x * gridDim.y * gridDim.z;
    unsigned sum, cnt, mine, sp = 0u;
    for (;;) {
        sum = 0u; cnt = 0u; mine = 0u;
#pragma unroll
        for (unsigned j = 0; j < 16; ++j) { const unsigned c = xb_ld(&bar[XB_XCNT(j)]); sum += c; cnt += (c > 0u) ? 1u : 0u; mine = (j == x) ? c : mine; }
        if (sum == G) break;
        __builtin_amdgcn_s_sleep(1);
        if ((++sp & 255u) == 0u) { if (xb_ld(&bar[XB_TMO])) break; if (sp > XB_SPIN_CAP) { atomicAdd(&bar[XB_TMO], 1u); break; } }
    }
    nloc = mine > 0u ? mine : 1u; nx = cnt > 0u ? cnt : 1u;
}

__device__ __forceinline__ void xcd_barrier(const XcdBarrier& b) {
    asm volatile("s_waitcnt vmcnt(0)" ::: "memory");
    __syncthreads();
    if (threadIdx.x == 0) {
        unsigned* bar = b.bar;
        __builtin_amdgcn_s_waitcnt(0);
        unsigned nloc = b.st[0], nx = b.st[1];
        if (nloc == 0u) { xcd_barrier_complete(bar, b.x, nloc, nx); b.st[0] = nloc; b.st[1] = nx; }
        const unsigned old = xb_add(&bar[XB_XSUB(b.x)], 1u);
        const unsigned gen = old / nloc;
        if (old + 1u == (gen + 1u) * nloc) {
            __builtin_amdgcn_fence(__ATOMIC_RELEASE, "agent");
            asm volatile("s_waitcnt vmcnt(0)" ::: "memory");
            const unsigned og = xb_add(&bar[XB_TOP], 1u);
            const unsigned tg = og / nx;
            if (og + 1u == (tg + 1u) * nx) xb_add(&bar[XB_TOPGEN], 1u);
            else XB_SPIN(xb_ld(&bar[XB_TOPGEN]) == tg, bar);
            __builtin_amdgcn_fence(__ATOMIC_ACQUIRE, "agent");
            xb_add(&bar[XB_XGEN(b.x)], 1u);
            asm volatile("s_waitcnt vmcnt(0)" ::: "memory");
        } else {
            XB_SPIN(xb_ld(&bar[XB_XGEN(b.x)]) == gen, bar);
            __builtin_amdgcn_fence(__ATOMIC_ACQUIRE, "agent");
            asm volatile("s_waitcnt vmcnt(0)" ::: "memory");
        }
    }
    __syncthreads();
}

constexpr int NPH = 25;
__global__ void __launch_bounds__(512, 2) mk(Args args) {
    extern __shared__ __attribute__((aligned(16))) unsigned char lds_raw[];
    Ctx c;
    c.ap = (ArgsP)__builtin_amdgcn_kernarg_segment_ptr(); c.lds = (LAS unsigned char*)lds_raw;
    c.tid = threadIdx.x; c.lane = c.tid & 63; c.wave = __builtin_amdgcn_readfirstlane(c.tid >> 6); c.bid = blockIdx.x; c.G = gridDim.x;
    for (int u = c.tid; u < 16; u += 512) ((LAS unsigned*)(c.lds + 131072))[u] = 0u;
    __syncthreads();
    XcdBarrier xbar = xcd_barrier_post((unsigned*)(c.ap->ws + WS_CTL) + 4096, (volatile LAS unsigned*)(c.lds + 131072));
#define LAUNDER() do { asm volatile("" : "+s"(c.ap), "+v"(c.tid), "+s"(c.bid), "+s"(c.G)); c.lane = c.tid & 63; c.wave = __builtin_amdgcn_readfirstlane(c.tid >> 6); } while (0)
    const int lo = args.ph_lo, hi = args.ph_hi;
#define IN(k) (lo <= (k) && (k) < hi)
#if USE_CG
#define SEAM(k) do { if (IN(k) && IN((k) + 1)) { cg::this_grid().sync(); } } while (0)
#else
#define SEAM(k) do { if (IN(k) && IN((k) + 1)) { asm volatile("" : "+s"(xbar.bar)); xcd_barrier(xbar); } } while (0)
#endif
    #if !(DIS & 1)
    if (IN(0)) { for (int rep = 0; rep < ((DUP & 128) ? 2 : 1); ++rep) { LAUNDER(); phase_prologue(c); if (DUP & 128) { asm volatile("" : "+s"(xbar.bar)); xcd_barrier(xbar); } } }
#endif
    SEAM(0);
#pragma unroll 1
    for (int l = 0; l < 4; ++l) {
        const int p0 = 1 + 6 * l; const bool even = (l & 1) == 0;
#if !(DIS & 2)
        if (IN(p0)) { for (int rep = 0; rep < ((DUP & 16) ? 2 : 1); ++rep) { LAUNDER();
            if (l == 0) { pg8::Gemm g{C_MEMB, C_WTMEM, 512, 4096, DM}; pg8::StaticOrder S; S.init(512, 4096, c.G, (c.bid + c.G - c.G / 2) % c.G);
                pg8::EpiF32Split E{C_OUT + O_MEM, 1024, 1024, (size_t)512 * 1024, C_MKVB};
                pg8::gemm_phase<pg8::EpiF32Split, pg8::StaticOrder, true, true>(c.lds, g, S, E); }
            const int ngemm = (l == 0) ? 5 : 1;
#pragma unroll 1
            for (int gi = 0; gi < ngemm; ++gi) {
                const int NI = even ? EVEN_INP : ODD_IN;
                const bf16* A = gi ? C_WTMEM + ((size_t)(gi - 1) * 1024 + 512) * DM : C_XB; const bf16* Bt = gi ? C_MEMB : C_WTIN_L(l);
                const bool defer = (gi == 0) && !even;
                const int Mg = gi ? 512 : MPAD, Ng = gi ? 512 : (defer ? NI - 5 * 256 : NI);
                bf16* Og = gi ? C_VT + (size_t)(gi - 1) * 512 * 512 : C_HB; const int ldo = gi ? 512 : LDH;
                pg8::Gemm g{A, Bt, Mg, Ng, DM}; pg8::StaticOrder S; S.init(Mg, Ng, c.G, gi ? (c.bid + 2 * c.G - (5 * c.G) / 8 - 8 * (gi - 1)) % c.G : c.bid, defer ? 18 : (1 << 30), defer ? 5 : 0); if (defer) { S.ex_n = 9; S.ex_pm0 = 24; S.ex_pn = 22; }
                pg8::EpiBf16NP E{Og, ldo, C_TAB, (gi == 0 && !even) ? 3072 : 0, 1536};
                pg8::gemm_phase<pg8::EpiBf16NP, pg8::StaticOrder, true, true>(c.lds, g, S, E);
            }
            if (DUP & 16) { asm volatile("" : "+s"(xbar.bar)); xcd_barrier(xbar); }
        } }
#endif
        SEAM(p0);
#if !(DIS & 4)
        if (IN(p0 + 1)) { for (int rep = 0; rep < ((DUP & 1) ? 2 : 1); ++rep) { LAUNDER(); if (even) phase_even_tok_pre(c, l); if (DUP & 1) { asm volatile("" : "+s"(xbar.bar)); xcd_barrier(xbar); } } }
#endif
#if !(DIS & 8)
        if (IN(p0 + 1)) { LAUNDER(); if (!even) { for (int it = c.bid; it < 768; it += c.G) ret_s_prepass_item(c, it); } }
#endif
        SEAM(p0 + 1);
#if !(DIS & 16)
        if (IN(p0 + 2)) { for (int rep = 0; rep < ((DUP & 4) ? 2 : 1); ++rep) { LAUNDER(); if (even) phase_even_scan(c, l); if (DUP & 4) { asm volatile("" : "+s"(xbar.bar)); xcd_barrier(xbar); } } }
#if !(DIS & 8)
        if (IN(p0 + 2)) { for (int rep = 0; rep < ((DUP & 2) ? 2 : 1); ++rep) { LAUNDER(); if (!even) phase_odd_tok(c, l); if (DUP & 2) { asm volatile("" : "+s"(xbar.bar)); xcd_barrier(xbar); } } }
#endif
#endif
        SEAM(p0 + 2);
#if !(DIS & 32)
        if (IN(p0 + 3)) { for (int rep = 0; rep < ((DUP & 8) ? 2 : 1); ++rep) { LAUNDER(); if (even) { phase_even_ubuild(c, l); LAUNDER(); even_combine_dil(c); } else phase_odd_ubuild(c); if (DUP & 8) { asm volatile("" : "+s"(xbar.bar)); xcd_barrier(xbar); } } }
#endif
        SEAM(p0 + 3);
#if !(DIS & 64)
        if (IN(p0 + 4)) { for (int rep = 0; rep < ((DUP & 32) ? 2 : 1); ++rep) { LAUNDER(); const int K = even ? EVEN_OUT : ODD_OUT;
            pg8::Gemm g{C_U, C_WTOUT_L(l), TP, DM, K}; pg8::StaticOrder S; S.init(TP, DM, c.G, c.bid); pg8::EpiResid E{(l == 0) ? C_IN(0) : C_XZ, C_Z, DM, ALPHA};
            pg8::gemm_phase<pg8::EpiResid, pg8::StaticOrder, true, true>(c.lds, g, S, E);
            LAUNDER(); if (c.bid < 64) small_outproj(c, c.bid, K, l); if (DUP & 32) { asm volatile("" : "+s"(xbar.bar)); xcd_barrier(xbar); } } }
#endif
        SEAM(p0 + 4);
#if !(DIS & 128)
        if (IN(p0 + 5)) { for (int rep = 0; rep < ((DUP & 64) ? 2 : 1); ++rep) { LAUNDER(); phase_ln(c, l); if (DUP & 64) { asm volatile("" : "+s"(xbar.bar)); xcd_barrier(xbar); } } }
#endif
        SEAM(p0 + 5);
    }
#undef IN
#undef SEAM
}

extern "C" void kernel_launch(void* const* d_in, const int* in_sizes, int n_in, void* d_out, int out_size, void* d_ws, size_t ws_size, hipStream_t stream) {
    static int grid = 0;
    if (grid == 0) {
        if (n_in != 27 || (size_t)out_size != O_END || ws_size < WS_END) { fprintf(stderr, "kernel_launch: unexpected shapes: n_in %d out %d ws %zu (need %zu)\n", n_in, out_size, ws_size, (size_t)WS_END); grid = -1; return; }
        int dev = 0, cus = 0, per_cu = 0;
        hipGetDevice(&dev); hipDeviceGetAttribute(&cus, hipDeviceAttributeMultiprocessorCount, dev);
        if (hipFuncSetAttribute((const void*)mk, hipFuncAttributeMaxDynamicSharedMemorySize, LDS_BYTES) != hipSuccess) { fprintf(stderr, "kernel_launch: hipFuncSetAttribute failed\n"); grid = -1; return; }
        if (hipOccupancyMaxActiveBlocksPerMultiprocessor(&per_cu, (const void*)mk, 512, LDS_BYTES) != hipSuccess || per_cu < 1) { fprintf(stderr, "kernel_launch: occupancy query says %d\n", per_cu); per_cu = 1; }
        (void)hipGetLastError();
        grid = cus;
        fprintf(stderr, "kernel_launch: grid %d (cus %d, per_cu %d)\n", grid, cus, per_cu);
    }
    if (grid < 0) return;
    if (hipMemsetAsync((char*)d_ws + WS_CTL, 0, 1u << 20, stream) != hipSuccess) { fprintf(stderr, "kernel_launch: memset failed\n"); return; }
    Args a{};
    for (int i = 0; i < 27; ++i) a.in[i] = (const float*)d_in[i];
    a.out = (float*)d_out; a.ws = (unsigned char*)d_ws;
#if ONE_LAUNCH
    a.ph_lo = 0; a.ph_hi = NPH;
    void* kargs[] = {&a};
    hipError_t e = hipLaunchCooperativeKernel((const void*)mk, dim3(grid), dim3(512), kargs, LDS_BYTES, stream);
    if (e != hipSuccess) fprintf(stderr, "kernel_launch: cooperative launch failed: %s\n", hipGetErrorString(e));
#else
    for (int p = 0; p < NPH; ++p) {
        if (p >= 1 && ((p - 1) % 6) == 2 && (((p - 1) / 6) & 1)) continue;
        a.ph_lo = p; a.ph_hi = p + 1;
        hipLaunchKernelGGL(mk, dim3(grid), dim3(512), LDS_BYTES, stream, a);
    }
#endif
}
```

Before: 2.448 ms.

## Rebalance phases: defer GEMM tiles, stage memory KV in LDS, bf16 chunk records

Several changes at once. On a 256-block grid the even-layer input GEMM leaves some column tiles (and, on layer 0, the memory KV GEMMs) to be computed inside the RWKV precompute phase, with the precompute items redistributed unevenly so the blocks doing that GEMM work take fewer items. Memory cross-attention now stages each head's K/V into LDS once per block instead of every wave reading them from global memory. The RWKV chunk records store the G and Y terms as bf16 instead of fp32, shrinking record size and the stream loads, and the stream scan is split into 96 blocks of one 16-column tile each instead of 48. The bf16 G/Y storage loses precision, and the new layout adds more phase-specific schedule constants.

```diff
diff --git a/kernel.hip b/kernel.hip
--- a/kernel.hip
+++ b/kernel.hip
@@ -303,7 +303,7 @@
 constexpr size_t MiB = 1u << 20;
 constexpr size_t WS_CTL = 0, WS_WTIN = 1 * MiB, WS_WTOUT = 29 * MiB, WS_WTMEM = 37 * MiB, WS_MEMB = 53 * MiB, WS_TAB = 55 * MiB, WS_XB = 60 * MiB, WS_XZ = 93 * MiB,
     WS_HB = 159 * MiB, WS_U = 275 * MiB, WS_YA = 308 * MiB, WS_PREP = 333 * MiB, WS_OG = 478 * MiB, WS_LSE = 478 * MiB + 49 * MiB / 2, WS_MKVB = 503 * MiB, WS_VT = 507 * MiB, WS_WTOUT2 = 509 * MiB, WS_END = 517 * MiB;
-constexpr int LDS_BYTES = 147456;
+constexpr int LDS_BYTES = 147456, XB_LDS_OFF = LDS_BYTES - 64;
 
 #define LAS __attribute__((address_space(3)))
 typedef unsigned short bf16;
@@ -357,7 +357,7 @@
 #define C_BONUS ((float*)(c.ap->ws + WS_PREP + 125 * MiB))
 #define C_WUT ((bf16*)(c.ap->ws + WS_PREP + 126 * MiB))
 #define C_AUT ((bf16*)(c.ap->ws + WS_PREP + 126 * MiB) + 2 * 768 * 64)
-constexpr int CHK_BYTES = 40960, CK_A = 0, CK_RQ = 9216, CK_GT = 13824, CK_YVT = 31232;
+constexpr int CHK_BYTES = 27136, CK_A = 0, CK_RQ = 9216, CK_GT = 13824, CK_YVT = 22528;
 #define C_YR ((float*)(c.ap->ws + WS_PREP))
 #define C_Z ((float*)(c.ap->ws + WS_HB))
 #define C_OG ((float*)(c.ap->ws + WS_OG))
@@ -628,11 +628,99 @@
             const float o0 = O[dt][4 * g4 + 0] * inv * siluf_(gt[0]), o1 = O[dt][4 * g4 + 1] * inv * siluf_(gt[1]), o2 = O[dt][4 * g4 + 2] * inv * siluf_(gt[2]), o3 = O[dt][4 * g4 + 3] * inv * siluf_(gt[3]);
             *(u32x2*)(up + 32 * dt + 8 * g4) = (u32x2){pk2(o0, o1), pk2(o2, o3)}; }
 }
+constexpr int MA_KS = 136, MA_VS = 260;
+__device__ __forceinline__ void mem_attn_stage(const Ctx& c, int bb, int mh, int l) {
+    LAS bf16* Kl = (LAS bf16*)c.lds; LAS bf16* Vl = Kl + 256 * MA_KS;
+    const int tid = c.tid;
+    const bf16* Kg = C_MKVB + ((size_t)l * 512 + bb * 256 + (tid >> 4)) * 1024 + mh * 128 + (tid & 15) * 8;
+    const bf16* Vg = C_VT + ((size_t)l * 512 + mh * 128 + (tid >> 5)) * 512 + bb * 256 + (tid & 31) * 8;
+    u32x4 kw[8], vw[8];
+#pragma unroll
+    for (int p = 0; p < 8; ++p) { kw[p] = *(const u32x4*)(Kg + (size_t)(32 * p) * 1024); vw[p] = *(const u32x4*)(Vg + (size_t)(16 * p) * 512); }
+#pragma unroll
+    for (int p = 0; p < 8; ++p) { *(LAS u32x4*)(Kl + ((tid >> 4) + 32 * p) * MA_KS + (tid & 15) * 8) = kw[p];
+        LAS bf16* vd = Vl + ((tid >> 5) + 16 * p) * MA_VS + (tid & 31) * 8; *(LAS u32x2*)vd = (u32x2){vw[p].x, vw[p].y}; *(LAS u32x2*)(vd + 4) = (u32x2){vw[p].z, vw[p].w}; }
+}
+__device__ __forceinline__ void mem_attn_mfma_item_lds(const Ctx& c, int item, int qcol, int gcol, int ucol, int ldu) {
+    const int blk = item >> 2, mh = item & 3, R0 = blk * 32;
+    const int lane = c.lane, r = lane & 31, hh = lane >> 5;
+    const LAS bf16* Kl = (const LAS bf16*)c.lds + r * MA_KS + 8 * hh; const LAS bf16* Vl = (const LAS bf16*)c.lds + 256 * MA_KS + r * MA_VS + 4 * hh;
+    bf16x8 Qf[8];
+    { const bf16* qp = C_HB + (size_t)(R0 + r) * LDH + qcol + mh * 128 + 8 * hh;
+#pragma unroll
+        for (int ks = 0; ks < 8; ++ks) Qf[ks] = *(const bf16x8*)(qp + 16 * ks); }
+    f32x16 O[4];
+#pragma unroll
+    for (int dt = 0; dt < 4; ++dt)
+#pragma unroll
+        for (int i = 0; i < 16; ++i) O[dt][i] = 0.f;
+    float m = -1e30f, lsum = 0.f;
+    const float cs = 0.08838834764831845f * 1.4426950408889634f;
+#pragma unroll 1
+    for (int half = 0; half < 2; ++half) {
+        f32x16 S[4];
+#pragma unroll
+        for (int kt = 0; kt < 4; ++kt) {
+#pragma unroll
+            for (int i = 0; i < 16; ++i) S[kt][i] = 0.f;
+            bf16x8 Kf[8];
+#pragma unroll
+            for (int ks = 0; ks < 8; ++ks) Kf[ks] = *(const LAS bf16x8*)(Kl + (128 * half + 32 * kt) * MA_KS + 16 * ks);
+#pragma unroll
+            for (int ks = 0; ks < 8; ++ks) S[kt] = mfma32(Kf[ks], Qf[ks], S[kt]);
+        }
+        float mx = -1e30f;
+#pragma unroll
+        for (int kt = 0; kt < 4; ++kt)
+#pragma unroll
+            for (int i = 0; i < 16; ++i) mx = fmaxf(mx, S[kt][i]);
+        mx = fmaxf(mx, __shfl_xor(mx, 32));
+        const float mn = fmaxf(m, mx), sc = __builtin_amdgcn_exp2f((m - mn) * cs); m = mn;
+        lsum *= sc;
+#pragma unroll
+        for (int dt = 0; dt < 4; ++dt)
+#pragma unroll
+            for (int i = 0; i < 16; ++i) O[dt][i] *= sc;
+        float ps = 0.f;
+#pragma unroll
+        for (int kt = 0; kt < 4; ++kt)
+#pragma unroll
+            for (int i = 0; i < 16; ++i) { const float p = __builtin_amdgcn_exp2f((S[kt][i] - mn) * cs); S[kt][i] = p; ps += p; }
+        lsum += ps;
+#pragma unroll
+        for (int kt = 0; kt < 4; ++kt)
+#pragma unroll
+            for (int s2 = 0; s2 < 2; ++s2) {
+                const u32x4 pw = (u32x4){pk2(S[kt][8 * s2 + 0], S[kt][8 * s2 + 1]), pk2(S[kt][8 * s2 + 2], S[kt][8 * s2 + 3]), pk2(S[kt][8 * s2 + 4], S[kt][8 * s2 + 5]), pk2(S[kt][8 * s2 + 6], S[kt][8 * s2 + 7])};
+                const bf16x8 Pf = __builtin_bit_cast(bf16x8, pw);
+                const int kb = 128 * half + 32 * kt + 16 * s2;
+                u32x2 va[4][2];
+#pragma unroll
+                for (int dt = 0; dt < 4; ++dt) { va[dt][0] = *(const LAS u32x2*)(Vl + (32 * dt) * MA_VS + kb); va[dt][1] = *(const LAS u32x2*)(Vl + (32 * dt) * MA_VS + kb + 8); }
+#pragma unroll
+                for (int dt = 0; dt < 4; ++dt) { const u32x4 vw = (u32x4){va[dt][0].x, va[dt][0].y, va[dt][1].x, va[dt][1].y};
+                    O[dt] = mfma32(__builtin_bit_cast(bf16x8, vw), Pf, O[dt]); }
+            }
+    }
+    lsum += __shfl_xor(lsum, 32); const float inv = 1.0f / lsum;
+    const bf16* gp = C_HB + (size_t)(R0 + r) * LDH + gcol + mh * 128 + 4 * hh; bf16* up = C_U + (size_t)(R0 + r) * ldu + ucol + mh * 128 + 4 * hh;
+#pragma unroll
+    for (int dt = 0; dt < 4; ++dt) { u32x2 gw[4];
+#pragma unroll
+        for (int g4 = 0; g4 < 4; ++g4) gw[g4] = *(const u32x2*)(gp + 32 * dt + 8 * g4);
+#pragma unroll
+        for (int g4 = 0; g4 < 4; ++g4) { float gt[4]; unpk4(gw[g4], gt);
+            const float o0 = O[dt][4 * g4 + 0] * inv * siluf_(gt[0]), o1 = O[dt][4 * g4 + 1] * inv * siluf_(gt[1]), o2 = O[dt][4 * g4 + 2] * inv * siluf_(gt[2]), o3 = O[dt][4 * g4 + 3] * inv * siluf_(gt[3]);
+            *(u32x2*)(up + 32 * dt + 8 * g4) = (u32x2){pk2(o0, o1), pk2(o2, o3)}; } }
+}
 __device__ __forceinline__ void mem_attn_sample_block(const Ctx& c, int item, int l, int qcol, int gcol, int ucol, int ldu);
 __device__ __forceinline__ void mem_attn_all(const Ctx& c, int l, int qcol, int gcol, int ucol, int ldu) {
     constexpr int NM = (TP / 32) * 4;
     { const int x = c.bid & 7, nbx = (c.G + 7 - x) >> 3, lb = c.bid >> 3, bb = x >> 2, mh = x & 3;
-        for (int r = lb * 8 + c.wave; r < 128; r += nbx * 8) mem_attn_mfma_item(c, ((bb * 128 + r) << 2) | mh, l, qcol, gcol, ucol, ldu); }
+        if (lb * 8 < 128) {
+            mem_attn_stage(c, bb, mh, l); __syncthreads();
+            for (int r = lb * 8 + c.wave; r < 128; r += nbx * 8) mem_attn_mfma_item_lds(c, ((bb * 128 + r) << 2) | mh, qcol, gcol, ucol, ldu);
+            __syncthreads(); } }
     for (int it = c.bid; it < TS * 4; it += c.G) mem_attn_sample_block(c, it, l, qcol, gcol, ucol, ldu);
 }
 
@@ -1103,7 +1191,7 @@
                 if (cidx < 64) KTb[t * 72 + cidx] = (bf16)f2bf(xt); else UVb[t * 72 + cidx - 64] = (bf16)f2bf(-xt); } } }
     __syncthreads();
     for (int rep9 = 0; rep9 < REP9; ++rep9) { asm volatile("" ::: "memory");
-    unsigned char* chk = C_CHK + (size_t)item * CHK_BYTES; bf16* Ag = (bf16*)(chk + CK_A); bf16* RQg = (bf16*)(chk + CK_RQ); float* GTg = (float*)(chk + CK_GT); float* YVTg = (float*)(chk + CK_YVT);
+    unsigned char* chk = C_CHK + (size_t)item * CHK_BYTES; bf16* Ag = (bf16*)(chk + CK_A); bf16* RQg = (bf16*)(chk + CK_RQ); bf16* GTg = (bf16*)(chk + CK_GT); bf16* YVTg = (bf16*)(chk + CK_YVT);
     const f32x4 z4 = (f32x4){0.f, 0.f, 0.f, 0.f};
     { const int jt = wave >> 1;
         const bf16x8 BhT = tr_frag(Bh + (8 * fq + trow) * 72 + 16 * jt + tcol, 4 * 72), KhT = tr_frag(Kh + (8 * fq + trow) * 72 + 16 * jt + tcol, 4 * 72);
@@ -1113,14 +1201,14 @@
             f32x4 aG = mfma16(BhT, tr_frag(UVb + (8 * fq + trow) * 72 + 16 * ct + tcol, 4 * 72), z4); aG = mfma16(KhT, tr_frag(Vb + (8 * fq + trow) * 72 + 16 * ct + tcol, 4 * 72), aG);
 #pragma unroll
             for (int r = 0; r < 4; ++r) { const int j = 16 * jt + 4 * fq + r, jp = 16 * ct + fr; Ag[j * 72 + jp] = (bf16)f2bf(((j == jp) ? c31[j] : 0.f) - aA[r]); }
-            *(f32x4*)(GTg + (16 * ct + fr) * 68 + 16 * jt + 4 * fq) = aG; } }
+            *(u32x2*)(GTg + (16 * ct + fr) * 68 + 16 * jt + 4 * fq) = (u32x2){pk2(aG[0], aG[1]), pk2(aG[2], aG[3])}; } }
     { const int tt = wave >> 2, jt2 = wave & 3; const bf16x8 MbF = *(const LAS bf16x8*)(Mb + (16 * tt + fr) * 40 + 8 * fq);
         const f32x4 a = mfma16(MbF, tr_frag(KTb + (8 * fq + trow) * 72 + 16 * jt2 + tcol, 4 * 72), z4);
 #pragma unroll
         for (int r = 0; r < 4; ++r) { const int t = 16 * tt + 4 * fq + r, j = 16 * jt2 + fr; RQg[t * 72 + j] = (bf16)f2bf(RTf[t * 64 + j] - a[r]); }
         f32x4 y = mfma16(MbF, tr_frag(UVb + (8 * fq + trow) * 72 + 16 * jt2 + tcol, 4 * 72), z4);
         y = mfma16(*(const LAS bf16x8*)(Mk + (16 * tt + fr) * 40 + 8 * fq), tr_frag(Vb + (8 * fq + trow) * 72 + 16 * jt2 + tcol, 4 * 72), y);
-        *(f32x4*)(YVTg + (16 * jt2 + fr) * 36 + 16 * tt + 4 * fq) = y; }
+        *(u32x2*)(YVTg + (16 * jt2 + fr) * 36 + 16 * tt + 4 * fq) = (u32x2){pk2(y[0], y[1]), pk2(y[2], y[3])}; }
     __syncthreads(); }
 }
 __device__ __forceinline__ void rwkv_stream(const Ctx& c, int bh, int it, int e) {
@@ -1134,9 +1222,9 @@
     bf16x8 A0[4][2], R0f[2][2], A1[4][2], R1f[2][2]; f32x4 G0[4], Y0[2], G1[4], Y1[2];
 #define ST_LOAD(AF, RF, GV, YV, n_) do { const unsigned char* base_ = chk0 + (size_t)(n_) * CHK_BYTES; \
         _Pragma("unroll") for (int jt = 0; jt < 4; ++jt) { _Pragma("unroll") for (int ks = 0; ks < 2; ++ks) AF[jt][ks] = *(const bf16x8*)((const bf16*)(base_ + CK_A) + (16 * jt + fr) * 72 + 32 * ks + 8 * fq); \
-            GV[jt] = *(const f32x4*)((const float*)(base_ + CK_GT) + (16 * it + fr) * 68 + 16 * jt + 4 * fq); } \
+            { float g_[4]; unpk4(*(const u32x2*)((const bf16*)(base_ + CK_GT) + (16 * it + fr) * 68 + 16 * jt + 4 * fq), g_); GV[jt] = (f32x4){g_[0], g_[1], g_[2], g_[3]}; } } \
         _Pragma("unroll") for (int tt = 0; tt < 2; ++tt) { _Pragma("unroll") for (int ks = 0; ks < 2; ++ks) RF[tt][ks] = *(const bf16x8*)((const bf16*)(base_ + CK_RQ) + (16 * tt + fr) * 72 + 32 * ks + 8 * fq); \
-            YV[tt] = *(const f32x4*)((const float*)(base_ + CK_YVT) + (16 * it + fr) * 36 + 16 * tt + 4 * fq); } } while (0)
+            { float y4_[4]; unpk4(*(const u32x2*)((const bf16*)(base_ + CK_YVT) + (16 * it + fr) * 36 + 16 * tt + 4 * fq), y4_); YV[tt] = (f32x4){y4_[0], y4_[1], y4_[2], y4_[3]}; } } } while (0)
 #define ST_STEP(AF, RF, GV, YV, n_, tmax_) do { \
         _Pragma("unroll") for (int jt = 0; jt < 4; ++jt) *(LAS u32x2*)(Sl + fr * 72 + 16 * jt + 4 * fq) = (u32x2){pk2(S[jt][0], S[jt][1]), pk2(S[jt][2], S[jt][3])}; \
         asm volatile("s_waitcnt lgkmcnt(0)" ::: "memory"); \
@@ -1158,29 +1246,30 @@
     for (int jt = 0; jt < 4; ++jt) *(f32x4*)(so + 16 * jt) = S[jt];
 }
 __device__ __forceinline__ void rwkv_stream_block(const Ctx& c, int sb, int e) {
-    const int bh = sb >> 1, ih = sb & 1, b = bh / 12, h = bh % 12, tid = c.tid, lane = c.lane, wave = c.wave, fr = lane & 15, fq = lane >> 4, il = wave >> 2, jt = wave & 3, it = 2 * ih + il;
-    constexpr int SLOT = 13824 + 2 * 4352 + 2 * 2304;
+    const int bh = sb >> 2, it = sb & 3, b = bh / 12, h = bh % 12, tid = c.tid, lane = c.lane, wave = c.wave, fr = lane & 15, fq = lane >> 4, jt = wave & 3;
+    constexpr int SLOT = 13824 + 2176 + 1152;
     LAS unsigned char* slots = c.lds;
-    LAS bf16* Sl = (LAS bf16*)(c.lds + 2 * SLOT) + il * (2 * 16 * 72);
+    LAS bf16* Sl = (LAS bf16*)(c.lds + 2 * SLOT);
     const unsigned char* rec0 = C_CHK + (size_t)bh * 128 * CHK_BYTES;
-    int soff[4];
-#pragma unroll
-    for (int k = 0; k < 4; ++k) { const int p = tid + 512 * k; soff[k] = (p < 864) ? 16 * p : (p < 864 + 544) ? CK_GT + ih * 8704 + 16 * (p - 864) : CK_YVT + ih * 4608 + 16 * (p - 1408); }
-    const bool has3 = (tid + 1536) < SLOT / 16;
+    int soff[3];
+#pragma unroll
+    for (int k = 0; k < 3; ++k) { const int p = tid + 512 * k; soff[k] = (p < 864) ? 16 * p : (p < 864 + 136) ? CK_GT + it * 2176 + 16 * (p - 864) : CK_YVT + it * 1152 + 16 * (p - 1000); }
+    const bool has2 = (tid + 1024) < SLOT / 16;
     float* ya = C_YA + ((size_t)b * SEQ + 16 * jt + 4 * fq) * 768 + h * 64 + 16 * it + fr;
     f32x4 S1 = (f32x4){0.f, 0.f, 0.f, 0.f};
     *(LAS u32x2*)(Sl + fr * 72 + 16 * jt + 4 * fq) = (u32x2){0u, 0u};
-    u32x4 P0[4], P1[4], P2[4], P3[4];
+    u32x4 P0[3], P1[3], P2[3], P3[3];
 #define SB_GLOAD(P, n_) do { const int nn_ = (n_) < 128 ? (n_) : 127; const unsigned char* r_ = rec0 + (size_t)nn_ * CHK_BYTES; \
-        _Pragma("unroll") for (int k = 0; k < 3; ++k) P[k] = *(const u32x4*)(r_ + soff[k]); P[3] = *(const u32x4*)(r_ + (has3 ? soff[3] : soff[0])); } while (0)
-#define SB_LWRITE(P, s_) do { _Pragma("unroll") for (int k = 0; k < 3; ++k) *(LAS u32x4*)(slots + (s_) * SLOT + tid * 16 + k * 8192) = P[k]; if (has3) *(LAS u32x4*)(slots + (s_) * SLOT + tid * 16 + 3 * 8192) = P[3]; } while (0)
+        _Pragma("unroll") for (int k = 0; k < 2; ++k) P[k] = *(const u32x4*)(r_ + soff[k]); P[2] = *(const u32x4*)(r_ + (has2 ? soff[2] : soff[0])); } while (0)
+#define SB_LWRITE(P, s_) do { _Pragma("unroll") for (int k = 0; k < 2; ++k) *(LAS u32x4*)(slots + (s_) * SLOT + tid * 16 + k * 8192) = P[k]; if (has2) *(LAS u32x4*)(slots + (s_) * SLOT + tid * 16 + 2 * 8192) = P[2]; } while (0)
 #define SB_STEP(s_, n_) do { const LAS unsigned char* sb_ = slots + (s_) * SLOT; const LAS bf16* si_ = Sl + (s_) * (16 * 72) + fr * 72 + 8 * fq; \
         const LAS bf16* a_ = (const LAS bf16*)sb_ + (16 * jt + fr) * 72 + 8 * fq; const bf16x8 af0 = *(const LAS bf16x8*)a_, af1 = *(const LAS bf16x8*)(a_ + 32); \
-        const f32x4 gv_ = *(const LAS f32x4*)((const LAS float*)(sb_ + 13824) + (16 * il + fr) * 68 + 16 * jt + 4 * fq); \
+        const u32x2 gw_ = *(const LAS u32x2*)((const LAS bf16*)(sb_ + 13824) + fr * 68 + 16 * jt + 4 * fq); \
         const LAS bf16* rq_ = (const LAS bf16*)(sb_ + CK_RQ) + (16 * (jt & 1) + fr) * 72 + 8 * fq; const bf16x8 rf0 = *(const LAS bf16x8*)rq_, rf1 = *(const LAS bf16x8*)(rq_ + 32); \
-        const f32x4 yv_ = *(const LAS f32x4*)((const LAS float*)(sb_ + 13824 + 8704) + (16 * il + fr) * 36 + 16 * (jt & 1) + 4 * fq); \
+        const u32x2 yw_ = *(const LAS u32x2*)((const LAS bf16*)(sb_ + 13824 + 2176) + fr * 36 + 16 * (jt & 1) + 4 * fq); \
         const bf16x8 Sf0 = *(const LAS bf16x8*)si_, Sf1 = *(const LAS bf16x8*)(si_ + 32); \
         asm volatile("s_waitcnt lgkmcnt(0)" ::: "memory"); __builtin_amdgcn_sched_barrier(0); \
+        float g4_[4], y4_[4]; unpk4(gw_, g4_); unpk4(yw_, y4_); const f32x4 gv_ = (f32x4){g4_[0], g4_[1], g4_[2], g4_[3]}, yv_ = (f32x4){y4_[0], y4_[1], y4_[2], y4_[3]}; \
         { f32x4 t_ = mfma16(af0, Sf0, gv_); S1 = mfma16(af1, Sf1, t_); } \
         if (jt < 2) { f32x4 y_ = mfma16(rf0, Sf0, yv_); y_ = mfma16(rf1, Sf1, y_); \
             _Pragma("unroll") for (int r = 0; r < 4; ++r) ya[(size_t)(32 * (n_) + r) * 768] = y_[r]; } \
@@ -1221,19 +1310,49 @@
 __device__ __forceinline__ void phase_even_tok_pre(Ctx c, int l) {
     const int e = l >> 1;
     constexpr int NI = 3072 + 96;
-    PreIn A; if (c.bid < NI) rwkv_chunk_preload(c, c.bid, e, A);
-    for (int it = c.bid; it < NI; it += c.G) { PreIn B; const int nx = (it + c.G < NI) ? it + c.G : it;
-        rwkv_chunk_preload(c, nx, e, B); rwkv_chunk_precompute(c, it, e, A); A = B; }
+    const bool split = (c.G == 256); const int NTB = split ? (l == 0 ? 171 : 123) : 0;
+    if (split) {
+        { pg8::Gemm g{C_XB, C_WTIN_L(l), MPAD, 3 * 256, DM}; pg8::StaticOrder S; S.init(MPAD, 3 * 256, c.G, c.bid, 0, 24); S.ex_n = 24; S.ex_pm0 = 9; S.ex_pn = 23;
+            pg8::EpiBf16NP E{C_HB, LDH, C_TAB, 0, 1536};
+            pg8::gemm_phase<pg8::EpiBf16NP, pg8::StaticOrder, true, true>(c.lds, g, S, E); }
+        LAUNDER_C(c);
+    }
+    if (l == 0) {
+        { pg8::Gemm g{C_MEMB, C_WTMEM, 512, 4096, DM}; pg8::StaticOrder S; S.init(512, 4096, c.G, split ? (c.bid + c.G - 123) % c.G : c.bid);
+            pg8::EpiF32Split E{C_OUT + O_MEM, 1024, 1024, (size_t)512 * 1024, C_MKVB};
+            pg8::gemm_phase<pg8::EpiF32Split, pg8::StaticOrder, true, true>(c.lds, g, S, E); }
+        LAUNDER_C(c);
+#pragma unroll 1
+        for (int gi = 0; gi < 4; ++gi) {
+            pg8::Gemm g{C_WTMEM + ((size_t)gi * 1024 + 512) * DM, C_MEMB, 512, 512, DM}; pg8::StaticOrder S; S.init(512, 512, c.G, split ? (c.bid + 2 * c.G - 155 - 4 * gi) % c.G : c.bid);
+            pg8::EpiBf16NP E{C_VT + (size_t)gi * 512 * 512, 512, C_TAB, 0, 1536};
+            pg8::gemm_phase<pg8::EpiBf16NP, pg8::StaticOrder, true, true>(c.lds, g, S, E);
+            LAUNDER_C(c);
+        }
+    }
+    if (!split) {
+        PreIn A; if (c.bid < NI) rwkv_chunk_preload(c, c.bid, e, A);
+        for (int it = c.bid; it < NI; it += c.G) { PreIn B; const int nx = (it + c.G < NI) ? it + c.G : it;
+            rwkv_chunk_preload(c, nx, e, B); rwkv_chunk_precompute(c, it, e, A); A = B; }
+    } else {
+        const int na = (NI - 4 * (256 - NTB)) / 256, rem = NI - 256 * na - 4 * (256 - NTB);
+        const int nmid = (c.bid >= NTB) ? 4 : 0, nb = na + nmid + ((c.bid < rem) ? 1 : 0);
+#define PRE_ITEM(k_) ((k_) < na ? (k_) * 256 + c.bid : ((k_) < na + nmid ? 256 * na + ((k_) - na) * (256 - NTB) + (c.bid - NTB) : 256 * na + 4 * (256 - NTB) + c.bid))
+        PreIn A; rwkv_chunk_preload(c, PRE_ITEM(0), e, A);
+        for (int k = 0; k < nb; ++k) { PreIn B; const int it = PRE_ITEM(k), nx = (k + 1 < nb) ? PRE_ITEM(k + 1) : it;
+            rwkv_chunk_preload(c, nx, e, B); rwkv_chunk_precompute(c, it, e, A); A = B; }
+#undef PRE_ITEM
+    }
 }
 __device__ __forceinline__ void phase_even_scan(Ctx c, int l) {
     const int e = l >> 1;
     if (c.G >= 240) {
-        if (c.bid < 48) { for (int rp = 0; rp < REPS; ++rp) { rwkv_stream_block(c, 6 * (c.bid & 7) + (c.bid >> 3), e); __syncthreads(); LAUNDER_C(c); } }
-        else { Ctx h = c; h.bid = c.bid - 48; h.G = c.G - 48; LAUNDER_C(h);
+        if (c.bid < 96) { for (int rp = 0; rp < REPS; ++rp) { rwkv_stream_block(c, 12 * (c.bid & 7) + (c.bid >> 3), e); __syncthreads(); LAUNDER_C(c); } }
+        else { Ctx h = c; h.bid = c.bid - 96; h.G = c.G - 96; LAUNDER_C(h);
             if (h.bid < 96) { if (h.wave < 4) rwkv_stream_sample(h, h.bid, h.wave, e); __syncthreads(); }
             even_helper_work(h, l); }
     } else {
-        for (int it = c.bid; it < 48; it += c.G) { rwkv_stream_block(c, it, e); __syncthreads(); }
+        for (int it = c.bid; it < 96; it += c.G) { rwkv_stream_block(c, it, e); __syncthreads(); }
         for (int it = c.bid; it < 96; it += c.G) { if (c.wave < 4) rwkv_stream_sample(c, it, c.wave, e); __syncthreads(); }
         LAUNDER_C(c);
         even_helper_work(c, l);
@@ -1592,9 +1711,9 @@
     Ctx c;
     c.ap = (ArgsP)__builtin_amdgcn_kernarg_segment_ptr(); c.lds = (LAS unsigned char*)lds_raw;
     c.tid = threadIdx.x; c.lane = c.tid & 63; c.wave = __builtin_amdgcn_readfirstlane(c.tid >> 6); c.bid = blockIdx.x; c.G = gridDim.x;
-    for (int u = c.tid; u < 16; u += 512) ((LAS unsigned*)(c.lds + 131072))[u] = 0u;
-    __syncthreads();
-    XcdBarrier xbar = xcd_barrier_post((unsigned*)(c.ap->ws + WS_CTL) + 4096, (volatile LAS unsigned*)(c.lds + 131072));
+    for (int u = c.tid; u < 16; u += 512) ((LAS unsigned*)(c.lds + XB_LDS_OFF))[u] = 0u;
+    __syncthreads();
+    XcdBarrier xbar = xcd_barrier_post((unsigned*)(c.ap->ws + WS_CTL) + 4096, (volatile LAS unsigned*)(c.lds + XB_LDS_OFF));
 #define LAUNDER() do { asm volatile("" : "+s"(c.ap), "+v"(c.tid), "+s"(c.bid), "+s"(c.G)); c.lane = c.tid & 63; c.wave = __builtin_amdgcn_readfirstlane(c.tid >> 6); } while (0)
     const int lo = args.ph_lo, hi = args.ph_hi;
 #define IN(k) (lo <= (k) && (k) < hi)
@@ -1612,19 +1731,11 @@
         const int p0 = 1 + 6 * l; const bool even = (l & 1) == 0;
 #if !(DIS & 2)
         if (IN(p0)) { for (int rep = 0; rep < ((DUP & 16) ? 2 : 1); ++rep) { LAUNDER();
-            if (l == 0) { pg8::Gemm g{C_MEMB, C_WTMEM, 512, 4096, DM}; pg8::StaticOrder S; S.init(512, 4096, c.G, (c.bid + c.G - c.G / 2) % c.G);
-                pg8::EpiF32Split E{C_OUT + O_MEM, 1024, 1024, (size_t)512 * 1024, C_MKVB};
-                pg8::gemm_phase<pg8::EpiF32Split, pg8::StaticOrder, true, true>(c.lds, g, S, E); }
-            const int ngemm = (l == 0) ? 5 : 1;
-#pragma unroll 1
-            for (int gi = 0; gi < ngemm; ++gi) {
-                const int NI = even ? EVEN_INP : ODD_IN;
-                const bf16* A = gi ? C_WTMEM + ((size_t)(gi - 1) * 1024 + 512) * DM : C_XB; const bf16* Bt = gi ? C_MEMB : C_WTIN_L(l);
-                const bool defer = (gi == 0) && !even;
-                const int Mg = gi ? 512 : MPAD, Ng = gi ? 512 : (defer ? NI - 5 * 256 : NI);
-                bf16* Og = gi ? C_VT + (size_t)(gi - 1) * 512 * 512 : C_HB; const int ldo = gi ? 512 : LDH;
-                pg8::Gemm g{A, Bt, Mg, Ng, DM}; pg8::StaticOrder S; S.init(Mg, Ng, c.G, gi ? (c.bid + 2 * c.G - (5 * c.G) / 8 - 8 * (gi - 1)) % c.G : c.bid, defer ? 18 : (1 << 30), defer ? 5 : 0); if (defer) { S.ex_n = 9; S.ex_pm0 = 24; S.ex_pn = 22; }
-                pg8::EpiBf16NP E{Og, ldo, C_TAB, (gi == 0 && !even) ? 3072 : 0, 1536};
+            { const int NI = even ? EVEN_INP : ODD_IN; const bool full = (c.G != 256);
+                const int Ng = full ? NI : (even ? 23 * 256 : NI - 5 * 256);
+                pg8::Gemm g{C_XB, C_WTIN_L(l), MPAD, Ng, DM}; pg8::StaticOrder S; S.init(MPAD, Ng, c.G, c.bid, (!even && !full) ? 18 : (1 << 30), (!even && !full) ? 5 : 0);
+                if (!full) { S.ex_n = 9; S.ex_pm0 = even ? 0 : 24; S.ex_pn = even ? 23 : 22; }
+                pg8::EpiBf16NP E{C_HB, LDH, C_TAB, even ? 0 : 3072, 1536};
                 pg8::gemm_phase<pg8::EpiBf16NP, pg8::StaticOrder, true, true>(c.lds, g, S, E);
             }
             if (DUP & 16) { asm volatile("" : "+s"(xbar.bar)); xcd_barrier(xbar); }
```

After: 2.360 ms. 1.04x faster.
